# Performance work log

Hardware: AMD Instinct MI355X
Metric: run time of the kernel (lower is better)

Reference implementation:

```python
"""Two-layer bidirectional hybrid encoder trunk (Griffin-style parallel gated branches).

Per layer:
  h = RMSNorm(x)
  z = h @ W_in   (one combined projection; columns split among mixers A, B, C and three gate blocks)
  A: dilated sliding-window attention, 3 head groups with (window, dilation) = (128,1), (512,4), (2048,16),
     keys gathered by stride, QK-norm, shared T5 relative bias; the group outputs are merged per position
     weighted by their softmax denominators.
  B: 2-D neighbourhood attention on the (ROWS x GRID_W) token grid, min(8,ROWS) x 16 clamped window,
     QK-norm, learned per-head 2-D relative position bias.
  C: grouped-query attention (8 q heads, 2 kv heads), QK-norm, 2-D axial rotary (row / column), 128-query blocks.
  merged = sum_b sigmoid(gate_b(h)) * (o_b @ P_b);  x = x + merged @ W_o
  x = x + SwiGLU(RMSNorm(x))

Inputs:  x (BATCH, SEQ, D_MODEL) float32 plus parameters (leading DEPTH axis = per-layer).
Output:  (BATCH, SEQ, D_MODEL).
"""
import math
import jax, jax.numpy as jnp
from jax import lax
import numpy as np

D_MODEL = 1024
BATCH = 2
SEQ = 8192
DEPTH = 2

HEAD_DIM = 64
GRID_W = 64
RMS_EPS = 1e-6
NEG = -1e30
A_PATTERNS = ((128, 1), (512, 4), (2048, 16))
A_GROUPS = 3
A_HEADS = 4
A_W = A_GROUPS * A_HEADS * HEAD_DIM
A_OUT = A_HEADS * HEAD_DIM
B_HEADS = 8
B_W = B_HEADS * HEAD_DIM
B_WIN_ROWS = 8
B_WIN_COLS = 16
B_QCOLS = 16
B_KCOLS = 32
C_Q_HEADS = 8
C_KV_HEADS = 2
C_QW = C_Q_HEADS * HEAD_DIM
C_KVW = C_KV_HEADS * HEAD_DIM
C_QBLOCK = 128
ROPE_THETA = 10000.0
ROPE_AXIS_DIM = HEAD_DIM // 2
T5_BUCKETS = 32
T5_MAX_DIST = 1024
N_BRANCH = 3
GATE_W = N_BRANCH * D_MODEL
IN_SIZES = (A_W, A_W, A_W, B_W, B_W, B_W, C_QW, C_KVW, C_KVW, GATE_W)
IN_W = sum(IN_SIZES)
D_FF = math.ceil(8 * D_MODEL / 3 / 256) * 256


def rms_norm(x, g):
    xf = x.astype(jnp.float32)
    y = xf * lax.rsqrt(jnp.mean(xf * xf, axis=-1, keepdims=True) + RMS_EPS)
    return (y * g.astype(jnp.float32)).astype(x.dtype)


def t5_bucket(rel):
    half = T5_BUCKETS // 2
    max_exact = half // 2
    ret = jnp.where(rel > 0, half, 0)
    n = jnp.abs(rel)
    nf = jnp.maximum(n, 1).astype(jnp.float32)
    large = max_exact + (jnp.log(nf / max_exact) / math.log(T5_MAX_DIST / max_exact)
                         * (half - max_exact)).astype(jnp.int32)
    large = jnp.minimum(large, half - 1)
    return ret + jnp.where(n < max_exact, n, large)


def t5_dilated_bias(table_g, window, rate):
    R = window // (2 * rate)
    i = jnp.arange(R)[:, None]
    j = jnp.arange(3 * R)[None, :]
    rel = (j - R - i) * rate
    return jnp.transpose(table_g[t5_bucket(rel)], (2, 0, 1)).astype(jnp.float32)


def dilated_window_attn(q, k, v, bias, window, rate):
    B, S, H, hd = q.shape
    R = window // (2 * rate)
    L = S // rate
    nb = -(-L // R)
    Lp = nb * R

    def to_sub(t):
        t = t.reshape(B, L, rate, H, hd).transpose(0, 2, 1, 3, 4)
        return jnp.pad(t, ((0, 0), (0, 0), (0, Lp - L), (0, 0), (0, 0)))

    def key_blocks(t):
        tp = jnp.pad(to_sub(t), ((0, 0), (0, 0), (R, R), (0, 0), (0, 0)))
        tp = tp.reshape(B, rate, nb + 2, R, H, hd)
        return jnp.concatenate([tp[:, :, :-2], tp[:, :, 1:-1], tp[:, :, 2:]], axis=3)

    qs = to_sub(q).reshape(B, rate, nb, R, H, hd)
    kb, vb = key_blocks(k), key_blocks(v)
    s = jnp.einsum('brnqhd,brnkhd->brnhqk', qs, kb,
                   preferred_element_type=jnp.float32) * (hd ** -0.5) + bias
    i = jnp.arange(R)[:, None]
    j = jnp.arange(3 * R)[None, :]
    in_win = jnp.abs(j - R - i) <= R
    kpos = jnp.arange(nb)[:, None] * R + jnp.arange(3 * R)[None, :] - R
    valid = (kpos >= 0) & (kpos < L)
    mask = in_win[None, :, :] & valid[:, None, :]
    s = jnp.where(mask[:, None], s, NEG)
    m = jnp.max(s, axis=-1, keepdims=True)
    e = jnp.exp(s - m)
    den = jnp.sum(e, axis=-1, keepdims=True)
    p = (e / den).astype(v.dtype)
    lse = (m + jnp.log(den))[..., 0]
    o = jnp.einsum('brnhqk,brnkhd->brnqhd', p, vb)
    o = o.reshape(B, rate, Lp, H, hd)[:, :, :L].transpose(0, 2, 1, 3, 4).reshape(B, S, H, hd)
    lse = lse.transpose(0, 1, 2, 4, 3).reshape(B, rate, Lp, H)[:, :, :L]
    lse = lse.transpose(0, 2, 1, 3).reshape(B, S, H)
    return o, lse


def neighbourhood_attn(q, k, v, rpb):
    B, S, H, hd = q.shape
    rows = S // GRID_W
    kh = min(B_WIN_ROWS, rows)
    qg = q.reshape(B, rows, GRID_W, H, hd)
    kg = k.reshape(B, rows, GRID_W, H, hd)
    vg = v.reshape(B, rows, GRID_W, H, hd)
    n_cb = GRID_W // B_QCOLS
    mb = jnp.arange(n_cb)
    cs = jnp.clip(mb * B_QCOLS - B_WIN_COLS // 2, 0, GRID_W - B_KCOLS)
    kcol = cs[:, None] + jnp.arange(B_KCOLS)[None, :]
    qcol = mb[:, None] * B_QCOLS + jnp.arange(B_QCOLS)[None, :]
    c0 = jnp.clip(qcol - B_WIN_COLS // 2, 0, GRID_W - B_WIN_COLS)
    col_ok = (kcol[:, None, :] >= c0[..., None]) & (kcol[:, None, :] < c0[..., None] + B_WIN_COLS)
    dc_idx = jnp.clip(kcol[:, None, :] - qcol[..., None] + B_WIN_COLS - 1, 0, 2 * B_WIN_COLS - 2)
    scale = hd ** -0.5

    def one_row(i):
        rs = jnp.clip(i - kh // 2, 0, rows - kh)
        kr = lax.dynamic_slice_in_dim(kg, rs, kh, axis=1)[:, :, kcol]
        vr = lax.dynamic_slice_in_dim(vg, rs, kh, axis=1)[:, :, kcol]
        qr = lax.dynamic_index_in_dim(qg, i, axis=1, keepdims=False).reshape(B, n_cb, B_QCOLS, H, hd)
        s = jnp.einsum('bmqhd,bamchd->bhmqac', qr, kr, preferred_element_type=jnp.float32) * scale
        dr_idx = rs + jnp.arange(kh) - i + B_WIN_ROWS - 1
        bias = rpb[:, dr_idx[None, None, :, None], dc_idx[:, :, None, :]]
        s = jnp.where(col_ok[:, :, None, :], s + bias.astype(jnp.float32), NEG)
        p = jax.nn.softmax(s.reshape(B, H, n_cb, B_QCOLS, kh * B_KCOLS), axis=-1)
        p = p.reshape(B, H, n_cb, B_QCOLS, kh, B_KCOLS).astype(v.dtype)
        o = jnp.einsum('bhmqac,bamchd->bmqhd', p, vr)
        return o.reshape(B, GRID_W, H, hd)

    o = lax.map(one_row, jnp.arange(rows))
    return o.transpose(1, 0, 2, 3, 4).reshape(B, S, H, hd)


def axial_rope_tables(S):
    t = jnp.arange(S)
    inv = ROPE_THETA ** (-jnp.arange(0, ROPE_AXIS_DIM, 2, dtype=jnp.float32) / ROPE_AXIS_DIM)
    ang_r = (t // GRID_W).astype(jnp.float32)[:, None] * inv[None, :]
    ang_c = (t % GRID_W).astype(jnp.float32)[:, None] * inv[None, :]
    return jnp.cos(ang_r), jnp.sin(ang_r), jnp.cos(ang_c), jnp.sin(ang_c)


def rotate(x, cos, sin):
    x1, x2 = jnp.split(x, 2, axis=-1)
    c = cos[None, :, None, :]
    s = sin[None, :, None, :]
    return jnp.concatenate([x1 * c - x2 * s, x1 * s + x2 * c], axis=-1)


def apply_axial_rope(x, tabs):
    cos_r, sin_r, cos_c, sin_c = tabs
    xf = x.astype(jnp.float32)
    out = jnp.concatenate([rotate(xf[..., :ROPE_AXIS_DIM], cos_r, sin_r),
                           rotate(xf[..., ROPE_AXIS_DIM:], cos_c, sin_c)], axis=-1)
    return out.astype(x.dtype)


def gqa_blocked(q, k, v):
    B, S, Hq, hd = q.shape
    Hkv = k.shape[2]
    G = Hq // Hkv
    nqb = S // C_QBLOCK
    qb = q.reshape(B, nqb, C_QBLOCK, Hkv, G, hd).transpose(1, 0, 2, 3, 4, 5)
    scale = hd ** -0.5

    def blk(qi):
        s = jnp.einsum('bqkgd,bskd->bkgqs', qi, k, preferred_element_type=jnp.float32) * scale
        p = jax.nn.softmax(s, axis=-1).astype(v.dtype)
        return jnp.einsum('bkgqs,bskd->bqkgd', p, v)

    o = lax.map(blk, qb)
    return o.transpose(1, 0, 2, 3, 4, 5).reshape(B, S, Hq, hd)


def hybrid_layer(x, t5_biases, rope_tabs, g1, w_in, qk_g, rpb, p_a, p_b, p_c, w_o, g2, w_up, w_down):
    B, S, D = x.shape
    h = rms_norm(x, g1)
    z = h @ w_in
    cuts = np.cumsum(IN_SIZES)[:-1].tolist()
    qa, ka, va, qb, kb, vb, qc, kc, vc, zg = jnp.split(z, cuts, axis=-1)
    qa = rms_norm(qa.reshape(B, S, A_GROUPS, A_HEADS, HEAD_DIM), qk_g[0])
    ka = rms_norm(ka.reshape(B, S, A_GROUPS, A_HEADS, HEAD_DIM), qk_g[1])
    va = va.reshape(B, S, A_GROUPS, A_HEADS, HEAD_DIM)
    outs, lses = [], []
    for g, (win, rate) in enumerate(A_PATTERNS):
        o_g, l_g = dilated_window_attn(qa[:, :, g], ka[:, :, g], va[:, :, g], t5_biases[g], win, rate)
        outs.append(o_g)
        lses.append(l_g)
    wts = jax.nn.softmax(jnp.stack(lses, axis=2), axis=2)
    o_a = jnp.sum(wts[..., None].astype(x.dtype) * jnp.stack(outs, axis=2), axis=2).reshape(B, S, A_OUT)
    qb = rms_norm(qb.reshape(B, S, B_HEADS, HEAD_DIM), qk_g[2])
    kb = rms_norm(kb.reshape(B, S, B_HEADS, HEAD_DIM), qk_g[3])
    o_b = neighbourhood_attn(qb, kb, vb.reshape(B, S, B_HEADS, HEAD_DIM), rpb).reshape(B, S, B_W)
    qc = apply_axial_rope(rms_norm(qc.reshape(B, S, C_Q_HEADS, HEAD_DIM), qk_g[4]), rope_tabs)
    kc = apply_axial_rope(rms_norm(kc.reshape(B, S, C_KV_HEADS, HEAD_DIM), qk_g[5]), rope_tabs)
    o_c = gqa_blocked(qc, kc, vc.reshape(B, S, C_KV_HEADS, HEAD_DIM)).reshape(B, S, C_QW)
    gates = jax.nn.sigmoid(zg.reshape(B, S, N_BRANCH, D))
    merged = gates[:, :, 0] * (o_a @ p_a) + gates[:, :, 1] * (o_b @ p_b) + gates[:, :, 2] * (o_c @ p_c)
    x = x + merged @ w_o
    u = rms_norm(x, g2) @ w_up
    a, b = jnp.split(u, 2, axis=-1)
    return x + (jax.nn.silu(a) * b) @ w_down


def setup_inputs(seed: int = 0) -> dict:
    key = jax.random.key(seed)
    ks = jax.random.split(key, 14)
    f32 = jnp.float32
    nrm = lambda k, shape, s: jax.random.normal(k, shape, f32) * s
    return {
        "x": nrm(ks[0], (BATCH, SEQ, D_MODEL), 1.0),
        "rel_bias_table": nrm(ks[1], (T5_BUCKETS, A_GROUPS * A_HEADS), 0.3),
        "norm1": 1.0 + nrm(ks[2], (DEPTH, D_MODEL), 0.05),
        "w_in": nrm(ks[3], (DEPTH, D_MODEL, IN_W), D_MODEL ** -0.5),
        "qk_gain": 1.0 + nrm(ks[4], (DEPTH, 6, HEAD_DIM), 0.05),
        "nat_rpb": nrm(ks[5], (DEPTH, B_HEADS, 2 * B_WIN_ROWS - 1, 2 * B_WIN_COLS - 1), 0.3),
        "w_br_a": nrm(ks[6], (DEPTH, A_OUT, D_MODEL), A_OUT ** -0.5),
        "w_br_b": nrm(ks[7], (DEPTH, B_W, D_MODEL), B_W ** -0.5),
        "w_br_c": nrm(ks[8], (DEPTH, C_QW, D_MODEL), C_QW ** -0.5),
        "w_o": nrm(ks[9], (DEPTH, D_MODEL, D_MODEL), D_MODEL ** -0.5),
        "norm2": 1.0 + nrm(ks[10], (DEPTH, D_MODEL), 0.05),
        "w_up": nrm(ks[11], (DEPTH, D_MODEL, 2 * D_FF), D_MODEL ** -0.5),
        "w_down": nrm(ks[12], (DEPTH, D_FF, D_MODEL), D_FF ** -0.5),
    }


def reference(x, rel_bias_table, norm1, w_in, qk_gain, nat_rpb, w_br_a, w_br_b, w_br_c, w_o,
              norm2, w_up, w_down):
    S = x.shape[1]
    t5_biases = [t5_dilated_bias(rel_bias_table[:, g * A_HEADS:(g + 1) * A_HEADS], win, rate)
                 for g, (win, rate) in enumerate(A_PATTERNS)]
    rope_tabs = axial_rope_tables(S)
    for l in range(DEPTH):
        x = hybrid_layer(x, t5_biases, rope_tabs, norm1[l], w_in[l], qk_gain[l], nat_rpb[l],
                         w_br_a[l], w_br_b[l], w_br_c[l], w_o[l], norm2[l], w_up[l], w_down[l])
    return x
```

## Files before the change

kernel.hip:

```cpp
#include <hip/hip_runtime.h>
#include <hip/hip_bf16.h>
#include <cstdio>
#include <cstdint>

#define LAS __attribute__((address_space(3)))
#define GAS __attribute__((address_space(1)))
typedef unsigned short bf16_t;
typedef short bf16x8 __attribute__((ext_vector_type(8)));
typedef short s16x4 __attribute__((ext_vector_type(4)));
typedef float f32x4 __attribute__((ext_vector_type(4)));
typedef float f32x2 __attribute__((ext_vector_type(2)));
typedef float f32x16 __attribute__((ext_vector_type(16)));
typedef unsigned u32x4 __attribute__((ext_vector_type(4)));
typedef unsigned u32x2 __attribute__((ext_vector_type(2)));

constexpr int BATCH = 2, SEQ = 8192, MTOK = BATCH * SEQ, DM = 1024, DEPTH = 2;
constexpr int ZP = 4608;
constexpr int ZQA = 0, ZKA = 768, ZVA = 1536, ZQB = 2304, ZKB = 2816, ZVB = 3328, ZQC = 3840, ZKC = 4352, ZVC = 4480;
constexpr int ZSL = 64;
constexpr size_t ZGOFF = (size_t)12 * 16384 * 64;
constexpr int ZGP = 3072;
constexpr int ZGATE = 768;
constexpr int INW = 7680, NQKV = 4608, NGATE = 3072;
constexpr int OP = 1280;
constexpr int DFF = 2816;
constexpr float RMS_EPS = 1e-6f;
constexpr float LOG2E = 1.4426950408889634f;
constexpr float C2 = 0.125f * LOG2E;
constexpr float NEGBIG = -1e30f;

constexpr size_t MiB = 1u << 20;
constexpr size_t WS_CTL = 0, CTL_ZERO_BYTES = 64 * 1024;
constexpr size_t WS_SSQ = 1 * MiB;
constexpr size_t WS_WIN = 2 * MiB;
constexpr size_t WS_PCAT = 17 * MiB;
constexpr size_t WS_WO = WS_PCAT + 1024 * 1280 * 2;
constexpr size_t WS_WUP = WS_WO + 2 * MiB;
constexpr size_t WS_WDN = WS_WUP + 11 * MiB;
constexpr size_t WS_XB0 = 38 * MiB;
constexpr size_t WS_BIG = 70 * MiB;
constexpr size_t WS_OBUF = 214 * MiB;
constexpr size_t WS_LSE = 254 * MiB;
constexpr size_t WS_END = 256 * MiB;
static_assert(WS_WDN + (size_t)1024 * 2816 * 2 <= WS_XB0, "weights fit");
constexpr int CW_BAR = 4096;

constexpr int RING_BYTES = 131072;
constexpr int LDSCTL_OFF = RING_BYTES, MISC_OFF = LDSCTL_OFF + 320;
constexpr int STG_OFF = 132096, STG_ROW = 144, STG_WAVE = 16 * STG_ROW;
constexpr int RSTAB_OFF = STG_OFF + 8 * STG_WAVE;
constexpr int LDS_BYTES = 151552;
static_assert(MISC_OFF + 128 <= STG_OFF && RSTAB_OFF + 1024 <= LDS_BYTES, "LDS map");

typedef __bf16 bf16x2_t __attribute__((ext_vector_type(2)));
__device__ __forceinline__ unsigned cvt_pk_bf16(float lo, float hi) { f32x2 v = {lo, hi}; bf16x2_t b = __builtin_convertvector(v, bf16x2_t); return __builtin_bit_cast(unsigned, b); }
__device__ __forceinline__ float bf_lo(unsigned u) { return __uint_as_float(u << 16); }
__device__ __forceinline__ float bf_hi(unsigned u) { return __uint_as_float(u & 0xffff0000u); }
__device__ __forceinline__ float fast_exp2(float x) { return __builtin_amdgcn_exp2f(x); }
__device__ __forceinline__ float fast_rcp(float x) { return __builtin_amdgcn_rcpf(x); }
__device__ __forceinline__ float sigmoidf_(float x) { return fast_rcp(1.0f + fast_exp2(-x * LOG2E)); }

struct RsFill { f32x4 a, b, c, d; };
__device__ __forceinline__ void rs_fill_issue(RsFill& f, const float* ssq, int row0, int nrows, int tid) {
    if (tid < nrows) { const f32x4* p = (const f32x4*)(ssq + (size_t)(row0 + tid) * 16); f.a = p[0]; f.b = p[1]; f.c = p[2]; f.d = p[3]; }
}
__device__ __forceinline__ void rs_fill_finish(const RsFill& f, LAS float* tab, int nrows, int tid) {
    if (tid < nrows) { const float sm = ((f.a.x + f.a.y) + (f.a.z + f.a.w)) + ((f.b.x + f.b.y) + (f.b.z + f.b.w)) + ((f.c.x + f.c.y) + (f.c.z + f.c.w)) + ((f.d.x + f.d.y) + (f.d.z + f.d.w));
        tab[tid] = __builtin_amdgcn_rsqf(sm * (1.0f / 1024.0f) + RMS_EPS); }
}
__device__ __forceinline__ void fill_rs_table(LAS float* tab, const float* ssq, int row0, int nrows, int tid) { RsFill f; rs_fill_issue(f, ssq, row0, nrows, tid); rs_fill_finish(f, tab, nrows, tid); }
namespace pg8 {
constexpr int BM = 256, BK = 64, HALF = 128, HTB = HALF * BK * 2, STAGE_BYTES = 8 * HTB, NXCD = 8, WGM = 8;
__host__ __device__ __forceinline__ int lds_byte(int r, int c) { const int st = (r >> 4) * 2 + (c >> 5), rr = r & 15, cc = c & 31, ob = rr * 64 + cc * 2; return st * 1024 + (ob ^ (((ob >> 9) & 1) << 5)); }
__host__ __device__ __forceinline__ void stage_rc(int b, int& R, int& C) { const int st = b / 1024, sb = b % 1024, swz = sb ^ (((sb >> 9) & 1) << 5); R = (st >> 1) * 16 + swz / 64; C = (st & 1) * 32 + (swz % 64) / 2; }

struct Unit { int pm, pn, seg, rowoff, nai; };
template <int NSEG> struct Order {
    int nM, nN, nwg, G, c, ntk, maxr;
    const char* A; const char* Bt; size_t tstepA, tstepB;
    __device__ __forceinline__ void tile_of(int L, Unit& u) const {
        int wgid = L; { const int q = nwg / NXCD, r = nwg % NXCD, xcd = wgid % NXCD, off = wgid / NXCD; wgid = (xcd < r ? xcd * (q + 1) : r * (q + 1) + (xcd - r) * q) + off; }
        const int nig = WGM * nN, gid = wgid / nig, fm = gid * WGM, gsz = (nM - fm) < WGM ? (nM - fm) : WGM;
        u.pm = fm + ((wgid % nig) % gsz); u.pn = (wgid % nig) / gsz; u.rowoff = 0; u.nai = 2;
    }
    __device__ __forceinline__ bool next(int i, Unit& u) const {
        const int ti = i / NSEG; u.seg = i - ti * NSEG;
        if (ti >= maxr) return false;
        const long L = (long)ti * G + c; if (L >= nwg) return false;
        tile_of((int)L, u); return true;
    }
    static __device__ __forceinline__ int koff(int seg) { return NSEG == 1 ? 0 : (seg == 0 ? 0 : (seg == 1 ? 512 : 1536)); }
    __device__ __forceinline__ const char* aptr(const Unit& u) const { return A + (size_t)u.pm * tstepA + koff(u.seg); }
    __device__ __forceinline__ const char* bptr(const Unit& u) const { return Bt + (size_t)u.pn * tstepB + koff(u.seg); }
    __device__ __forceinline__ int nt(const Unit& u) const { return NSEG == 1 ? ntk : (u.seg == 0 ? 4 : 8); }
};
template <int NSEG> __device__ __forceinline__ Order<NSEG> make_order(const bf16_t* A, int lda, const bf16_t* Bt, int ldb, int M, int N, int K, int G, int c) {
    Order<NSEG> o; o.nM = M / BM; o.nN = N / BM; o.nwg = o.nM * o.nN; o.G = G; o.c = c; o.ntk = K / BK; o.maxr = 1 << 20;
    o.A = (const char*)A; o.Bt = (const char*)Bt; o.tstepA = (size_t)BM * lda * 2; o.tstepB = (size_t)BM * ldb * 2; return o;
}

struct NoPre { __device__ __forceinline__ void operator()() const {} };
template <class Epi, class Ord, class Pre = NoPre>
__device__ __forceinline__ void gemm_phase(LAS unsigned char* lds, const Ord S, const int lda, const int ldb, const Epi E, const char* tailA = nullptr, const char* tailB = nullptr, const Pre pre = Pre()) {
    int tid = threadIdx.x; asm volatile("" : "+v"(tid));
    const int wid = __builtin_amdgcn_readfirstlane(tid >> 6), lane = tid & 63, wr = wid >> 2, wc = wid & 3, fr = lane & 15, fq = lane >> 4;
    unsigned voffA[2], voffB[2];
#pragma unroll
    for (int i = 0; i < 2; ++i) { int R, C; stage_rc(tid * 16 + i * 8192, R, C); voffA[i] = (unsigned)(R * lda + C) * 2u; voffB[i] = (unsigned)(R * ldb + C) * 2u; }
    const size_t kstep = (size_t)(BK * 2);
    const size_t hstepA = (size_t)HALF * lda * 2, hstepB = (size_t)HALF * ldb * 2;
    const unsigned ldsw = (unsigned)wid * 1024u;
    const int aoff = lds_byte(wr * 64 + fr, fq * 8), boff = lds_byte(wc * 32 + fr, fq * 8);
#define PG8_SA(b, h) (((b) * 2 + (h)) * HTB)
#define PG8_SB(b, h) ((4 + (b) * 2 + (h)) * HTB)
#define PG8_STAGE(bufoff, gbase, voff) do { _Pragma("unroll") for (int _i = 0; _i < 2; ++_i) \
        __builtin_amdgcn_global_load_lds((const unsigned*)((const char*)(gbase) + (voff)[_i]), (LAS unsigned*)(lds + (bufoff) + ldsw + _i * 8192), 16, 0, 0); } while (0)
#define PG8_LDA(dst, b, h) do { _Pragma("unroll") for (int m = 0; m < 4; ++m) _Pragma("unroll") for (int k = 0; k < 2; ++k) dst[m][k] = *(const LAS bf16x8*)(lds + PG8_SA(b, h) + aoff + m * 2048 + k * 1024); } while (0)
#define PG8_LDB(dst, b, h) do { _Pragma("unroll") for (int n = 0; n < 2; ++n) _Pragma("unroll") for (int k = 0; k < 2; ++k) dst[n][k] = *(const LAS bf16x8*)(lds + PG8_SB(b, h) + boff + n * 2048 + k * 1024); } while (0)
#define PG8_MMA(ai, bj, At, Bt) do { __builtin_amdgcn_s_setprio(1); _Pragma("unroll") for (int m = 0; m < 4; ++m) _Pragma("unroll") for (int n = 0; n < 2; ++n) _Pragma("unroll") for (int k = 0; k < 2; ++k) \
        acc[ai][bj][m][n] = __builtin_amdgcn_mfma_f32_16x16x32_bf16(Bt[n][k], At[m][k], acc[ai][bj][m][n], 0, 0, 0); __builtin_amdgcn_s_setprio(0); } while (0)
#define PG8_WAIT_V(n) asm volatile("s_waitcnt vmcnt(" #n ")" ::: "memory")
#define PG8_WAIT_L(n) asm volatile("s_waitcnt lgkmcnt(" #n ")" ::: "memory")
#define PG8_BAR __builtin_amdgcn_s_barrier()
#define PG8_SCHED __builtin_amdgcn_sched_barrier(0)
    Unit cur, nxt; int ui = 0;
    if (!S.next(0, cur)) return;
    f32x4 acc[2][2][4][2];
#pragma unroll
    for (int a = 0; a < 2; ++a)
#pragma unroll
        for (int b = 0; b < 2; ++b)
#pragma unroll
            for (int m = 0; m < 4; ++m)
#pragma unroll
                for (int n = 0; n < 2; ++n) acc[a][b][m][n] = (f32x4){0.f, 0.f, 0.f, 0.f};
    bf16x8 At[4][2], B0[2][2], B1[2][2];
    const char* cA = S.aptr(cur); const char* cB = S.bptr(cur); int nt = S.nt(cur);
    RsFill rsf; if constexpr (Epi::NEEDS_RS) rs_fill_issue(rsf, E.ssq, cur.pm * 256, 256, tid);
    PG8_STAGE(PG8_SB(0, 0), cB, voffB); PG8_STAGE(PG8_SB(0, 1), cB + hstepB, voffB); PG8_STAGE(PG8_SA(0, 0), cA, voffA); PG8_STAGE(PG8_SA(0, 1), cA + hstepA, voffA);
    if constexpr (Epi::NEEDS_RS) rs_fill_finish(rsf, (LAS float*)(lds + RSTAB_OFF), 256, tid);
    pre();
    if (wr == 1) PG8_BAR;
    PG8_WAIT_V(2); PG8_BAR;
    PG8_STAGE(PG8_SB(1, 0), cB + kstep, voffB); PG8_STAGE(PG8_SA(1, 0), cA + kstep, voffA); PG8_STAGE(PG8_SB(1, 1), cB + hstepB + kstep, voffB);
    PG8_WAIT_V(6); PG8_BAR;
    for (;;) {
        const bool has_next = S.next(ui + 1, nxt);
        const char* nA = has_next ? S.aptr(nxt) : (tailA ? tailA : cA); const char* nB = has_next ? S.bptr(nxt) : (tailB ? tailB : cB);
        for (int t = 0; t < nt; t += 2) {
            const bool last = (t == nt - 2);
            unsigned tk = (unsigned)t * (unsigned)kstep; asm volatile("" : "+s"(tk));
            asm volatile("" : "+v"(voffA[0]), "+v"(voffA[1]), "+v"(voffB[0]), "+v"(voffB[1]));
            const char* a1 = cA + tk + kstep;
            const char* a2 = last ? nA : cA + tk + 2 * kstep; const char* b2 = last ? nB : cB + tk + 2 * kstep;
            const char* a3 = a2 + kstep; const char* b3 = b2 + kstep;
            PG8_LDB(B0, 0, 0); PG8_LDB(B1, 0, 1); PG8_SCHED; PG8_LDA(At, 0, 0); PG8_STAGE(PG8_SA(1, 1), a1 + hstepA, voffA);
            PG8_WAIT_V(8); PG8_WAIT_L(0); PG8_BAR; PG8_MMA(0, 0, At, B0); PG8_MMA(0, 1, At, B1); PG8_BAR; PG8_SCHED;
            PG8_LDA(At, 0, 1); PG8_STAGE(PG8_SB(0, 0), b2, voffB); PG8_STAGE(PG8_SB(0, 1), b2 + hstepB, voffB); PG8_STAGE(PG8_SA(0, 0), a2, voffA);
            PG8_WAIT_V(8); PG8_WAIT_L(0); PG8_BAR; PG8_MMA(1, 0, At, B0); PG8_MMA(1, 1, At, B1); PG8_BAR; PG8_SCHED;
            PG8_LDB(B0, 1, 0); PG8_LDB(B1, 1, 1); PG8_SCHED; PG8_LDA(At, 1, 0); PG8_STAGE(PG8_SA(0, 1), a2 + hstepA, voffA);
            PG8_WAIT_V(8); PG8_WAIT_L(0); PG8_BAR; PG8_MMA(0, 0, At, B0); PG8_MMA(0, 1, At, B1); PG8_BAR; PG8_SCHED;
            PG8_LDA(At, 1, 1); PG8_STAGE(PG8_SB(1, 0), b3, voffB); PG8_STAGE(PG8_SB(1, 1), b3 + hstepB, voffB); PG8_STAGE(PG8_SA(1, 0), a3, voffA);
            PG8_WAIT_V(8); PG8_WAIT_L(0); PG8_BAR; PG8_MMA(1, 0, At, B0); PG8_MMA(1, 1, At, B1); PG8_BAR; PG8_SCHED;
        }
        if (wr == 0) PG8_BAR;
        int fr_ = fr, fq_ = fq; asm volatile("" : "+v"(fr_), "+v"(fq_));
#if defined(EPI_REP)
        if (Epi::IDEMP == EPI_REP) { (void)E(acc, cur, wr, wc, fr_, fq_, lds + STG_OFF + wid * STG_WAVE); }
#endif
        const bool zero = E(acc, cur, wr, wc, fr_, fq_, lds + STG_OFF + wid * STG_WAVE);
        if (!has_next) break;
        if (zero) {
#pragma unroll
        for (int a = 0; a < 2; ++a)
#pragma unroll
            for (int b = 0; b < 2; ++b)
#pragma unroll
                for (int m = 0; m < 4; ++m)
#pragma unroll
                    for (int n = 0; n < 2; ++n) acc[a][b][m][n] = (f32x4){0.f, 0.f, 0.f, 0.f};
        }
        if constexpr (Epi::NEEDS_RS) { if (nxt.pm != cur.pm) {
            asm volatile("s_waitcnt lgkmcnt(0)" ::: "memory"); PG8_BAR; fill_rs_table((LAS float*)(lds + RSTAB_OFF), E.ssq, nxt.pm * 256, 256, tid); asm volatile("s_waitcnt lgkmcnt(0)" ::: "memory"); PG8_BAR; } }
        cur = nxt; cA = nA; cB = nB; nt = S.nt(cur); ++ui;
        if (wr == 1) PG8_BAR;
    }
    PG8_WAIT_V(0);
    PG8_BAR;
#undef PG8_SA
#undef PG8_SB
#undef PG8_STAGE
#undef PG8_LDA
#undef PG8_LDB
#undef PG8_MMA
#undef PG8_WAIT_V
#undef PG8_WAIT_L
#undef PG8_BAR
#undef PG8_SCHED
}

template <class Epi, class Ord>
__device__ __forceinline__ void gemm_half_phase(LAS unsigned char* lds, const Ord S, const int L, const int half, const int lda, const int ldb, const Epi E, const bool prestaged = false) {
    int tid = threadIdx.x; asm volatile("" : "+v"(tid));
    const int wid = __builtin_amdgcn_readfirstlane(tid >> 6), lane = tid & 63, wr = wid >> 2, wc = wid & 3, fr = lane & 15, fq = lane >> 4;
    unsigned voffA[2], voffB[2];
#pragma unroll
    for (int i = 0; i < 2; ++i) { int R, C; stage_rc(tid * 16 + i * 8192, R, C); voffA[i] = (unsigned)(R * lda + C) * 2u; voffB[i] = (unsigned)(R * ldb + C) * 2u; }
    const size_t kstep = (size_t)(BK * 2);
    const size_t hstepA = (size_t)HALF * lda * 2, hstepB = (size_t)HALF * ldb * 2;
    const unsigned ldsw = (unsigned)wid * 1024u;
    const int aoff = lds_byte(wr * 64 + fr, fq * 8), boff = lds_byte(wc * 32 + fr, fq * 8);
#define PG8_SA(b, h) (((b) * 2 + (h)) * HTB)
#define PG8_SB(b, h) ((4 + (b) * 2 + (h)) * HTB)
#define PG8_STAGE(bufoff, gbase, voff) do { _Pragma("unroll") for (int _i = 0; _i < 2; ++_i) \
        __builtin_amdgcn_global_load_lds((const unsigned*)((const char*)(gbase) + (voff)[_i]), (LAS unsigned*)(lds + (bufoff) + ldsw + _i * 8192), 16, 0, 0); } while (0)
#define PG8_LDA(dst, b, h) do { _Pragma("unroll") for (int m = 0; m < 4; ++m) _Pragma("unroll") for (int k = 0; k < 2; ++k) dst[m][k] = *(const LAS bf16x8*)(lds + PG8_SA(b, h) + aoff + m * 2048 + k * 1024); } while (0)
#define PG8_LDB(dst, b, h) do { _Pragma("unroll") for (int n = 0; n < 2; ++n) _Pragma("unroll") for (int k = 0; k < 2; ++k) dst[n][k] = *(const LAS bf16x8*)(lds + PG8_SB(b, h) + boff + n * 2048 + k * 1024); } while (0)
#define PG8_MMA(ai, bj, At, Bt) do { __builtin_amdgcn_s_setprio(1); _Pragma("unroll") for (int m = 0; m < 4; ++m) _Pragma("unroll") for (int n = 0; n < 2; ++n) _Pragma("unroll") for (int k = 0; k < 2; ++k) \
        acc[ai][bj][m][n] = __builtin_amdgcn_mfma_f32_16x16x32_bf16(Bt[n][k], At[m][k], acc[ai][bj][m][n], 0, 0, 0); __builtin_amdgcn_s_setprio(0); } while (0)
#define PG8_WAIT_V(n) asm volatile("s_waitcnt vmcnt(" #n ")" ::: "memory")
#define PG8_WAIT_L(n) asm volatile("s_waitcnt lgkmcnt(" #n ")" ::: "memory")
#define PG8_BAR __builtin_amdgcn_s_barrier()
#define PG8_SCHED __builtin_amdgcn_sched_barrier(0)
    Unit u; S.tile_of(L, u); u.seg = 0; u.rowoff = 128 * half; u.nai = 1;
    f32x4 acc[2][2][4][2];
#pragma unroll
    for (int a = 0; a < 2; ++a)
#pragma unroll
        for (int b = 0; b < 2; ++b)
#pragma unroll
            for (int m = 0; m < 4; ++m)
#pragma unroll
                for (int n = 0; n < 2; ++n) acc[a][b][m][n] = (f32x4){0.f, 0.f, 0.f, 0.f};
    bf16x8 At[4][2], B0[2][2], B1[2][2], Au[4][2], C0[2][2], C1[2][2];
    const char* cA = S.A + (size_t)u.pm * S.tstepA + (size_t)half * hstepA; const char* cB = S.Bt + (size_t)u.pn * S.tstepB; const int nt = S.ntk;
    RsFill rsf; if constexpr (Epi::NEEDS_RS) rs_fill_issue(rsf, E.ssq, u.pm * 256 + 128 * half, 128, tid);
    if (!prestaged) {
        PG8_STAGE(PG8_SB(0, 0), cB, voffB); PG8_STAGE(PG8_SB(0, 1), cB + hstepB, voffB); PG8_STAGE(PG8_SA(0, 0), cA, voffA);
        PG8_STAGE(PG8_SB(1, 0), cB + kstep, voffB); PG8_STAGE(PG8_SB(1, 1), cB + hstepB + kstep, voffB); PG8_STAGE(PG8_SA(1, 0), cA + kstep, voffA);
        PG8_WAIT_V(6); PG8_BAR; }
    PG8_LDB(B0, 0, 0); PG8_LDB(B1, 0, 1); PG8_LDA(At, 0, 0); PG8_WAIT_L(0);
    for (int t = 0; t < nt; t += 2) {
        unsigned tk = (unsigned)t * (unsigned)kstep; asm volatile("" : "+s"(tk));
        asm volatile("" : "+v"(voffA[0]), "+v"(voffA[1]), "+v"(voffB[0]), "+v"(voffB[1]));
        const bool more = (t + 2 < nt);
        PG8_WAIT_V(0); PG8_BAR; PG8_SCHED;
        if (more) { PG8_STAGE(PG8_SB(0, 0), cB + tk + 2 * kstep, voffB); PG8_STAGE(PG8_SB(0, 1), cB + hstepB + tk + 2 * kstep, voffB); PG8_STAGE(PG8_SA(0, 0), cA + tk + 2 * kstep, voffA); }
        PG8_LDB(C0, 1, 0); PG8_LDB(C1, 1, 1); PG8_LDA(Au, 1, 0); PG8_SCHED;
        PG8_MMA(0, 0, At, B0); PG8_MMA(0, 1, At, B1);
        PG8_WAIT_L(0);
        if (more) { PG8_WAIT_V(0); PG8_BAR; PG8_SCHED;
            PG8_STAGE(PG8_SB(1, 0), cB + tk + 3 * kstep, voffB); PG8_STAGE(PG8_SB(1, 1), cB + hstepB + tk + 3 * kstep, voffB); PG8_STAGE(PG8_SA(1, 0), cA + tk + 3 * kstep, voffA);
            PG8_LDB(B0, 0, 0); PG8_LDB(B1, 0, 1); PG8_LDA(At, 0, 0); PG8_SCHED; }
        PG8_MMA(0, 0, Au, C0); PG8_MMA(0, 1, Au, C1);
        PG8_WAIT_L(0);
    }
    if constexpr (Epi::NEEDS_RS) { rs_fill_finish(rsf, (LAS float*)(lds + RSTAB_OFF), 128, tid); PG8_WAIT_L(0); PG8_BAR; }
    int fr_ = fr, fq_ = fq; asm volatile("" : "+v"(fr_), "+v"(fq_));
    (void)E(acc, u, wr, wc, fr_, fq_, lds + STG_OFF + wid * STG_WAVE);
    PG8_WAIT_V(0); PG8_BAR;
#undef PG8_SA
#undef PG8_SB
#undef PG8_STAGE
#undef PG8_LDA
#undef PG8_LDB
#undef PG8_MMA
#undef PG8_WAIT_V
#undef PG8_WAIT_L
#undef PG8_BAR
#undef PG8_SCHED
}
}

__device__ __forceinline__ int zperm(int tok, int lr) { return (tok & ~(SEQ - 1)) + ((tok & ((1 << lr) - 1)) << (13 - lr)) + ((tok & (SEQ - 1)) >> lr); }
__device__ __forceinline__ size_t zplane(int slot) { return (size_t)slot * MTOK * ZSL; }
__device__ __forceinline__ float shx(float v, int o) {
    int l; asm volatile("v_mbcnt_lo_u32_b32 %0, -1, 0\n\tv_mbcnt_hi_u32_b32 %0, -1, %0" : "=v"(l));
    return __int_as_float(__builtin_amdgcn_ds_bpermute((l ^ o) << 2, __float_as_int(v)));
}

__device__ __forceinline__ float row_rs(const float* ssq, int row, int fq) {
    const f32x4 a = *(const f32x4*)(ssq + (size_t)row * 16 + 4 * fq);
    float s = (a.x + a.y) + (a.z + a.w);
    s += shx(s, 16); s += shx(s, 32);
    return __builtin_amdgcn_rsqf(s * (1.0f / 1024.0f) + RMS_EPS);
}
__device__ __forceinline__ float sum_fq4(float x) {
    { auto r = __builtin_amdgcn_permlane32_swap(__float_as_uint(x), __float_as_uint(x), false, false); x = __uint_as_float(r[0]) + __uint_as_float(r[1]); }
    { auto r = __builtin_amdgcn_permlane16_swap(__float_as_uint(x), __float_as_uint(x), false, false); x = __uint_as_float(r[0]) + __uint_as_float(r[1]); }
    return x;
}
#ifndef WT_STORES
#define WT_STORES 1
#endif
__device__ __forceinline__ void store16_wt(void* p, u32x4 v) {
#if WT_STORES
    asm volatile("global_store_dwordx4 %0, %1, off sc1\n\ts_nop 1" :: "v"(p), "v"(v) : "memory");
#else
    *(u32x4*)p = v;
#endif
}
typedef f32x4 acc_t[2][2][4][2];
__device__ __forceinline__ void rows_rs(float (&rs)[8], const float* ssq, int row0, int fq, int nai) {
    f32x4 t[8];
#pragma unroll
    for (int k = 0; k < 8; ++k) t[k] = ((k >> 2) < nai) ? *(const f32x4*)(ssq + (size_t)(row0 + (k >> 2) * 128 + (k & 3) * 16) * 16 + 4 * fq) : (f32x4){1.f, 1.f, 1.f, 1.f};
#pragma unroll
    for (int k = 0; k < 8; ++k) { float s = (t[k].x + t[k].y) + (t[k].z + t[k].w); s += shx(s, 16); s += shx(s, 32); rs[k] = __builtin_amdgcn_rsqf(s * (1.0f / 1024.0f) + RMS_EPS); }
}

struct EpiQKV {
    static constexpr int IDEMP = 1; static constexpr bool NEEDS_RS = true;
    bf16_t* Z; const float* ssq; const float* qkg;
    __device__ __forceinline__ bool operator()(acc_t& acc, const pg8::Unit& u, int wr, int wc, int fr, int fq, LAS unsigned char* stg) const {
        const int pn = u.pn;
        int kind = 0, gi = 0; bool scale = false;
        if (pn < 3) { kind = 1; gi = 0; scale = true; } else if (pn < 6) { kind = 1; gi = 1; } else if (pn < 9) { kind = 0; }
        else if (pn < 11) { kind = 1; gi = 2; scale = true; } else if (pn < 13) { kind = 1; gi = 3; } else if (pn < 15) { kind = 0; }
        else if (pn < 17) { kind = 2; gi = 4; scale = true; } else { if (wc < 2) { kind = 2; gi = 5; } else kind = 0; }
        f32x4 g[2][2];
#pragma unroll
        for (int bj = 0; bj < 2; ++bj)
#pragma unroll
            for (int n = 0; n < 2; ++n) g[bj][n] = kind ? *(const f32x4*)(qkg + gi * 64 + 32 * bj + 16 * n + 4 * fq) : (f32x4){1.f, 1.f, 1.f, 1.f};
        float inv[4];
#pragma unroll
        for (int e = 0; e < 4; ++e) inv[e] = fast_exp2(-(float)(4 * fq + e) * (13.287712379549449f / 16.0f)) * 0.15915494309189535f;
        const float sc = scale ? C2 : 1.0f;
        const LAS float* rstab = (const LAS float*)(stg - (wr * 4 + wc) * STG_WAVE + 8 * STG_WAVE) + wr * 64 + fr;
#pragma unroll
        for (int ai = 0; ai < 2; ++ai)
#pragma unroll
            for (int m = 0; m < 4; ++m) {
                if (ai >= u.nai) continue;
                const int row = u.pm * 256 + u.rowoff + ai * 128 + wr * 64 + m * 16 + fr;
                const float rs = rstab[ai * 128 + m * 16];
                f32x4 v[2][2];
#pragma unroll
                for (int bj = 0; bj < 2; ++bj)
#pragma unroll
                    for (int n = 0; n < 2; ++n) v[bj][n] = acc[ai][bj][m][n] * rs;
                if (kind) {
                    float ss = 0.f;
#pragma unroll
                    for (int bj = 0; bj < 2; ++bj)
#pragma unroll
                        for (int n = 0; n < 2; ++n) { const f32x4 x = v[bj][n]; ss += (x.x * x.x + x.y * x.y) + (x.z * x.z + x.w * x.w); }
                    ss = sum_fq4(ss);
                    const float r = __builtin_amdgcn_rsqf(ss * (1.0f / 64.0f) + RMS_EPS);
#pragma unroll
                    for (int bj = 0; bj < 2; ++bj)
#pragma unroll
                        for (int n = 0; n < 2; ++n) v[bj][n] = v[bj][n] * r * g[bj][n];
                }
                if (kind == 2) {
                    const int t = row & (SEQ - 1); const float pr = (float)(t >> 6), pc = (float)(t & 63);
#pragma unroll
                    for (int bj = 0; bj < 2; ++bj) { const float pos = bj ? pc : pr;
#pragma unroll
                        for (int e = 0; e < 4; ++e) { const float rev = pos * inv[e]; const float c = __builtin_amdgcn_cosf(rev), s = __builtin_amdgcn_sinf(rev);
                            const float x1 = v[bj][0][e], x2 = v[bj][1][e]; v[bj][0][e] = x1 * c - x2 * s; v[bj][1][e] = x1 * s + x2 * c; } }
                }
#pragma unroll
                for (int bj = 0; bj < 2; ++bj)
#pragma unroll
                    for (int n = 0; n < 2; ++n) { const f32x4 x = v[bj][n] * sc; u32x2 w; w.x = cvt_pk_bf16(x.x, x.y); w.y = cvt_pk_bf16(x.z, x.w); *(LAS u32x2*)(stg + fr * STG_ROW + 64 * bj + 32 * n + 8 * fq) = w; }
                { const int lane_ = fq * 16 + fr, r8 = lane_ >> 3, ch = lane_ & 7; const int rowg = row - fr;
                  const u32x4 w0 = *(const LAS u32x4*)(stg + r8 * STG_ROW + 16 * ch), w1 = *(const LAS u32x4*)(stg + (r8 + 8) * STG_ROW + 16 * ch);
                  const int lr_ = (pn < 9) ? 2 * (pn % 3) : 0;
                  bf16_t* zp_ = Z + zplane(4 * pn + wc) + 8 * ch;
                  store16_wt(zp_ + (size_t)zperm(rowg + r8, lr_) * ZSL, w0); store16_wt(zp_ + (size_t)zperm(rowg + r8 + 8, lr_) * ZSL, w1); }
                asm volatile("" ::: "memory");
            }
        return true;
    }
};
struct EpiGate {
    static constexpr int IDEMP = 2; static constexpr bool NEEDS_RS = true;
    bf16_t* G; const float* ssq;
    __device__ __forceinline__ bool operator()(acc_t& acc, const pg8::Unit& u, int wr, int wc, int fr, int fq, LAS unsigned char* stg) const {
        const LAS float* rstab = (const LAS float*)(stg - (wr * 4 + wc) * STG_WAVE + 8 * STG_WAVE) + wr * 64 + fr;
        const int lane_ = fq * 16 + fr, r8 = lane_ >> 3, ch = lane_ & 7;
#pragma unroll
        for (int ai = 0; ai < 2; ++ai)
#pragma unroll
            for (int m = 0; m < 4; ++m) {
                if (ai >= u.nai) continue;
                const int row = u.pm * 256 + u.rowoff + ai * 128 + wr * 64 + m * 16 + fr;
                const float rsn = rstab[ai * 128 + m * 16] * (-LOG2E);
#define GATE_E(v) (1.0f + fast_exp2(fminf((v) * rsn, 60.0f)))
#pragma unroll
                for (int bj = 0; bj < 2; ++bj) { const f32x4 a = acc[ai][bj][m][0], b = acc[ai][bj][m][1]; u32x4 w;
                    w.x = cvt_pk_bf16(GATE_E(a.x), GATE_E(a.y)); w.y = cvt_pk_bf16(GATE_E(a.z), GATE_E(a.w));
                    w.z = cvt_pk_bf16(GATE_E(b.x), GATE_E(b.y)); w.w = cvt_pk_bf16(GATE_E(b.z), GATE_E(b.w));
                    *(LAS u32x4*)(stg + fr * STG_ROW + 64 * bj + 16 * fq) = w; }
#undef GATE_E
                { const u32x4 w0 = *(const LAS u32x4*)(stg + r8 * STG_ROW + 16 * ch), w1 = *(const LAS u32x4*)(stg + (r8 + 8) * STG_ROW + 16 * ch);
                  bf16_t* gp = G + (size_t)(row - fr + r8) * ZGP + 256 * u.pn + 64 * wc + 8 * ch;
                  store16_wt(gp, w0); store16_wt(gp + (size_t)8 * ZGP, w1); }
                asm volatile("" ::: "memory");
            }
        return true;
    }
};
struct EpiBranch {
    static constexpr int IDEMP = 0; static constexpr bool NEEDS_RS = false;
    const bf16_t* G; bf16_t* Mg;
    __device__ __forceinline__ bool operator()(acc_t& acc, const pg8::Unit& u, int wr, int wc, int fr, int fq, LAS unsigned char* stg) const {
        const int seg = u.seg; const int rowb = u.pm * 256 + wr * 64; const int colw = 256 * u.pn + 64 * wc;
        const int lane_ = fq * 16 + fr, r8 = lane_ >> 3, ch = lane_ & 7;
        u32x4 gbuf[2][4];
#define EBR_ISSUE(k, pp) do { const bf16_t* gp_ = G + (size_t)(rowb + ((k) >> 2) * 128 + ((k) & 3) * 16 + r8) * ZGP + seg * 1024 + colw + 8 * ch; \
            gbuf[pp][0] = __builtin_nontemporal_load((const u32x4*)gp_); gbuf[pp][1] = __builtin_nontemporal_load((const u32x4*)(gp_ + (size_t)8 * ZGP)); \
            if (seg < 2) { gbuf[pp][2] = __builtin_nontemporal_load((const u32x4*)(gp_ + 1024)); gbuf[pp][3] = __builtin_nontemporal_load((const u32x4*)(gp_ + (size_t)8 * ZGP + 1024)); } } while (0)
        EBR_ISSUE(0, 0);
#pragma unroll
        for (int k = 0; k < 8; ++k) {
            if (k + 1 < 8) EBR_ISSUE(k + 1, (k + 1) & 1);
            const int ai = k >> 2, m = k & 3; const int rowg = rowb + ai * 128 + m * 16;
            u32x4 gc[2], gn[2];
            *(LAS u32x4*)(stg + r8 * STG_ROW + 16 * ch) = gbuf[k & 1][0]; *(LAS u32x4*)(stg + (r8 + 8) * STG_ROW + 16 * ch) = gbuf[k & 1][1];
            gc[0] = *(const LAS u32x4*)(stg + fr * STG_ROW + 16 * fq); gc[1] = *(const LAS u32x4*)(stg + fr * STG_ROW + 64 + 16 * fq);
            if (seg < 2) {
                *(LAS u32x4*)(stg + r8 * STG_ROW + 16 * ch) = gbuf[k & 1][2]; *(LAS u32x4*)(stg + (r8 + 8) * STG_ROW + 16 * ch) = gbuf[k & 1][3];
                gn[0] = *(const LAS u32x4*)(stg + fr * STG_ROW + 16 * fq); gn[1] = *(const LAS u32x4*)(stg + fr * STG_ROW + 64 + 16 * fq); }
#pragma unroll
            for (int bj = 0; bj < 2; ++bj) {
                const u32x4 gw = gc[bj];
                float f0 = fast_rcp(bf_lo(gw.x)), f1 = fast_rcp(bf_hi(gw.x)), f2 = fast_rcp(bf_lo(gw.y)), f3 = fast_rcp(bf_hi(gw.y)), f4 = fast_rcp(bf_lo(gw.z)), f5 = fast_rcp(bf_hi(gw.z)), f6 = fast_rcp(bf_lo(gw.w)), f7 = fast_rcp(bf_hi(gw.w));
                if (seg < 2) { const u32x4 nw = gn[bj];
                    f0 *= bf_lo(nw.x); f1 *= bf_hi(nw.x); f2 *= bf_lo(nw.y); f3 *= bf_hi(nw.y);
                    f4 *= bf_lo(nw.z); f5 *= bf_hi(nw.z); f6 *= bf_lo(nw.w); f7 *= bf_hi(nw.w); }
                f32x4 a = acc[ai][bj][m][0], b = acc[ai][bj][m][1];
                a.x *= f0; a.y *= f1; a.z *= f2; a.w *= f3; b.x *= f4; b.y *= f5; b.z *= f6; b.w *= f7;
                if (seg < 2) { acc[ai][bj][m][0] = a; acc[ai][bj][m][1] = b; }
                else { u32x4 w; w.x = cvt_pk_bf16(a.x, a.y); w.y = cvt_pk_bf16(a.z, a.w); w.z = cvt_pk_bf16(b.x, b.y); w.w = cvt_pk_bf16(b.z, b.w);
                    *(LAS u32x4*)(stg + fr * STG_ROW + 64 * bj + 16 * fq) = w; } }
            if (seg == 2) { const u32x4 w0 = *(const LAS u32x4*)(stg + r8 * STG_ROW + 16 * ch), w1 = *(const LAS u32x4*)(stg + (r8 + 8) * STG_ROW + 16 * ch);
                bf16_t* mp = Mg + (size_t)(rowg + r8) * DM + colw + 8 * ch;
                store16_wt(mp, w0); store16_wt(mp + (size_t)8 * DM, w1); }
            asm volatile("" ::: "memory");
        }
#undef EBR_ISSUE
        return seg == 2;
    }
};
template <bool RES_F32, bool OUT_F32> struct EpiRes {
    static constexpr int IDEMP = 0; static constexpr bool NEEDS_RS = false;
    const void* xin; float* xout; bf16_t* xb; float* ssq;
    __device__ __forceinline__ bool operator()(acc_t& acc, const pg8::Unit& u, int wr, int wc, int fr, int fq, LAS unsigned char* stg) const {
        const int rowb = u.pm * 256 + wr * 64; const int colw = 256 * u.pn + 64 * wc;
        const int lane_ = fq * 16 + fr, r8 = lane_ >> 3, ch = lane_ & 7;
        f32x4 buf[2][4]; u32x4 bbuf[2][2];
        const float* xf = (const float*)xin; const bf16_t* xh = (const bf16_t*)xin;
#define ERES_ISSUE(k, pp) do { const size_t row_ = (size_t)(rowb + ((k) >> 2) * 128 + ((k) & 3) * 16 + r8); \
            if (RES_F32) { const size_t off_ = row_ * DM + colw + 4 * ch; buf[pp][0] = __builtin_nontemporal_load((const f32x4*)(xf + off_)); buf[pp][1] = __builtin_nontemporal_load((const f32x4*)(xf + off_ + (size_t)8 * DM)); \
                buf[pp][2] = __builtin_nontemporal_load((const f32x4*)(xf + off_ + 32)); buf[pp][3] = __builtin_nontemporal_load((const f32x4*)(xf + off_ + (size_t)8 * DM + 32)); } \
            else { const size_t off_ = row_ * DM + colw + 8 * ch; bbuf[pp][0] = __builtin_nontemporal_load((const u32x4*)(xh + off_)); bbuf[pp][1] = __builtin_nontemporal_load((const u32x4*)(xh + off_ + (size_t)8 * DM)); } } while (0)
        ERES_ISSUE(0, 0);
#pragma unroll
        for (int k = 0; k < 8; ++k) {
            if (k + 1 < 8) ERES_ISSUE(k + 1, (k + 1) & 1);
            const int ai = k >> 2, m = k & 3; const int rowg = rowb + ai * 128 + m * 16;
            float sq = 0.f; f32x4 x[4];
            if (!RES_F32) {
                *(LAS u32x4*)(stg + r8 * STG_ROW + 16 * ch) = bbuf[k & 1][0]; *(LAS u32x4*)(stg + (r8 + 8) * STG_ROW + 16 * ch) = bbuf[k & 1][1];
#pragma unroll
                for (int q = 0; q < 4; ++q) { const u32x2 rw = *(const LAS u32x2*)(stg + fr * STG_ROW + 64 * (q >> 1) + 32 * (q & 1) + 8 * fq);
                    x[q] = (f32x4){bf_lo(rw.x), bf_hi(rw.x), bf_lo(rw.y), bf_hi(rw.y)} + acc[ai][q >> 1][m][q & 1]; } }
#pragma unroll
            for (int bj = 0; bj < 2; ++bj) {
                if (RES_F32) {
                    *(LAS f32x4*)(stg + r8 * STG_ROW + 16 * ch) = buf[k & 1][2 * bj]; *(LAS f32x4*)(stg + (r8 + 8) * STG_ROW + 16 * ch) = buf[k & 1][2 * bj + 1];
                    const f32x4 r0 = *(const LAS f32x4*)(stg + fr * STG_ROW + 16 * fq), r1 = *(const LAS f32x4*)(stg + fr * STG_ROW + 64 + 16 * fq);
                    x[2 * bj] = r0 + acc[ai][bj][m][0]; x[2 * bj + 1] = r1 + acc[ai][bj][m][1]; }
                if (OUT_F32) {
                    *(LAS f32x4*)(stg + fr * STG_ROW + 16 * fq) = x[2 * bj]; *(LAS f32x4*)(stg + fr * STG_ROW + 64 + 16 * fq) = x[2 * bj + 1];
                    const f32x4 w0 = *(const LAS f32x4*)(stg + r8 * STG_ROW + 16 * ch), w1 = *(const LAS f32x4*)(stg + (r8 + 8) * STG_ROW + 16 * ch);
                    float* gp = xout + (size_t)(rowg + r8) * DM + colw + 32 * bj + 4 * ch;
                    __builtin_nontemporal_store(w0, (f32x4*)gp); __builtin_nontemporal_store(w1, (f32x4*)(gp + (size_t)8 * DM)); } }
            if (xb) {
#pragma unroll
                for (int q = 0; q < 4; ++q) sq += (x[q].x * x[q].x + x[q].y * x[q].y) + (x[q].z * x[q].z + x[q].w * x[q].w);
#pragma unroll
                for (int q = 0; q < 4; ++q) { u32x2 w; w.x = cvt_pk_bf16(x[q].x, x[q].y); w.y = cvt_pk_bf16(x[q].z, x[q].w); *(LAS u32x2*)(stg + fr * STG_ROW + 64 * (q >> 1) + 32 * (q & 1) + 8 * fq) = w; }
                const u32x4 w0 = *(const LAS u32x4*)(stg + r8 * STG_ROW + 16 * ch), w1 = *(const LAS u32x4*)(stg + (r8 + 8) * STG_ROW + 16 * ch);
                bf16_t* gp = xb + (size_t)(rowg + r8) * DM + colw + 8 * ch;
                store16_wt(gp, w0); store16_wt(gp + (size_t)8 * DM, w1);
                sq = sum_fq4(sq); if (fq == 0) ssq[(size_t)(rowg + fr) * 16 + u.pn * 4 + wc] = sq; }
            asm volatile("" ::: "memory");
        }
#undef ERES_ISSUE
        return true;
    }
};
struct EpiSwiglu {
    static constexpr int IDEMP = 3; static constexpr bool NEEDS_RS = true;
    bf16_t* H; const float* ssq;
    __device__ __forceinline__ bool operator()(acc_t& acc, const pg8::Unit& u, int wr, int wc, int fr, int fq, LAS unsigned char* stg) const {
        const LAS float* rstab = (const LAS float*)(stg - (wr * 4 + wc) * STG_WAVE + 8 * STG_WAVE) + wr * 64 + fr;
#pragma unroll
        for (int ai = 0; ai < 2; ++ai)
#pragma unroll
            for (int m = 0; m < 4; ++m) {
                if (ai >= u.nai) continue;
                const int row = u.pm * 256 + u.rowoff + ai * 128 + wr * 64 + m * 16 + fr;
                const float rs = rstab[ai * 128 + m * 16];
                float h[8];
#pragma unroll
                for (int n = 0; n < 2; ++n) { const f32x4 a = acc[ai][0][m][n] * rs, b = acc[ai][1][m][n] * rs;
#pragma unroll
                    for (int e = 0; e < 4; ++e) h[4 * n + e] = a[e] * sigmoidf_(a[e]) * b[e]; }
                u32x4 w; w.x = cvt_pk_bf16(h[0], h[1]); w.y = cvt_pk_bf16(h[2], h[3]); w.z = cvt_pk_bf16(h[4], h[5]); w.w = cvt_pk_bf16(h[6], h[7]);
                store16_wt(H + (size_t)row * DFF + 128 * u.pn + 32 * wc + 8 * fq, w);
                asm volatile("" ::: "memory");
            }
        return true;
    }
};

namespace att {
typedef LAS const char* lds_cptr;
__device__ __forceinline__ int crow(int r, int hi) { return (r & 3) + 8 * (r >> 2) + 4 * hi; }
constexpr int NSLOT = 5, SLOTB = 8192, LDS_K = 0, LDS_V = NSLOT * SLOTB, LDS_WS = 2 * NSLOT * SLOTB, LDS_OST = LDS_WS + 8 * 256, LDS_TAB = LDS_OST + 8 * 4096, LDS_END = LDS_TAB + 8192;
static_assert(LDS_END <= RING_BYTES, "attention LDS");
__device__ __forceinline__ void glds16(const void* gsrc, unsigned lds_dst) { unsigned keep;
    asm volatile("s_mov_b32 %0, m0\n\ts_mov_b32 m0, %2\n\ts_nop 0\n\tglobal_load_lds_dwordx4 %1, off\n\ts_mov_b32 m0, %0" : "=&s"(keep) : "v"(gsrc), "s"(lds_dst) : "memory"); }
#define ATT_WAIT_BAR(N) asm volatile("s_waitcnt vmcnt(" #N ") lgkmcnt(0)\n\ts_barrier" ::: "memory")
#define ATT_LBAR() asm volatile("s_waitcnt lgkmcnt(0)\n\ts_barrier" ::: "memory")
#define MFMA32(a, b, c) __builtin_amdgcn_mfma_f32_32x32x16_bf16(a, b, c, 0, 0, 0)
__device__ __forceinline__ void qkt(f32x16& p0, f32x16& p1, lds_cptr kb, const bf16x8* qr, const f32x16& c0, const f32x16& c1) {
#pragma unroll
    for (int d0 = 0; d0 < 4; ++d0) {
        const bf16x8 b0 = *(const LAS bf16x8*)(kb + d0 * 2048);
        const bf16x8 b1 = *(const LAS bf16x8*)(kb + d0 * 2048 + 512);
        if (d0 == 0) { p0 = MFMA32(b0, qr[0], c0); p1 = MFMA32(b1, qr[0], c1); }
        else { p0 = MFMA32(b0, qr[d0], p0); p1 = MFMA32(b1, qr[d0], p1); } }
}
__device__ __forceinline__ float rowmax(const f32x16& p0, const f32x16& p1) {
    float a = fmaxf(p0[0], p1[0]);
#pragma unroll
    for (int r = 1; r < 16; ++r) a = fmaxf(a, fmaxf(p0[r], p1[r]));
    auto rr = __builtin_amdgcn_permlane32_swap(__float_as_uint(a), __float_as_uint(a), false, false);
    return fmaxf(__uint_as_float(rr[0]), __uint_as_float(rr[1]));
}
template <unsigned KS> __device__ __forceinline__ void pv(f32x16* o, int vb, int vbB, bf16x8 pa0, bf16x8 pa1, bf16x8 pa2, bf16x8 pa3) {
#pragma unroll
    for (int d0 = 0; d0 < 2; ++d0) { s16x4 lo[4], hi[4];
#pragma unroll
        for (int ks = 0; ks < 4; ++ks) if ((KS >> ks) & 1u) {
            asm volatile("ds_read_b64_tr_b16 %0,%1 offset:%c2" : "=&v"(lo[ks]) : "v"(ks < 2 ? vb : vbB), "i"(d0 * 4096 + (ks & 1) * 1024) : "memory");
            asm volatile("ds_read_b64_tr_b16 %0,%1 offset:%c2" : "=&v"(hi[ks]) : "v"(ks < 2 ? vb : vbB), "i"(d0 * 4096 + (ks & 1) * 1024 + 512) : "memory"); }
        asm volatile("s_waitcnt lgkmcnt(0)" ::: "memory"); __builtin_amdgcn_sched_barrier(0);
#define PK(k) (bf16x8){lo[k][0], lo[k][1], lo[k][2], lo[k][3], hi[k][0], hi[k][1], hi[k][2], hi[k][3]}
        if (KS & 1u) o[d0] = MFMA32(pa0, PK(0), o[d0]);
        if (KS & 2u) o[d0] = MFMA32(pa1, PK(1), o[d0]);
        if (KS & 4u) o[d0] = MFMA32(pa2, PK(2), o[d0]);
        if (KS & 8u) o[d0] = MFMA32(pa3, PK(3), o[d0]);
#undef PK
    }
}
template <unsigned L0, unsigned L1, bool HASCM, class P> __device__ __forceinline__ void att_step(const P& p, int j, int wid, f32x16& cm0, f32x16& cm1, lds_cptr kb, lds_cptr kbB, int vb, int vbB, const bf16x8* qr,
                                                                             float& mhat, float& lrun, f32x16* o, LAS float* wsf, bool& first, int r32, int hi) {
    f32x16 p0, p1, c0, c1;
    p.template cinit<L0, L1>(c0, c1, cm0, cm1, mhat, j, wid, r32, hi);
#pragma unroll
    for (int d0 = 0; d0 < 4; ++d0) {
        if (L0) { const bf16x8 b0 = *(const LAS bf16x8*)(kb + d0 * 2048); p0 = MFMA32(b0, qr[d0], d0 == 0 ? c0 : p0); }
        if (L1) { const bf16x8 b1 = *(const LAS bf16x8*)(kbB + d0 * 2048); p1 = MFMA32(b1, qr[d0], d0 == 0 ? c1 : p1); }
        if (HASCM && d0 == 1) __builtin_amdgcn_sched_barrier(0); }
    float s4[4] = {0.f, 0.f, 0.f, 0.f};
#pragma unroll
    for (int r = 0; r < 16; ++r) { if ((L0 >> r) & 1u) { p0[r] = fast_exp2(p0[r]); s4[r & 3] += p0[r]; } else p0[r] = 0.f; if ((L1 >> r) & 1u) { p1[r] = fast_exp2(p1[r]); s4[r & 3] += p1[r]; } else p1[r] = 0.f; }
    lrun += (s4[0] + s4[1]) + (s4[2] + s4[3]);
    u32x4 pw0, pw1, pw2, pw3;
    pw0 = (u32x4){cvt_pk_bf16(p0[0], p0[1]), cvt_pk_bf16(p0[2], p0[3]), cvt_pk_bf16(p0[4], p0[5]), cvt_pk_bf16(p0[6], p0[7])};
    pw1 = (u32x4){cvt_pk_bf16(p0[8], p0[9]), cvt_pk_bf16(p0[10], p0[11]), cvt_pk_bf16(p0[12], p0[13]), cvt_pk_bf16(p0[14], p0[15])};
    pw2 = (u32x4){cvt_pk_bf16(p1[0], p1[1]), cvt_pk_bf16(p1[2], p1[3]), cvt_pk_bf16(p1[4], p1[5]), cvt_pk_bf16(p1[6], p1[7])};
    pw3 = (u32x4){cvt_pk_bf16(p1[8], p1[9]), cvt_pk_bf16(p1[10], p1[11]), cvt_pk_bf16(p1[12], p1[13]), cvt_pk_bf16(p1[14], p1[15])};
    constexpr unsigned KS = ((L0 & 0x00FFu) ? 1u : 0u) | ((L0 & 0xFF00u) ? 2u : 0u) | ((L1 & 0x00FFu) ? 4u : 0u) | ((L1 & 0xFF00u) ? 8u : 0u);
    pv<KS>(o, vb, vbB, __builtin_bit_cast(bf16x8, pw0), __builtin_bit_cast(bf16x8, pw1), __builtin_bit_cast(bf16x8, pw2), __builtin_bit_cast(bf16x8, pw3));
}
template <class P> __device__ __forceinline__ void unit_simple(const P& p, bool prestaged, const P& pn, bool has_next, const float Bref, LAS char* shm) {
    int tid = threadIdx.x; asm volatile("" : "+v"(tid));
    const int lane = tid & 63, r32 = lane & 31, hi = lane >> 5; const int wid = __builtin_amdgcn_readfirstlane(tid >> 6);
    const unsigned lds0 = (unsigned)(uintptr_t)shm;
    LAS float* wsf = (LAS float*)(shm + LDS_WS) + wid * 64;
    const unsigned kdst = lds0 + LDS_K + wid * 1024, vdst = lds0 + LDS_V + wid * 1024;
    const int vb0 = (int)(lds0 + LDS_V) + ((lane >> 4) & 1) * 32 + (lane & 3) * 8 + (4 * hi + ((lane & 15) >> 2)) * 64;
    const lds_cptr kp0 = (lds_cptr)shm + LDS_K + hi * 1024 + r32 * 16;
    const int NT = p.ntiles();
#define ATT_STAGE_P(pp, j, slot) do { const bf16_t* kp_ = (pp).kptr((j), lane) + wid * 8; const bf16_t* vp_ = (pp).vptr((j), 16 * (wid & 3) + (lane >> 2)) + (wid >> 2) * 32 + (lane & 3) * 8; \
        glds16(kp_, (unsigned)__builtin_amdgcn_readfirstlane(kdst + (slot) * SLOTB)); glds16(vp_, (unsigned)__builtin_amdgcn_readfirstlane(vdst + (slot) * SLOTB)); } while (0)
#define ATT_STAGE(j, slot) ATT_STAGE_P(p, j, slot)
    constexpr int NPRE = (P::KIND == 2) ? 5 : 4;
    bf16x8 qr[4];
    { const bf16_t* qrow = p.qrow(wid, r32);
#pragma unroll
      for (int d0 = 0; d0 < 4; ++d0) qr[d0] = *(const bf16x8*)(qrow + d0 * 16 + hi * 8); }
    asm volatile("" ::: "memory");
    if (!prestaged) {
#pragma unroll
        for (int j0 = 0; j0 < NPRE; ++j0) if (j0 < NT) ATT_STAGE(j0, j0); }
    float mrun = Bref, lrun = 0.f; f32x16 o[2]; o[0] = f32x16{}; o[1] = f32x16{}; bool first = false;
    f32x16 cm0 = f32x16{}, cm1 = f32x16{}; p.prep(cm0, cm1, wid, r32, hi);
    if constexpr (P::KIND == 2) {
#pragma unroll
        for (int st = 0; st < 3; ++st) {
            if (st == 0) { ATT_WAIT_BAR(2); } else { ATT_WAIT_BAR(0); }
            if (st == 1) ATT_STAGE(5, 0);
            const int t = (wid >> 1) + st, sl = (t == 5) ? 0 : t;
            if (p.active(t, wid)) {
                const lds_cptr kb = kp0 + sl * SLOTB; const int vb = vb0 + sl * SLOTB;
                if (st == 0 && (wid & 1))       att_step<0x0000u, 0xFFFFu, false>(p, t, wid, cm0, cm1, kb, kb + 512, vb, vb + 2048, qr, mrun, lrun, o, wsf, first, r32, hi);
                else if (st == 2 && !(wid & 1)) att_step<0xFFFFu, 0x0000u, false>(p, t, wid, cm0, cm1, kb, kb + 512, vb, vb + 2048, qr, mrun, lrun, o, wsf, first, r32, hi);
                else                            att_step<0xFFFFu, 0xFFFFu, false>(p, t, wid, cm0, cm1, kb, kb + 512, vb, vb + 2048, qr, mrun, lrun, o, wsf, first, r32, hi);
            }
        }
    } else {
    int slot = 0, slot4 = 4;
    for (int j = 0; j < NT; ++j) {
        const int rem = NT - 1 - j;
        if (rem >= 3) { ATT_WAIT_BAR(6); } else if (rem == 2) { ATT_WAIT_BAR(4); } else if (rem == 1) { ATT_WAIT_BAR(2); } else { ATT_WAIT_BAR(0); }
        if (j + 4 < NT) ATT_STAGE(j + 4, slot4);
        if (p.active(j, wid)) {
            const lds_cptr kb = kp0 + slot * SLOTB; const int vb = vb0 + slot * SLOTB;
            const int pat = p.pattern(j, wid);
            if constexpr (P::KIND == 1) {
                if (pat == 1) att_step<0xFFFFu, 0x000Fu, true>(p, j, wid, cm0, cm1, kb, kb + 512, vb, vb + 2048, qr, mrun, lrun, o, wsf, first, r32, hi);
                else          att_step<0xF000u, 0xFFFFu, true>(p, j, wid, cm0, cm1, kb, kb + 512, vb, vb + 2048, qr, mrun, lrun, o, wsf, first, r32, hi);
            } else if constexpr (P::KIND == 2) {
                if (pat == 3)      att_step<0x0000u, 0xFFFFu, false>(p, j, wid, cm0, cm1, kb, kb + 512, vb, vb + 2048, qr, mrun, lrun, o, wsf, first, r32, hi);
                else if (pat == 4) att_step<0xFFFFu, 0x0000u, false>(p, j, wid, cm0, cm1, kb, kb + 512, vb, vb + 2048, qr, mrun, lrun, o, wsf, first, r32, hi);
                else               att_step<0xFFFFu, 0xFFFFu, false>(p, j, wid, cm0, cm1, kb, kb + 512, vb, vb + 2048, qr, mrun, lrun, o, wsf, first, r32, hi);
            } else att_step<0xFFFFu, 0xFFFFu, false>(p, j, wid, cm0, cm1, kb, kb + 512, vb, vb + 2048, qr, mrun, lrun, o, wsf, first, r32, hi);
        }
        slot = (slot == NSLOT - 1) ? 0 : slot + 1; slot4 = (slot4 == NSLOT - 1) ? 0 : slot4 + 1;
    }
    }
    ATT_LBAR();
    if (has_next) { const int NTn = pn.ntiles();
#pragma unroll
        for (int j0 = 0; j0 < NPRE; ++j0) if (j0 < NTn) ATT_STAGE_P(pn, j0, j0); }
    { auto rr = __builtin_amdgcn_permlane32_swap(__float_as_uint(lrun), __float_as_uint(lrun), false, false); lrun = __uint_as_float(rr[0]) + __uint_as_float(rr[1]); }
    if (p.skip_out()) return;
    p.store_lse(wid, r32, hi, mrun, lrun);
    if (hi == 0) wsf[32 + r32] = lrun;
    asm volatile("s_waitcnt lgkmcnt(0)" ::: "memory");
    float rli[16];
#pragma unroll
    for (int r = 0; r < 16; ++r) rli[r] = fast_rcp(wsf[32 + crow(r, hi)]);
    { LAS bf16_t* stg = (LAS bf16_t*)(shm + LDS_OST) + wid * 2048;
#pragma unroll
      for (int r = 0; r < 16; ++r) { const int orow = crow(r, hi);
#pragma unroll
        for (int d0 = 0; d0 < 2; ++d0) { const float v = o[d0][r] * rli[r]; stg[orow * 64 + d0 * 32 + r32] = (bf16_t)(cvt_pk_bf16(v, v) & 0xffffu); } }
      asm volatile("s_waitcnt lgkmcnt(0)" ::: "memory");
#pragma unroll
      for (int i = 0; i < 4; ++i) { const int row = i * 8 + (lane >> 3), ch = lane & 7; const u32x4 v = *(const LAS u32x4*)(stg + row * 64 + ch * 8); *(u32x4*)(p.optr(wid, row) + ch * 8) = v; } }
#undef ATT_STAGE
#undef ATT_STAGE_P
}

struct PolC {
    static constexpr int KIND = 0;
    const bf16_t* Z; bf16_t* O; int b, h, qb;
    __device__ __forceinline__ int ntiles() const { return SEQ / 64; }
    __device__ __forceinline__ const bf16_t* qrow(int wid, int r32) const { return Z + (size_t)(b * SEQ + qb * 256 + wid * 32 + r32) * ZP + ZQC + 64 * h; }
    __device__ __forceinline__ const bf16_t* kptr(int j, int row) const { return Z + (size_t)(b * SEQ + 64 * j + row) * ZP + ZKC + 64 * (h >> 2); }
    __device__ __forceinline__ const bf16_t* vptr(int j, int row) const { return Z + (size_t)(b * SEQ + 64 * j + row) * ZP + ZVC + 64 * (h >> 2); }
    __device__ __forceinline__ bool active(int, int) const { return true; }
    __device__ __forceinline__ void prep(f32x16&, f32x16&, int, int, int) const {}
    template <unsigned L0, unsigned L1> __device__ __forceinline__ void cinit(f32x16& c0, f32x16& c1, const f32x16&, const f32x16&, float mhat, int, int, int, int) const {
#pragma unroll
        for (int r = 0; r < 16; ++r) { c0[r] = -mhat; c1[r] = -mhat; } }
    __device__ __forceinline__ bool skip_out() const { return false; }
    __device__ __forceinline__ int pattern(int, int) const { return 0; }
    __device__ __forceinline__ void store_lse(int, int, int, float, float) const {}
    __device__ __forceinline__ bf16_t* optr(int wid, int row) const { return O + (size_t)(b * SEQ + qb * 256 + wid * 32 + row) * OP + 768 + 64 * h; }
};
struct PolB {
    static constexpr int KIND = 1;
    const bf16_t* Z; bf16_t* O; const LAS float* tab; int b, h, i0, kr0, nt;
    __device__ __forceinline__ int ntiles() const { return nt; }
    __device__ __forceinline__ const bf16_t* qrow(int wid, int r32) const { return Z + (size_t)(b * SEQ + (i0 + (wid >> 1)) * 64 + 32 * (wid & 1) + r32) * ZP + ZQB + 64 * h; }
    __device__ __forceinline__ const bf16_t* kptr(int j, int row) const { return Z + (size_t)(b * SEQ + (kr0 + j) * 64 + row) * ZP + ZKB + 64 * h; }
    __device__ __forceinline__ const bf16_t* vptr(int j, int row) const { return Z + (size_t)(b * SEQ + (kr0 + j) * 64 + row) * ZP + ZVB + 64 * h; }
    __device__ __forceinline__ bool active(int j, int wid) const { const int gi = i0 + (wid >> 1); int rs = gi - 4; rs = rs < 0 ? 0 : (rs > 120 ? 120 : rs); const int kr = kr0 + j; return kr >= rs && kr <= rs + 7; }
    __device__ __forceinline__ void prep(f32x16& cm0, f32x16& cm1, int wid, int r32, int hi) const {
        const int c = 32 * (wid & 1) + r32; int c0 = c - 8; c0 = c0 < 0 ? 0 : (c0 > 48 ? 48 : c0);
#pragma unroll
        for (int r = 0; r < 16; ++r) { const int k0 = crow(r, hi), k1 = k0 + 32; cm0[r] = (k0 >= c0 && k0 < c0 + 16) ? 0.f : NEGBIG; cm1[r] = (k1 >= c0 && k1 < c0 + 16) ? 0.f : NEGBIG; }
    }
    template <unsigned L0, unsigned L1> __device__ __forceinline__ void cinit(f32x16& c0, f32x16& c1, const f32x16& cm0, const f32x16& cm1, float, int j, int wid, int r32, int hi) const {
        const int gi = i0 + (wid >> 1), c = 32 * (wid & 1) + r32; const int dr = kr0 + j - gi + 7;
        const LAS float* base = tab + dr * 128 + (48 + 15 + 4 * hi - c);
#pragma unroll
        for (int r = 0; r < 16; ++r) { const int kc = (r & 3) + 8 * (r >> 2); c0[r] = ((L0 >> r) & 1u) ? base[kc] + cm0[r] : 0.f; c1[r] = ((L1 >> r) & 1u) ? base[kc + 32] + cm1[r] : 0.f; }
    }
    __device__ __forceinline__ bool skip_out() const { return false; }
    __device__ __forceinline__ int pattern(int, int wid) const { return (wid & 1) ? 2 : 1; }
    __device__ __forceinline__ void store_lse(int, int, int, float, float) const {}
    __device__ __forceinline__ bf16_t* optr(int wid, int row) const { return O + (size_t)(b * SEQ + (i0 + (wid >> 1)) * 64 + 32 * (wid & 1) + row) * OP + 256 + 64 * h; }
};
constexpr int B2_NSLOT = 4, B2_K = 0, B2_V = B2_NSLOT * SLOTB, B2_WS = 2 * B2_NSLOT * SLOTB, B2_OST = B2_WS + 8 * 256, B2_TAB = B2_OST + 8 * 4096, B2_END = B2_TAB + 16 * 128 * 4;
static_assert(B2_END <= RING_BYTES, "mixer B LDS");
struct PolB2 {
    const LAS float* tab; int i0, R0;
    template <unsigned L0, unsigned L1> __device__ __forceinline__ void cinit(f32x16& c0, f32x16& c1, const f32x16& cm0, const f32x16&, float, int s, int wid, int r32, int hi) const {
        const int p = wid >> 2, mb = wid & 3; int cs = 16 * mb - 8; cs = cs < 0 ? 0 : (cs > 32 ? 32 : cs);
        const int qrow = i0 + 2 * p + (r32 >> 4), qcol = 16 * mb + (r32 & 15); int rsq = qrow - 4; rsq = rsq < 0 ? 0 : (rsq > 120 ? 120 : rsq);
        const int krA = R0 + 2 * s, krB = krA + 1;
        const int drA = (krA >= rsq && krA <= rsq + 7) ? krA - qrow + 7 : 15, drB = (krB >= rsq && krB <= rsq + 7) ? krB - qrow + 7 : 15;
        const int off = 48 + 15 + cs + 4 * hi - qcol;
        const LAS float* bA = tab + drA * 128 + off; const LAS float* bB = tab + drB * 128 + off;
#pragma unroll
        for (int r = 0; r < 16; ++r) { const int kc = (r & 3) + 8 * (r >> 2); c0[r] = ((L0 >> r) & 1u) ? bA[kc] + cm0[r] : 0.f; c1[r] = ((L1 >> r) & 1u) ? bB[kc] + cm0[r] : 0.f; }
    }
};
__device__ __forceinline__ void unit_b2(const bf16_t* Z, bf16_t* O, const LAS float* tab, int b, int h, int i0, const float Bref, LAS char* shm) {
    int tid = threadIdx.x; asm volatile("" : "+v"(tid));
    const int lane = tid & 63, r32 = lane & 31, hi = lane >> 5; const int wid = __builtin_amdgcn_readfirstlane(tid >> 6);
    const int p = wid >> 2, mb = wid & 3; int cs = 16 * mb - 8; cs = cs < 0 ? 0 : (cs > 32 ? 32 : cs);
    int R0 = i0 - 4; R0 = R0 < 0 ? 0 : (R0 > 120 ? 120 : R0); int rs3 = i0 - 1; rs3 = rs3 < 0 ? 0 : (rs3 > 120 ? 120 : rs3);
    const int NS = (rs3 + 8 - R0 + 1) >> 1, NR = 2 * NS;
    const unsigned lds0 = (unsigned)(uintptr_t)shm;
    LAS float* wsf = (LAS float*)(shm + B2_WS) + wid * 64;
    const unsigned kdst = lds0 + B2_K + wid * 1024, vdst = lds0 + B2_V + wid * 1024;
    const int vbl = (int)(lds0 + B2_V) + cs * 64 + ((lane >> 4) & 1) * 32 + (lane & 3) * 8 + (4 * hi + ((lane & 15) >> 2)) * 64;
    const lds_cptr kpl = (lds_cptr)shm + B2_K + hi * 1024 + (cs + r32) * 16;
    const bf16_t* Zb = Z + (size_t)(b * SEQ) * ZP + 64 * h;
#define B2_STAGE(ri) do { int kr_ = R0 + (ri); kr_ = kr_ > 127 ? 127 : kr_; const int sl_ = (ri) & (B2_NSLOT - 1); \
        const bf16_t* kp_ = Zb + (size_t)(kr_ * 64 + lane) * ZP + ZKB + wid * 8; const bf16_t* vp_ = Zb + (size_t)(kr_ * 64 + 16 * (wid & 3) + (lane >> 2)) * ZP + ZVB + (wid >> 2) * 32 + (lane & 3) * 8; \
        glds16(kp_, (unsigned)__builtin_amdgcn_readfirstlane(kdst + sl_ * SLOTB)); glds16(vp_, (unsigned)__builtin_amdgcn_readfirstlane(vdst + sl_ * SLOTB)); } while (0)
#pragma unroll
    for (int ri = 0; ri < 4; ++ri) B2_STAGE(ri);
    const int qrow = i0 + 2 * p + (r32 >> 4), qcol = 16 * mb + (r32 & 15);
    bf16x8 qr[4];
    { const bf16_t* qp = Zb + (size_t)(qrow * 64 + qcol) * ZP + ZQB;
#pragma unroll
      for (int d0 = 0; d0 < 4; ++d0) qr[d0] = *(const bf16x8*)(qp + d0 * 16 + hi * 8); }
    float mrun = Bref, lrun = 0.f; f32x16 o[2]; o[0] = f32x16{}; o[1] = f32x16{}; bool first = false;
    f32x16 cm0, cm1 = f32x16{};
    { int c0w = qcol - 8; c0w = c0w < 0 ? 0 : (c0w > 48 ? 48 : c0w);
#pragma unroll
      for (int r = 0; r < 16; ++r) { const int kc = cs + crow(r, hi); cm0[r] = (kc >= c0w && kc < c0w + 16) ? -Bref : NEGBIG; } }
    const PolB2 P{tab, i0, R0};
    int rs0p = i0 + 2 * p - 4; rs0p = rs0p < 0 ? 0 : (rs0p > 120 ? 120 : rs0p); int rs1p = i0 + 2 * p - 3; rs1p = rs1p < 0 ? 0 : (rs1p > 120 ? 120 : rs1p);
    for (int s = 0; s < NS; ++s) {
        if (s == 0) { ATT_WAIT_BAR(4); } else { ATT_WAIT_BAR(0); }
        if (s >= 1 && 2 * s + 2 < NR) { B2_STAGE(2 * s + 2); B2_STAGE(2 * s + 3); }
        const int krA = R0 + 2 * s;
        if (krA + 1 >= rs0p && krA <= rs1p + 7) {
            const int slA = (2 * s) & (B2_NSLOT - 1), slB = (2 * s + 1) & (B2_NSLOT - 1);
            const lds_cptr kbA = kpl + slA * SLOTB, kbB = kpl + slB * SLOTB; const int vbA = vbl + slA * SLOTB, vbB = vbl + slB * SLOTB;
            if (mb == 0)      att_step<0x0FFFu, 0x0FFFu, true>(P, s, wid, cm0, cm1, kbA, kbB, vbA, vbB, qr, mrun, lrun, o, wsf, first, r32, hi);
            else if (mb == 3) att_step<0xFFF0u, 0xFFF0u, true>(P, s, wid, cm0, cm1, kbA, kbB, vbA, vbB, qr, mrun, lrun, o, wsf, first, r32, hi);
            else              att_step<0xFFFFu, 0xFFFFu, true>(P, s, wid, cm0, cm1, kbA, kbB, vbA, vbB, qr, mrun, lrun, o, wsf, first, r32, hi);
        }
    }
    ATT_LBAR();
    { auto rr = __builtin_amdgcn_permlane32_swap(__float_as_uint(lrun), __float_as_uint(lrun), false, false); lrun = __uint_as_float(rr[0]) + __uint_as_float(rr[1]); }
    if (hi == 0) wsf[32 + r32] = lrun;
    asm volatile("s_waitcnt lgkmcnt(0)" ::: "memory");
    float rli[16];
#pragma unroll
    for (int r = 0; r < 16; ++r) rli[r] = fast_rcp(wsf[32 + crow(r, hi)]);
    { LAS bf16_t* stg = (LAS bf16_t*)(shm + B2_OST) + wid * 2048;
#pragma unroll
      for (int r = 0; r < 16; ++r) { const int orow = crow(r, hi);
#pragma unroll
        for (int d0 = 0; d0 < 2; ++d0) { const float v = o[d0][r] * rli[r]; stg[orow * 64 + d0 * 32 + r32] = (bf16_t)(cvt_pk_bf16(v, v) & 0xffffu); } }
      asm volatile("s_waitcnt lgkmcnt(0)" ::: "memory");
      bf16_t* Ob = O + (size_t)(b * SEQ) * OP + 256 + 64 * h;
#pragma unroll
      for (int i = 0; i < 4; ++i) { const int row = i * 8 + (lane >> 3), ch = lane & 7; const u32x4 v = *(const LAS u32x4*)(stg + row * 64 + ch * 8);
          *(u32x4*)(Ob + (size_t)((i0 + 2 * p + (row >> 4)) * 64 + 16 * mb + (row & 15)) * OP + ch * 8) = v; } }
    ATT_LBAR();
#undef B2_STAGE
}
__device__ __forceinline__ void unit_b8(const bf16_t* Z, bf16_t* O, const LAS float* tab, int b, int h, int i0, const float Bref, LAS char* shm) {
    int tid = threadIdx.x; asm volatile("" : "+v"(tid));
    const int lane = tid & 63, r32 = lane & 31, hi = lane >> 5; const int wid = __builtin_amdgcn_readfirstlane(tid >> 6);
    const int p = wid >> 2, mb = wid & 3; int cs = 16 * mb - 8; cs = cs < 0 ? 0 : (cs > 32 ? 32 : cs);
    int R0 = i0 - 4; R0 = R0 < 0 ? 0 : (R0 > 120 ? 120 : R0); int rsl = i0 + 3; rsl = rsl < 0 ? 0 : (rsl > 120 ? 120 : rsl);
    const int NS = (rsl + 8 - R0 + 1) >> 1, NR = 2 * NS;
    const unsigned lds0 = (unsigned)(uintptr_t)shm;
    LAS float* wsf = (LAS float*)(shm + B2_WS) + wid * 64;
    const unsigned kdst = lds0 + B2_K + wid * 1024, vdst = lds0 + B2_V + wid * 1024;
    const int vbl = (int)(lds0 + B2_V) + cs * 64 + ((lane >> 4) & 1) * 32 + (lane & 3) * 8 + (4 * hi + ((lane & 15) >> 2)) * 64;
    const lds_cptr kpl = (lds_cptr)shm + B2_K + hi * 1024 + (cs + r32) * 16;
    const bf16_t* ZbQ = Z + zplane(36 + h) + (size_t)(b * SEQ) * ZSL; const bf16_t* ZbK = Z + zplane(44 + h) + (size_t)(b * SEQ) * ZSL; const bf16_t* ZbV = Z + zplane(52 + h) + (size_t)(b * SEQ) * ZSL;
#define B8_STAGE(ri) do { int kr_ = R0 + (ri); kr_ = kr_ > 127 ? 127 : kr_; const int sl_ = (ri) & (B2_NSLOT - 1); \
        const bf16_t* kp_ = ZbK + (size_t)(kr_ * 64 + lane) * ZSL + wid * 8; const bf16_t* vp_ = ZbV + (size_t)(kr_ * 64 + 16 * (wid & 3) + (lane >> 2)) * ZSL + (wid >> 2) * 32 + (lane & 3) * 8; \
        glds16(kp_, (unsigned)__builtin_amdgcn_readfirstlane(kdst + sl_ * SLOTB)); glds16(vp_, (unsigned)__builtin_amdgcn_readfirstlane(vdst + sl_ * SLOTB)); } while (0)
    const int qcol = 16 * mb + (r32 & 15), qrowA = i0 + 2 * p + (r32 >> 4), qrowB = qrowA + 4;
    bf16x8 qa[4], qb[4];
    { const bf16_t* qp = ZbQ + (size_t)(qrowA * 64 + qcol) * ZSL; const bf16_t* qq = ZbQ + (size_t)(qrowB * 64 + qcol) * ZSL;
#pragma unroll
      for (int d0 = 0; d0 < 4; ++d0) { qa[d0] = *(const bf16x8*)(qp + d0 * 16 + hi * 8); qb[d0] = *(const bf16x8*)(qq + d0 * 16 + hi * 8); } }
    asm volatile("" ::: "memory");
#pragma unroll
    for (int ri = 0; ri < 4; ++ri) B8_STAGE(ri);
    float mrun = Bref, lrA = 0.f, lrB = 0.f; f32x16 oa[2], ob[2]; oa[0] = f32x16{}; oa[1] = f32x16{}; ob[0] = f32x16{}; ob[1] = f32x16{}; bool first = false;
    f32x16 cm0, cm1 = f32x16{};
    { int c0w = qcol - 8; c0w = c0w < 0 ? 0 : (c0w > 48 ? 48 : c0w);
#pragma unroll
      for (int r = 0; r < 16; ++r) { const int kc = cs + crow(r, hi); cm0[r] = (kc >= c0w && kc < c0w + 16) ? -Bref : NEGBIG; } }
    const PolB2 PA{tab, i0, R0}, PB{tab, i0 + 4, R0};
    int a0 = i0 + 2 * p - 4; a0 = a0 < 0 ? 0 : (a0 > 120 ? 120 : a0); int a1 = i0 + 2 * p - 3; a1 = a1 < 0 ? 0 : (a1 > 120 ? 120 : a1);
    int b0 = i0 + 2 * p;     b0 = b0 < 0 ? 0 : (b0 > 120 ? 120 : b0); int b1 = i0 + 2 * p + 1; b1 = b1 < 0 ? 0 : (b1 > 120 ? 120 : b1);
#define B8_STEP(PP, QQ, LR, OO) do { __builtin_amdgcn_sched_barrier(0); \
        if (mb == 0)      att_step<0x0FFFu, 0x0FFFu, true>(PP, s, wid, cm0, cm1, kbA, kbB, vbA, vbB, QQ, mrun, LR, OO, wsf, first, r32, hi); \
        else if (mb == 3) att_step<0xFFF0u, 0xFFF0u, true>(PP, s, wid, cm0, cm1, kbA, kbB, vbA, vbB, QQ, mrun, LR, OO, wsf, first, r32, hi); \
        else              att_step<0xFFFFu, 0xFFFFu, true>(PP, s, wid, cm0, cm1, kbA, kbB, vbA, vbB, QQ, mrun, LR, OO, wsf, first, r32, hi); \
        __builtin_amdgcn_sched_barrier(0); } while (0)
#pragma unroll 1
    for (int s = 0; s < NS; ++s) {
        if (s == 0) { ATT_WAIT_BAR(4); } else { ATT_WAIT_BAR(0); }
        if (s >= 1 && 2 * s + 2 < NR) { B8_STAGE(2 * s + 2); B8_STAGE(2 * s + 3); }
        const int krA = R0 + 2 * s;
        const int slA = (2 * s) & (B2_NSLOT - 1), slB = (2 * s + 1) & (B2_NSLOT - 1);
        const lds_cptr kbA = kpl + slA * SLOTB, kbB = kpl + slB * SLOTB; const int vbA = vbl + slA * SLOTB, vbB = vbl + slB * SLOTB;
        if (krA + 1 >= a0 && krA <= a1 + 7) B8_STEP(PA, qa, lrA, oa);
        if (krA + 1 >= b0 && krA <= b1 + 7) B8_STEP(PB, qb, lrB, ob);
    }
    ATT_LBAR();
    bf16_t* Ob = O + (size_t)(b * SEQ) * OP + 256 + 64 * h;
    LAS bf16_t* stg = (LAS bf16_t*)(shm + B2_OST) + wid * 2048;
#define B8_OUT(LR, OO, ROW0) do { float l_ = LR; \
        { auto rr = __builtin_amdgcn_permlane32_swap(__float_as_uint(l_), __float_as_uint(l_), false, false); l_ = __uint_as_float(rr[0]) + __uint_as_float(rr[1]); } \
        if (hi == 0) wsf[32 + r32] = l_; \
        asm volatile("s_waitcnt lgkmcnt(0)" ::: "memory"); \
        _Pragma("unroll") for (int r = 0; r < 16; ++r) { const int orow = crow(r, hi); const float rl_ = fast_rcp(wsf[32 + orow]); \
            _Pragma("unroll") for (int d0 = 0; d0 < 2; ++d0) { const float v = OO[d0][r] * rl_; stg[orow * 64 + d0 * 32 + r32] = (bf16_t)(cvt_pk_bf16(v, v) & 0xffffu); } } \
        asm volatile("s_waitcnt lgkmcnt(0)" ::: "memory"); \
        _Pragma("unroll") for (int i = 0; i < 4; ++i) { const int row = i * 8 + (lane >> 3), ch = lane & 7; const u32x4 v = *(const LAS u32x4*)(stg + row * 64 + ch * 8); \
            *(u32x4*)(Ob + (size_t)(((ROW0) + (row >> 4)) * 64 + 16 * mb + (row & 15)) * OP + ch * 8) = v; } \
        asm volatile("s_waitcnt lgkmcnt(0)" ::: "memory"); } while (0)
    B8_OUT(lrA, oa, i0 + 2 * p);
    B8_OUT(lrB, ob, i0 + 4 + 2 * p);
    ATT_LBAR();
#undef B8_STAGE
#undef B8_STEP
#undef B8_OUT
}
struct PolA {
    static constexpr int KIND = 2;
    bf16_t* Z; float* LSE; const LAS float* tab; int b, g, h, rate, rho, u, nblk; bool dry;
    __device__ __forceinline__ int ntiles() const { return 6; }
    __device__ __forceinline__ size_t tokrow(int didx) const { return (size_t)(b * SEQ + didx * rate + rho); }
    __device__ __forceinline__ size_t zrow(int didx) const { return (size_t)(b * SEQ + rho * (SEQ / rate) + didx); }
    __device__ __forceinline__ const bf16_t* qrow(int wid, int r32) const { return Z + zplane(4 * g + h) + zrow(256 * u + 32 * wid + r32) * ZSL; }
    __device__ __forceinline__ int blk(int j) const { int bj = 4 * u - 1 + j; return bj < 0 ? 0 : (bj >= nblk ? nblk - 1 : bj); }
    __device__ __forceinline__ const bf16_t* kptr(int j, int row) const { return Z + zplane(12 + 4 * g + h) + zrow(64 * blk(j) + row) * ZSL; }
    __device__ __forceinline__ const bf16_t* vptr(int j, int row) const { return Z + zplane(24 + 4 * g + h) + zrow(64 * blk(j) + row) * ZSL; }
    __device__ __forceinline__ bool active(int j, int wid) const { const int bj = 4 * u - 1 + j, d = bj - (4 * u + (wid >> 1)); return bj >= 0 && bj < nblk && d >= -1 && d <= 1; }
    __device__ __forceinline__ void prep(f32x16&, f32x16&, int, int, int) const {}
    template <unsigned L0, unsigned L1> __device__ __forceinline__ void cinit(f32x16& c0, f32x16& c1, const f32x16&, const f32x16&, float mhat, int j, int wid, int r32, int hi) const {
        const int qi = 256 * u + 32 * wid + r32; const LAS float* base = tab + (64 * (4 * u - 1 + j) - qi + 4 * hi + 127);
#pragma unroll
        for (int r = 0; r < 16; ++r) { const int kc = (r & 3) + 8 * (r >> 2); c0[r] = L0 ? base[kc] - mhat : 0.f; c1[r] = L1 ? base[kc + 32] - mhat : 0.f; }
    }
    __device__ __forceinline__ bool skip_out() const { return dry; }
    __device__ __forceinline__ int pattern(int j, int wid) const { const int d = (4 * u - 1 + j) - (4 * u + (wid >> 1)); return (d < 0 && (wid & 1)) ? 3 : ((d > 0 && !(wid & 1)) ? 4 : 0); }
    __device__ __forceinline__ void store_lse(int wid, int r32, int hi, float m, float l) const {
        if (hi == 0) LSE[tokrow(256 * u + 32 * wid + r32) * 12 + g * 4 + h] = (m + __builtin_amdgcn_logf(l)) * 0.6931471805599453f;
    }
    __device__ __forceinline__ bf16_t* optr(int wid, int row) const { return Z + zplane(4 * g + h) + zrow(256 * u + 32 * wid + row) * ZSL; }
};
__device__ __forceinline__ int t5_bucket(int rel) {
    const int ret = rel > 0 ? 16 : 0; const int n = rel < 0 ? -rel : rel;
    const float nf = (float)(n < 1 ? 1 : n);
    int large = 8 + (int)(__logf(nf / 8.0f) / 4.852030263919617f * 8.0f);
    large = large > 15 ? 15 : large;
    return ret + (n < 8 ? n : large);
}
}

namespace attp {
using bf16=__hip_bfloat16;
__device__ __forceinline__ int crow(int r,int hi){return (r&3)+8*(r>>2)+4*hi;}
#define SBAR() __builtin_amdgcn_sched_barrier(0)
constexpr int NSLOT=3, SLOTB=8192;
constexpr int NW=8, QBLK=32, KVBLK=64; constexpr int LDS_K=0, LDS_V=NSLOT*SLOTB, LDS_WS=2*NSLOT*SLOTB, LDS_OST=LDS_WS+NW*64*4, LDS_BYTES=LDS_OST+NW*4096;
__device__ __forceinline__ void glds16(const void*gsrc,unsigned lds_dst){unsigned keep;
  asm volatile("s_mov_b32 %0, m0\n\ts_mov_b32 m0, %2\n\ts_nop 0\n\tglobal_load_lds_dwordx4 %1, off\n\ts_mov_b32 m0, %0":"=&s"(keep):"v"(gsrc),"s"(lds_dst):"memory");}
__device__ __forceinline__ float max3f(float a,float b,float c){float r;asm("v_max3_f32 %0, %1, %2, %3":"=v"(r):"v"(a),"v"(b),"v"(c));return r;}
__device__ __forceinline__ float max2f(float a,float b){float r;asm("v_max_f32_e32 %0, %1, %2":"=v"(r):"v"(a),"v"(b));return r;}
__device__ __forceinline__ float fadd_s(float a,float b){float r;asm("v_add_f32_e32 %0, %1, %2":"=v"(r):"v"(a),"v"(b));return r;}
__device__ __forceinline__ float fsub_s(float a,float b){float r;asm("v_sub_f32_e32 %0, %1, %2":"=v"(r):"v"(a),"v"(b));return r;}
typedef float f32x2_t __attribute__((ext_vector_type(2)));
__device__ __forceinline__ unsigned cvtpk_s(float lo,float hi){f32x2_t v={lo,hi};bf16x2_t b=__builtin_convertvector(v,bf16x2_t);return __builtin_bit_cast(unsigned,b);}
#define WAIT_BAR(N) asm volatile("s_waitcnt vmcnt(" #N ") lgkmcnt(0)\n\ts_barrier":::"memory")

typedef __attribute__((address_space(3))) const char* lds_cptr;
__device__ __forceinline__ void qkt(f32x16&p0,f32x16&p1,lds_cptr Kslot,const bf16x8*qr,const f32x16&negm,int r32,int hi){
  lds_cptr kb=Kslot+hi*1024+r32*16;
  #pragma unroll
  for(int d0=0;d0<4;++d0){
    const bf16x8 b0=*(const __attribute__((address_space(3))) bf16x8*)(kb+d0*2048);
    const bf16x8 b1=*(const __attribute__((address_space(3))) bf16x8*)(kb+d0*2048+512);
    if(d0==0){p0=__builtin_amdgcn_mfma_f32_32x32x16_bf16(b0,qr[0],negm,0,0,0);p1=__builtin_amdgcn_mfma_f32_32x32x16_bf16(b1,qr[0],negm,0,0,0);}
    else{p0=__builtin_amdgcn_mfma_f32_32x32x16_bf16(b0,qr[d0],p0,0,0,0);p1=__builtin_amdgcn_mfma_f32_32x32x16_bf16(b1,qr[d0],p1,0,0,0);}}
}
typedef short v4i16_t __attribute__((ext_vector_type(4)));
__device__ __forceinline__ void kload8(bf16x8*kf,lds_cptr kp){
  kf[0]=*(const __attribute__((address_space(3))) bf16x8*)(kp);      kf[1]=*(const __attribute__((address_space(3))) bf16x8*)(kp+512);
  kf[2]=*(const __attribute__((address_space(3))) bf16x8*)(kp+2048); kf[3]=*(const __attribute__((address_space(3))) bf16x8*)(kp+2560);
  kf[4]=*(const __attribute__((address_space(3))) bf16x8*)(kp+4096); kf[5]=*(const __attribute__((address_space(3))) bf16x8*)(kp+4608);
  kf[6]=*(const __attribute__((address_space(3))) bf16x8*)(kp+6144); kf[7]=*(const __attribute__((address_space(3))) bf16x8*)(kp+6656);
}
__device__ __forceinline__ void kload2(bf16x8*kf,lds_cptr kp,int j){ kf[2*j]=*(const __attribute__((address_space(3))) bf16x8*)(kp+j*2048); kf[2*j+1]=*(const __attribute__((address_space(3))) bf16x8*)(kp+j*2048+512); }
__device__ __forceinline__ s16x4 vtr(lds_cptr p){ return __builtin_bit_cast(s16x4,__builtin_amdgcn_ds_read_tr16_b64_v4i16((__attribute__((address_space(3))) v4i16_t*)p)); }
__device__ __forceinline__ float rowmax(const f32x16&p0,const f32x16&p1){
  float a=max3f(p0[0],p0[1],p1[0]),b=max3f(p0[2],p0[3],p1[1]);a=max3f(a,p1[2],p1[3]);
  #pragma unroll
  for(int r=4;r<16;r+=4){a=max3f(a,p0[r],p0[r+1]);b=max3f(b,p0[r+2],p0[r+3]);a=max3f(a,p1[r],p1[r+1]);b=max3f(b,p1[r+2],p1[r+3]);}
  const float m=max2f(a,b);
  auto rr=__builtin_amdgcn_permlane32_swap(__float_as_uint(m),__float_as_uint(m),false,false);
  return max2f(__uint_as_float(rr[0]),__uint_as_float(rr[1]));
}
__device__ __forceinline__ void pv(f32x16*o,int vb,bf16x8 pa0,bf16x8 pa1,bf16x8 pa2,bf16x8 pa3){
  #pragma unroll
  for(int d0=0;d0<2;++d0){s16x4 lo[4],hi[4];
    #pragma unroll
    for(int ks=0;ks<4;++ks){
      asm volatile("ds_read_b64_tr_b16 %0,%1 offset:%c2":"=&v"(lo[ks]):"v"(vb),"i"(d0*4096+ks*1024):"memory");
      asm volatile("ds_read_b64_tr_b16 %0,%1 offset:%c2":"=&v"(hi[ks]):"v"(vb),"i"(d0*4096+ks*1024+512):"memory");}
    asm volatile("s_waitcnt lgkmcnt(0)":::"memory");SBAR();
    #define PK(k) (bf16x8){lo[k][0],lo[k][1],lo[k][2],lo[k][3],hi[k][0],hi[k][1],hi[k][2],hi[k][3]}
    o[d0]=__builtin_amdgcn_mfma_f32_32x32x16_bf16(pa0,PK(0),o[d0],0,0,0);
    o[d0]=__builtin_amdgcn_mfma_f32_32x32x16_bf16(pa1,PK(1),o[d0],0,0,0);
    o[d0]=__builtin_amdgcn_mfma_f32_32x32x16_bf16(pa2,PK(2),o[d0],0,0,0);
    o[d0]=__builtin_amdgcn_mfma_f32_32x32x16_bf16(pa3,PK(3),o[d0],0,0,0);
    #undef PK
  }
}
#ifndef ATTN_STORE16
#define ATTN_STORE16(p,v) (*(u32x4*)(p)=(v))
#endif
template<int THRL,int KP,int OPITCH,bool FIXREF> __device__ __forceinline__ void attn_unit(const bf16*Qw,const bf16*__restrict__ Kh,const bf16*__restrict__ Vh,bf16*Ow,const int NT,const float Bref,__attribute__((address_space(3))) char*shm){
  int tid=threadIdx.x; asm volatile("":"+v"(tid)); const int lane=tid&63,r32=lane&31,hi=lane>>5; const int wid=__builtin_amdgcn_readfirstlane(tid>>6);
  const unsigned lds0=(unsigned)(uintptr_t)shm;
  __attribute__((address_space(3))) float*wsf=(__attribute__((address_space(3))) float*)(shm+LDS_WS)+wid*64;
  const bf16*ksrc=Kh+(long)lane*KP+wid*8;
  const bf16*vsrc=Vh+(long)(16*(wid&3)+(lane>>2))*KP+(wid>>2)*32+(lane&3)*8;
  const unsigned kdst=lds0+LDS_K+wid*1024, vdst=lds0+LDS_V+wid*1024;
  #define DMA_K(t,slot) glds16(ksrc+(long)(t)*KVBLK*KP,(unsigned)__builtin_amdgcn_readfirstlane(kdst+(slot)))
  #define DMA_V(t,slot) glds16(vsrc+(long)(t)*KVBLK*KP,(unsigned)__builtin_amdgcn_readfirstlane(vdst+(slot)))
  const int vb0=(int)(lds0+LDS_V)+((lane>>4)&1)*32+(lane&3)*8+(4*hi+((lane&15)>>2))*64;
  bf16x8 kf[8];
  const lds_cptr shm3=(lds_cptr)shm; const lds_cptr kp0=shm3+LDS_K+hi*1024+r32*16; const lds_cptr vp0=shm3+LDS_V+((lane>>4)&1)*32+(lane&3)*8+(4*hi+((lane&15)>>2))*64;
  DMA_K(0,0);DMA_V(0,0);DMA_K(1,SLOTB);
  bf16x8 qr[4];
  #pragma unroll
  for(int d0=0;d0<4;++d0)qr[d0]=*reinterpret_cast<const bf16x8*>(&Qw[(long)r32*KP+d0*16+hi*8]);
  float mhat=FIXREF?Bref:0.f,l_reg=0.f;f32x16 o[2];o[0]=f32x16{};o[1]=f32x16{};f32x16 negm=f32x16{};
  if constexpr(FIXREF){ _Pragma("unroll") for(int r=0;r<16;++r)negm[r]=-Bref; }
  asm volatile("":"+v"(negm));
  #define CMASK(P0,P1,t) do{}while(0)
  bool resc=false;
  #define START(P0,P1) do{ resc=false; if constexpr(!FIXREF) { const float rm=rowmax(P0,P1); \
    { const float dl=rm; mhat=fadd_s(mhat,dl); \
      _Pragma("unroll") for(int r=0;r<16;++r){P0[r]=fsub_s(P0[r],dl);P1[r]=fsub_s(P1[r],dl);} \
      _Pragma("unroll") for(int r=0;r<16;++r)negm[r]=-mhat; asm volatile("":"+v"(negm)); } } \
    _Pragma("unroll") for(int r=0;r<16;++r)P0[r]=__builtin_amdgcn_exp2f(P0[r]); }while(0)
  #define RESC() do{ if(resc){ asm volatile("s_waitcnt lgkmcnt(0)":::"memory"); \
      _Pragma("unroll") for(int d_=0;d_<2;++d_) _Pragma("unroll") for(int r=0;r<16;++r)o[d_][r]*=wsf[crow(r,hi)]; } }while(0)
  f32x16 pA0,pA1,pB0,pB1;
  int sl_prev=0,sl_cur=0,sl_next=SLOTB;
  #define ROT() do{sl_prev=sl_cur;sl_cur=sl_next;sl_next=(sl_next==(NSLOT-1)*SLOTB)?0:sl_next+SLOTB;}while(0)
  DMA_K(2,2*SLOTB);
  WAIT_BAR(3);
  qkt(pA0,pA1,shm3+LDS_K,qr,negm,r32,hi);asm volatile("s_nop 15\n\ts_nop 7":"+v"(pA0),"+v"(pA1));CMASK(pA0,pA1,0);
  START(pA0,pA1);
  _Pragma("unroll") for(int r=0;r<16;++r)pA1[r]=__builtin_amdgcn_exp2f(pA1[r]);
  WAIT_BAR(0);
  DMA_K(3,0);DMA_V(1,SLOTB);
  ROT();
  kload8(kf,kp0+sl_cur);
  WAIT_BAR(2);
  s16x4 vlo[8],vhi[8]; u32x4 pw0,pw1,pw2,pw3;
  #define PKW(P,B) cvtpk_s(P[B],P[B+1])
  #define PAF(k) __builtin_bit_cast(bf16x8,pw##k)
  #define VFR(i) (bf16x8){vlo[i][0],vlo[i][1],vlo[i][2],vlo[i][3],vhi[i][0],vhi[i][1],vhi[i][2],vhi[i][3]}
  #define PIN(x) asm volatile("":"+v"(x))
  #define MX3(a,b,c) __builtin_fmaxf(__builtin_fmaxf((a),(b)),(c))
  #define GAPA(MF,A0,A1,A2,A3,W0,W1,PW) do{ MF; sacc+=A0; sacc+=A1; sacc+=A2; sacc+=A3; PIN(sacc); W0; W1; PIN(PW); SBAR(); }while(0)
  #define EX(v) __builtin_amdgcn_exp2f(v)
  #define GAPB(MF,X,B) do{ MF; X[B]=EX(X[B]); X[B+1]=EX(X[B+1]); X[B+2]=EX(X[B+2]); X[B+3]=EX(X[B+3]); PIN(X); SBAR(); }while(0)
  #define VRD(i) do{ vlo[i]=vtr(vp_+(((i)>>2)*4096+((i)&3)*1024)); vhi[i]=vtr(vp_+(((i)>>2)*4096+((i)&3)*1024+512)); }while(0)
  #define KRD(G,j) do{ if(G){ kload2(kf,kp0+sl_next,j); SBAR(); } }while(0)
  #define STEP(C0,C1,P0,P1,t,GK,GV,GL) do{ SBAR(); \
    const lds_cptr vp_=vp0+sl_prev; \
    VRD(0); SBAR(); float sacc=(P0[0]+P0[1]); \
    GAPA(C0=__builtin_amdgcn_mfma_f32_32x32x16_bf16(kf[0],qr[0],negm,0,0,0), P0[2],P0[3],P0[4],P0[5],     pw0[0]=PKW(P0,0), pw0[1]=PKW(P0,2), pw0); \
    VRD(4); SBAR(); GAPA(C1=__builtin_amdgcn_mfma_f32_32x32x16_bf16(kf[1],qr[0],negm,0,0,0), P0[6],P0[7],P0[8],P0[9],     pw0[2]=PKW(P0,4), pw0[3]=PKW(P0,6), pw0); \
    VRD(1); SBAR(); GAPA(C0=__builtin_amdgcn_mfma_f32_32x32x16_bf16(kf[2],qr[1],C0,0,0,0),   P0[10],P0[11],P0[12],P0[13], pw1[0]=PKW(P0,8), pw1[1]=PKW(P0,10), pw1); \
    VRD(5); SBAR(); GAPA(C1=__builtin_amdgcn_mfma_f32_32x32x16_bf16(kf[3],qr[1],C1,0,0,0),   P0[14],P0[15],P1[0],P1[1],   pw1[2]=PKW(P0,12),pw1[3]=PKW(P0,14), pw1); \
    VRD(2); SBAR(); GAPA(C0=__builtin_amdgcn_mfma_f32_32x32x16_bf16(kf[4],qr[2],C0,0,0,0),   P1[2],P1[3],P1[4],P1[5],     pw2[0]=PKW(P1,0), pw2[1]=PKW(P1,2), pw2); \
    VRD(6); SBAR(); GAPA(C1=__builtin_amdgcn_mfma_f32_32x32x16_bf16(kf[5],qr[2],C1,0,0,0),   P1[6],P1[7],P1[8],P1[9],     pw2[2]=PKW(P1,4), pw2[3]=PKW(P1,6), pw2); \
    VRD(3); SBAR(); GAPA(C0=__builtin_amdgcn_mfma_f32_32x32x16_bf16(kf[6],qr[3],C0,0,0,0),   P1[10],P1[11],P1[12],P1[13], pw3[0]=PKW(P1,8), pw3[1]=PKW(P1,10), pw3); \
    VRD(7); SBAR(); GAPA(C1=__builtin_amdgcn_mfma_f32_32x32x16_bf16(kf[7],qr[3],C1,0,0,0),   P1[14],P1[15],0.f,0.f,       pw3[2]=PKW(P1,12),pw3[3]=PKW(P1,14), pw3); \
    l_reg+=sacc; \
    if(GK){DMA_K((t)+3,sl_cur);} if(GV){DMA_V((t)+1,sl_next);} \
    CMASK(C0,C1,t); \
    resc=false; \
    if constexpr(!FIXREF) { float a=MX3(C0[0],C0[1],C1[0]),b=MX3(C0[2],C0[3],C1[1]); a=MX3(a,C1[2],C1[3]); \
      _Pragma("unroll") for(int r=4;r<16;r+=4){a=MX3(a,C0[r],C0[r+1]);b=MX3(b,C0[r+2],C0[r+3]);a=MX3(a,C1[r],C1[r+1]);b=MX3(b,C1[r+2],C1[r+3]);} \
      float rm=__builtin_fmaxf(a,b); { auto rr=__builtin_amdgcn_permlane32_swap(__float_as_uint(rm),__float_as_uint(rm),false,false); rm=__builtin_fmaxf(__uint_as_float(rr[0]),__uint_as_float(rr[1])); } \
      resc=false; \
      if(__builtin_expect(__any(rm>(float)THRL),0)){ const float dl=__builtin_fmaxf(rm,0.f); mhat+=dl; \
        _Pragma("unroll") for(int r=0;r<16;++r){C0[r]-=dl;C1[r]-=dl;} \
        _Pragma("unroll") for(int r=0;r<16;++r)negm[r]=-mhat; asm volatile("":"+v"(negm)); \
        const float f=__builtin_amdgcn_exp2f(-dl); l_reg*=f; if(hi==0)wsf[r32]=f; resc=true; } } \
    SBAR(); \
    GAPB(o[0]=__builtin_amdgcn_mfma_f32_32x32x16_bf16(PAF(0),VFR(0),o[0],0,0,0), C0,0); \
    GAPB(o[1]=__builtin_amdgcn_mfma_f32_32x32x16_bf16(PAF(0),VFR(4),o[1],0,0,0), C0,4); \
    KRD(GL,0); GAPB(o[0]=__builtin_amdgcn_mfma_f32_32x32x16_bf16(PAF(1),VFR(1),o[0],0,0,0), C0,8); \
    KRD(GL,1); GAPB(o[1]=__builtin_amdgcn_mfma_f32_32x32x16_bf16(PAF(1),VFR(5),o[1],0,0,0), C0,12); \
    KRD(GL,2); GAPB(o[0]=__builtin_amdgcn_mfma_f32_32x32x16_bf16(PAF(2),VFR(2),o[0],0,0,0), C1,0); \
    KRD(GL,3); GAPB(o[1]=__builtin_amdgcn_mfma_f32_32x32x16_bf16(PAF(2),VFR(6),o[1],0,0,0), C1,4); \
    GAPB(o[0]=__builtin_amdgcn_mfma_f32_32x32x16_bf16(PAF(3),VFR(3),o[0],0,0,0), C1,8); \
    GAPB(o[1]=__builtin_amdgcn_mfma_f32_32x32x16_bf16(PAF(3),VFR(7),o[1],0,0,0), C1,12); \
    }while(0)
  int t=1;
  for(;t+5<NT;t+=2){
    STEP(pB0,pB1,pA0,pA1,t,true,true,true);     WAIT_BAR(2); RESC(); ROT();
    STEP(pA0,pA1,pB0,pB1,t+1,true,true,true);   WAIT_BAR(2); RESC(); ROT();
  }
  #define ENDW(tt) do{ if((tt)+3<NT){WAIT_BAR(2);} else if((tt)+2<NT){WAIT_BAR(1);} else {WAIT_BAR(0);} }while(0)
  for(;t+1<NT;t+=2){
    STEP(pB0,pB1,pA0,pA1,t,(t+3<NT),(t+1<NT),(t+1<NT));       ENDW(t);   RESC(); ROT();
    STEP(pA0,pA1,pB0,pB1,t+1,(t+4<NT),(t+2<NT),(t+2<NT));     ENDW(t+1); RESC(); ROT();
  }
  STEP(pB0,pB1,pA0,pA1,NT-1,false,false,false); RESC();
  { float sacc=pB0[0]+pB0[1]; _Pragma("unroll") for(int r=2;r<16;++r)sacc+=pB0[r]; _Pragma("unroll") for(int r=0;r<16;++r)sacc+=pB1[r]; l_reg+=sacc;
    pw0=(u32x4){PKW(pB0,0),PKW(pB0,2),PKW(pB0,4),PKW(pB0,6)};pw1=(u32x4){PKW(pB0,8),PKW(pB0,10),PKW(pB0,12),PKW(pB0,14)};pw2=(u32x4){PKW(pB1,0),PKW(pB1,2),PKW(pB1,4),PKW(pB1,6)};pw3=(u32x4){PKW(pB1,8),PKW(pB1,10),PKW(pB1,12),PKW(pB1,14)};
    SBAR(); pv(o,vb0+sl_cur,PAF(0),PAF(1),PAF(2),PAF(3)); }
  #undef PKW
  #undef PAF
  #undef VFR
  #undef PIN
  #undef MX3
  #undef GAPA
  #undef GAPB
  #undef EX
  #undef VRD
  #undef KRD
  #undef STEP
  #undef ENDW
  {auto rr=__builtin_amdgcn_permlane32_swap(__float_as_uint(l_reg),__float_as_uint(l_reg),false,false);l_reg=__uint_as_float(rr[0])+__uint_as_float(rr[1]);}
  if(hi==0)wsf[32+r32]=l_reg;asm volatile("s_waitcnt lgkmcnt(0)":::"memory");
  float rli[16];
  #pragma unroll
  for(int r=0;r<16;++r)rli[r]=__builtin_amdgcn_rcpf(wsf[32+crow(r,hi)]);
  { __attribute__((address_space(3))) unsigned short*stg=(__attribute__((address_space(3))) unsigned short*)(shm+LDS_OST)+wid*2048;
    #pragma unroll
    for(int r=0;r<16;++r){const int orow=crow(r,hi);
      #pragma unroll
      for(int d0=0;d0<2;++d0){const float v_=o[d0][r]*rli[r]; stg[orow*64+d0*32+r32]=(unsigned short)(cvtpk_s(v_,v_)&0xffffu);}}
    asm volatile("s_waitcnt lgkmcnt(0)":::"memory");
    #pragma unroll
    for(int i=0;i<4;++i){const int row=i*8+(lane>>3),ch=lane&7; const u32x4 v=*(const __attribute__((address_space(3))) u32x4*)(stg+row*64+ch*8); ATTN_STORE16(Ow+(long)row*OPITCH+ch*8,v);} }
  asm volatile("s_waitcnt lgkmcnt(0)\n\ts_barrier":::"memory");
  #undef DMA_K
  #undef DMA_V
  #undef CMASK
  #undef START
  #undef RESC
  #undef ROT
}
constexpr int ATTN_LDS_BYTES=LDS_BYTES;
#undef SBAR
#undef WAIT_BAR
}

#define XB_TMO      128
#define XB_XCNT(j)  (256  + 64 * (j))
#define XB_XSUB(j)  (1280 + 64 * (j))
#define XB_XGEN(j)  (2304 + 64 * (j))
#define XB_TOP      3328
#define XB_TOPGEN   3392
#define XCD_BAR_WORDS 3456
#define XB_SPIN_CAP (1u << 22)
__device__ __forceinline__ unsigned xb_ld(unsigned* p)              { return __hip_atomic_load(p, __ATOMIC_RELAXED, __HIP_MEMORY_SCOPE_AGENT); }
__device__ __forceinline__ unsigned xb_add(unsigned* p, unsigned v) { return __hip_atomic_fetch_add(p, v, __ATOMIC_RELAXED, __HIP_MEMORY_SCOPE_AGENT); }
__device__ __forceinline__ unsigned xb_xcc_id() { return (unsigned)__builtin_amdgcn_s_getreg((3 << 11) | 20) & 0xFu; }
#define XB_SPIN(cond, bar) do { unsigned _sp = 0; while (cond) { __builtin_amdgcn_s_sleep(1); \
    if ((++_sp & 255u) == 0u) { if (xb_ld(&(bar)[XB_TMO])) break; if (_sp > XB_SPIN_CAP) { atomicAdd(&(bar)[XB_TMO], 1u); break; } } } } while (0)
struct XcdBarrier { unsigned* bar; unsigned x; volatile LAS unsigned* st; };
__device__ __forceinline__ XcdBarrier xcd_barrier_post(unsigned* bar, volatile LAS unsigned* st) {
    XcdBarrier b; b.bar = bar; b.x = xb_xcc_id(); b.st = st;
    if (threadIdx.x == 0) (void)xb_add(&bar[XB_XCNT(b.x)], 1u);
    return b;
}
__device__ __forceinline__ void xcd_barrier_complete(unsigned* bar, unsigned x, unsigned& nloc, unsigned& nx) {
    const unsigned G = gridDim.x * gridDim.y * gridDim.z;
    unsigned sum, cnt, mine, sp = 0u;
    for (;;) {
        sum = 0u; cnt = 0u; mine = 0u;
#pragma unroll
        for (unsigned j = 0; j < 16; ++j) { const unsigned c = xb_ld(&bar[XB_XCNT(j)]); sum += c; cnt += (c > 0u) ? 1u : 0u; mine = (j == x) ? c : mine; }
        if (sum == G) break;
        __builtin_amdgcn_s_sleep(1);
        if ((++sp & 255u) == 0u) { if (xb_ld(&bar[XB_TMO])) break; if (sp > XB_SPIN_CAP) { atomicAdd(&bar[XB_TMO], 1u); break; } }
    }
    nloc = mine > 0u ? mine : 1u; nx = cnt > 0u ? cnt : 1u;
}
__device__ __forceinline__ void xcd_barrier(const XcdBarrier& b) {
    asm volatile("s_waitcnt vmcnt(0)" ::: "memory");
    __syncthreads();
    if (threadIdx.x == 0) {
        unsigned* bar = b.bar;
        __builtin_amdgcn_s_waitcnt(0);
        unsigned nloc = b.st[0], nx = b.st[1];
        if (nloc == 0u) { xcd_barrier_complete(bar, b.x, nloc, nx); b.st[0] = nloc; b.st[1] = nx; }
        asm volatile("buffer_inv sc1" ::: "memory");
        const unsigned old = xb_add(&bar[XB_XSUB(b.x)], 1u);
        const unsigned gen = old / nloc;
        if (old + 1u == (gen + 1u) * nloc) {
            __builtin_amdgcn_fence(__ATOMIC_RELEASE, "agent");
            asm volatile("s_waitcnt vmcnt(0)" ::: "memory");
            const unsigned og = xb_add(&bar[XB_TOP], 1u);
            const unsigned tg = og / nx;
            if (og + 1u == (tg + 1u) * nx) xb_add(&bar[XB_TOPGEN], 1u);
            else XB_SPIN(xb_ld(&bar[XB_TOPGEN]) == tg, bar);
            asm volatile("" ::: "memory");
            xb_add(&bar[XB_XGEN(b.x)], 1u);
            asm volatile("s_waitcnt vmcnt(0)" ::: "memory");
        } else {
            XB_SPIN(xb_ld(&bar[XB_XGEN(b.x)]) == gen, bar);
            asm volatile("s_waitcnt vmcnt(0)" ::: "memory");
        }
    }
    __syncthreads();
}

__device__ __forceinline__ unsigned f2bf(float f) { unsigned u = __builtin_bit_cast(unsigned, f); return (u + 0x7fffu + ((u >> 16) & 1u)) >> 16; }
__device__ __forceinline__ unsigned pk2(float lo, float hi) { return f2bf(lo) | (f2bf(hi) << 16); }
__device__ __forceinline__ int perm32_inv(int s) { return 16 * ((s >> 2) & 1) + 4 * (s >> 3) + (s & 3); }
__device__ __forceinline__ int rowmap(int kind, int c) {
    if (kind == 0) {
        const int pn = c >> 8, wc = (c >> 6) & 3, bj = (c >> 5) & 1, low = c & 31;
        if (c < NQKV) return 256 * pn + 128 * bj + 32 * wc + low;
        return 256 * pn + 128 * bj + 32 * wc + perm32_inv(low);
    }
    if (kind == 1) { const int pn = c >> 8, wc = (c >> 6) & 3, bj = (c >> 5) & 1, low = c & 31; return 256 * pn + 128 * bj + 32 * wc + perm32_inv(low); }
    if (kind == 3) { const int half = c >= DFF ? 1 : 0, cc = c - DFF * half, pn = cc >> 7, q = cc & 127; return 256 * pn + 128 * half + (q & ~31) + perm32_inv(q & 31); }
    if (kind == 4) { const int pn = c >> 8, wc = (c >> 6) & 3, bj = (c >> 5) & 1, low = c & 31; return 256 * pn + 128 * bj + 32 * wc + low; }
    return c;
}
__device__ __forceinline__ void p0_transpose_item(const float* W, int N, const float* scale, bf16_t* WT, int ldk, int koff, int kind, LAS float* scr, int item, int lane) {
    const int nblk = N / 32, kb = item / nblk, nb = item % nblk, k0 = 64 * kb, n0 = 32 * nb;
    float wv[32];
#pragma unroll
    for (int i = 0; i < 32; ++i) wv[i] = __builtin_nontemporal_load(&W[(size_t)(k0 + 2 * i + (lane >> 5)) * N + n0 + (lane & 31)]);
    if (scale) {
#pragma unroll
        for (int i = 0; i < 32; ++i) wv[i] *= scale[k0 + 2 * i + (lane >> 5)];
    }
#pragma unroll
    for (int i = 0; i < 32; ++i) scr[(2 * i + (lane >> 5)) * 33 + (lane & 31)] = wv[i];
    asm volatile("s_waitcnt lgkmcnt(0)" ::: "memory");
    const int c = lane & 7;
#pragma unroll
    for (int j = 0; j < 4; ++j) { const int n = (lane >> 3) + 8 * j; const LAS float* s = scr + (8 * c) * 33 + n;
        u32x4 o; o.x = pk2(s[0 * 33], s[1 * 33]); o.y = pk2(s[2 * 33], s[3 * 33]); o.z = pk2(s[4 * 33], s[5 * 33]); o.w = pk2(s[6 * 33], s[7 * 33]);
        *(u32x4*)(WT + (size_t)rowmap(kind, n0 + n) * ldk + koff + k0 + 8 * c) = o; }
    asm volatile("s_waitcnt lgkmcnt(0)" ::: "memory");
}

struct Args { const float* in[13]; float* out; unsigned char* ws; int ph_lo, ph_hi, li, pad; };
constexpr int NPHASE = 1 + 8 * DEPTH;

__device__ __forceinline__ void convert_weights(const Args& args, int l, LAS unsigned char* lds, int gw, int NGW, int wave, int lane) {
    unsigned char* ws = args.ws;
    LAS float* scr = (LAS float*)(lds + wave * 16384);
    const float* w_in = args.in[3] + (size_t)l * DM * INW; const float* n1 = args.in[2] + l * DM;
    const float* pa = args.in[6] + (size_t)l * 256 * DM; const float* pb = args.in[7] + (size_t)l * 512 * DM; const float* pc = args.in[8] + (size_t)l * 512 * DM;
    const float* w_o = args.in[9] + (size_t)l * DM * DM; const float* n2 = args.in[10] + l * DM;
    const float* w_up = args.in[11] + (size_t)l * DM * 2 * DFF; const float* w_dn = args.in[12] + (size_t)l * DFF * DM;
    constexpr int I_IN = (DM / 64) * (INW / 32), I_PA = (256 / 64) * (DM / 32), I_PB = (512 / 64) * (DM / 32), I_O = (DM / 64) * (DM / 32), I_UP = (DM / 64) * (2 * DFF / 32), I_DN = (DFF / 64) * (DM / 32);
    constexpr int NITEMS = I_IN + I_PA + 2 * I_PB + I_O + I_UP + I_DN;
    for (int it = gw; it < NITEMS; it += NGW) {
        int r = it;
        if (r < I_IN) { p0_transpose_item(w_in, INW, n1, (bf16_t*)(ws + WS_WIN), DM, 0, 0, scr, r, lane); continue; } r -= I_IN;
        if (r < I_PA) { p0_transpose_item(pa, DM, nullptr, (bf16_t*)(ws + WS_PCAT), OP, 0, 1, scr, r, lane); continue; } r -= I_PA;
        if (r < I_PB) { p0_transpose_item(pb, DM, nullptr, (bf16_t*)(ws + WS_PCAT), OP, 256, 1, scr, r, lane); continue; } r -= I_PB;
        if (r < I_PB) { p0_transpose_item(pc, DM, nullptr, (bf16_t*)(ws + WS_PCAT), OP, 768, 1, scr, r, lane); continue; } r -= I_PB;
        if (r < I_O) { p0_transpose_item(w_o, DM, nullptr, (bf16_t*)(ws + WS_WO), DM, 0, 4, scr, r, lane); continue; } r -= I_O;
        if (r < I_UP) { p0_transpose_item(w_up, 2 * DFF, n2, (bf16_t*)(ws + WS_WUP), DM, 0, 3, scr, r, lane); continue; } r -= I_UP;
        p0_transpose_item(w_dn, DM, nullptr, (bf16_t*)(ws + WS_WDN), DFF, 0, 4, scr, r, lane);
    }
}

struct MergeA {
    const bf16_t* Z; bf16_t* OB; const float* LSE; int gw, NGW, lane;
    __device__ __forceinline__ void operator()() const {
#pragma unroll 1
        for (int t2 = 4 * gw; t2 < MTOK / 2; t2 += 4 * NGW) {
            u32x4 a[4], b[4], c[4]; float l0[4], l1[4], l2[4];
            const int q = lane & 31, h = q >> 3;
#pragma unroll
            for (int k = 0; k < 4; ++k) { const int tok = 2 * (t2 + k) + (lane >> 5);
                const float* ls = LSE + (size_t)tok * 12 + h; l0[k] = ls[0]; l1[k] = ls[4]; l2[k] = ls[8];
                const int dq = 8 * (q & 7);
                a[k] = __builtin_nontemporal_load((const u32x4*)(Z + zplane(h) + (size_t)tok * ZSL + dq));
                b[k] = __builtin_nontemporal_load((const u32x4*)(Z + zplane(4 + h) + (size_t)zperm(tok, 2) * ZSL + dq));
                c[k] = __builtin_nontemporal_load((const u32x4*)(Z + zplane(8 + h) + (size_t)zperm(tok, 4) * ZSL + dq)); }
#pragma unroll
            for (int k = 0; k < 4; ++k) { const int tok = 2 * (t2 + k) + (lane >> 5);
                const float mx = fmaxf(l0[k], fmaxf(l1[k], l2[k])); float w0 = fast_exp2((l0[k] - mx) * LOG2E), w1 = fast_exp2((l1[k] - mx) * LOG2E), w2 = fast_exp2((l2[k] - mx) * LOG2E);
                const float inv = fast_rcp(w0 + w1 + w2); w0 *= inv; w1 *= inv; w2 *= inv;
                u32x4 o;
                o.x = cvt_pk_bf16(w0 * bf_lo(a[k].x) + w1 * bf_lo(b[k].x) + w2 * bf_lo(c[k].x), w0 * bf_hi(a[k].x) + w1 * bf_hi(b[k].x) + w2 * bf_hi(c[k].x));
                o.y = cvt_pk_bf16(w0 * bf_lo(a[k].y) + w1 * bf_lo(b[k].y) + w2 * bf_lo(c[k].y), w0 * bf_hi(a[k].y) + w1 * bf_hi(b[k].y) + w2 * bf_hi(c[k].y));
                o.z = cvt_pk_bf16(w0 * bf_lo(a[k].z) + w1 * bf_lo(b[k].z) + w2 * bf_lo(c[k].z), w0 * bf_hi(a[k].z) + w1 * bf_hi(b[k].z) + w2 * bf_hi(c[k].z));
                o.w = cvt_pk_bf16(w0 * bf_lo(a[k].w) + w1 * bf_lo(b[k].w) + w2 * bf_lo(c[k].w), w0 * bf_hi(a[k].w) + w1 * bf_hi(b[k].w) + w2 * bf_hi(c[k].w));
                *(u32x4*)(OB + (size_t)tok * OP + 8 * q) = o; }
        }
    }
};
__device__ __forceinline__ float block_max8(float v, LAS float* scr, int tid) {
#pragma unroll
    for (int o = 1; o < 64; o <<= 1) v = fmaxf(v, shx(v, o));
    if ((tid & 63) == 0) scr[tid >> 6] = v;
    __syncthreads();
    float r = scr[0];
#pragma unroll
    for (int i = 1; i < 8; ++i) r = fmaxf(r, scr[i]);
    __syncthreads();
    return r;
}
#ifndef ATT_DO_A
#define ATT_DO_A 1
#endif
#ifndef ATT_DO_B
#define ATT_DO_B 1
#endif
#ifndef ATT_DO_C
#define ATT_DO_C 1
#endif
#ifndef TIME_G3
#define TIME_G3 1
#endif
#ifndef TIME_A
#define TIME_A 1
#endif
#ifndef TIME_G1A
#define TIME_G1A 1
#endif
#ifndef TIME_G1B
#define TIME_G1B 1
#endif
#ifndef TIME_G2
#define TIME_G2 1
#endif
#ifndef TIME_G4
#define TIME_G4 1
#endif
#ifndef TIME_C
#define TIME_C 1
#endif
#ifndef TIME_B
#define TIME_B 1
#endif
#ifndef PHMASK
#define PHMASK 0x1FF
#endif
#define PHON(j) (((PHMASK) >> (j)) & 1)
#define OPAQUE_S(x) asm volatile("" : "+s"(x))
#define OPAQUE_V(x) asm volatile("" : "+v"(x))
__global__ void __launch_bounds__(512, 2) fwd_megakernel(Args args) {
    extern __shared__ __attribute__((aligned(16))) unsigned char lds_raw[];
    LAS unsigned char* lds = (LAS unsigned char*)lds_raw;
    volatile LAS unsigned* MISC = (volatile LAS unsigned*)(lds + MISC_OFF);
    const int G = gridDim.x; const int bx = blockIdx.x;
    { const int tid0 = threadIdx.x; for (int u = tid0; u < (STG_OFF - LDSCTL_OFF) / 4; u += 512) ((LAS unsigned*)(lds + LDSCTL_OFF))[u] = 0u; }
    __syncthreads();
    const int lo = args.ph_lo, hi = args.ph_hi;
    const bool multi = (hi - lo) > 1;
    XcdBarrier bar; bar.bar = (unsigned*)(args.ws + WS_CTL) + CW_BAR + args.li * XCD_BAR_WORDS; bar.x = 0; bar.st = nullptr;
    if (multi) bar = xcd_barrier_post((unsigned*)(args.ws + WS_CTL) + CW_BAR + args.li * XCD_BAR_WORDS, MISC + 8);
#define IN(k) (lo <= (k) && (k) < hi)
#define SEAM(k) do { if (IN(k) && IN((k) + 1)) xcd_barrier(bar); } while (0)
#define PHASE_LOCALS() unsigned zoff_ = 0u; OPAQUE_S(zoff_); unsigned char* ws = args.ws + zoff_; int tid = threadIdx.x; OPAQUE_V(tid); const int lane = tid & 63, wave = __builtin_amdgcn_readfirstlane(tid >> 6); \
    const int vcu = (G % 8 == 0) ? (bx % 8) * (G / 8) + bx / 8 : bx; const int gw = vcu * 8 + wave, NGW = G * 8; (void)lane; (void)gw; (void)NGW; (void)vcu

    if (PHON(0) && IN(0)) {
        PHASE_LOCALS();
        convert_weights(args, 0, lds, gw, NGW, wave, lane);
        float* ssq = (float*)(ws + WS_SSQ); bf16_t* XB0 = (bf16_t*)(ws + WS_XB0); const float* xin0 = args.in[0];
#pragma unroll 1
        for (int m0 = 4 * gw; m0 < MTOK; m0 += 4 * NGW) {
            f32x4 v[4][4];
#pragma unroll
            for (int rr = 0; rr < 4; ++rr) { const f32x4* xr = (const f32x4*)(xin0 + (size_t)(m0 + rr) * DM) + lane;
#pragma unroll
                for (int j = 0; j < 4; ++j) v[rr][j] = __builtin_nontemporal_load(&xr[64 * j]); }
#pragma unroll
            for (int rr = 0; rr < 4; ++rr) { float s = 0.f;
#pragma unroll
                for (int j = 0; j < 4; ++j) s += (v[rr][j].x * v[rr][j].x + v[rr][j].y * v[rr][j].y) + (v[rr][j].z * v[rr][j].z + v[rr][j].w * v[rr][j].w);
#pragma unroll
                for (int o = 1; o < 64; o <<= 1) s += shx(s, o);
                u32x2* o8 = (u32x2*)(XB0 + (size_t)(m0 + rr) * DM) + lane;
#pragma unroll
                for (int j = 0; j < 4; ++j) { u32x2 w; w.x = cvt_pk_bf16(v[rr][j].x, v[rr][j].y); w.y = cvt_pk_bf16(v[rr][j].z, v[rr][j].w); o8[64 * j] = w; }
                if (lane < 16) ssq[(size_t)(m0 + rr) * 16 + lane] = (lane == 0) ? s : 0.f; }
        }
    }
    SEAM(0);

#pragma unroll 1
    for (int l = 0; l < DEPTH; ++l) {
        const int pb = 1 + 8 * l;
        if (PHON(0) && IN(pb)) { if (l > 0) { PHASE_LOCALS(); (void)ws; convert_weights(args, l, lds, gw, NGW, wave, lane); } }
        if (l > 0) SEAM(pb);
        if (PHON(1) && IN(pb + 1)) {
            PHASE_LOCALS();
            const pg8::Order<1> S = pg8::make_order<1>((l == 0) ? (const bf16_t*)(ws + WS_XB0) : (const bf16_t*)args.out, DM, (const bf16_t*)(ws + WS_WIN), DM, MTOK, NQKV, DM, G, bx);
            EpiQKV E{(bf16_t*)(ws + WS_BIG), (const float*)(ws + WS_SSQ), args.in[4] + l * 6 * 64};
            for (int rep = 0; rep < TIME_G1A; ++rep) {
                const int fullr = S.nwg / G, tailn = S.nwg - fullr * G;
                if (2 * tailn == G) { pg8::Order<1> S2 = S; S2.maxr = fullr;
                    pg8::Unit tu; S.tile_of(fullr * G + (bx % tailn), tu);
                    pg8::gemm_phase(lds, S2, DM, DM, E, S.A + (size_t)tu.pm * S.tstepA + (size_t)(bx / tailn) * 128 * DM * 2, S.Bt + (size_t)tu.pn * S.tstepB);
                    pg8::gemm_half_phase(lds, S, fullr * G + (bx % tailn), bx / tailn, DM, DM, E, true); }
                else pg8::gemm_phase(lds, S, DM, DM, E); }
        }
        SEAM(pb + 1);
        if (PHON(2) && IN(pb + 2)) {
            PHASE_LOCALS();
            bf16_t* Z = (bf16_t*)(ws + WS_BIG); bf16_t* OB = (bf16_t*)(ws + WS_OBUF); float* LSE = (float*)(ws + WS_LSE);
            LAS char* shm = (LAS char*)lds;
            float BrefA, BrefB, BrefC;
            LAS float* mxscr = (LAS float*)(shm + att::LDS_TAB + 4096);
            { const float* gq = args.in[4] + l * 6 * 64;
              if (tid < 64) { float v[6];
#pragma unroll
                  for (int t = 0; t < 6; ++t) v[t] = fabsf(gq[t * 64 + tid]);
#pragma unroll
                  for (int o = 1; o < 64; o <<= 1)
#pragma unroll
                      for (int t = 0; t < 6; ++t) v[t] = fmaxf(v[t], shx(v[t], o));
                  if (tid == 0) {
#pragma unroll
                      for (int t = 0; t < 6; ++t) mxscr[8 + t] = v[t]; } }
              __syncthreads();
              BrefA = 64.0f * mxscr[8] * mxscr[9] * C2 * 1.02f; BrefB = 64.0f * mxscr[10] * mxscr[11] * C2 * 1.02f; BrefC = 64.0f * mxscr[12] * mxscr[13] * C2 * 1.02f; }
#pragma unroll 1
            for (int i = 0; i < 2 * TIME_C * ATT_DO_C; ++i) { const int id = vcu * 2 + (i & 1); const int bh = id >> 5; const int b = bh >> 3, h = bh & 7, qb = id & 31;
                const bf16_t* Qw = Z + zplane(60 + h) + (size_t)(b * SEQ + qb * 256 + wave * 32) * ZSL;
                const bf16_t* Kh = Z + zplane(68 + (h >> 2)) + (size_t)(b * SEQ) * ZSL; const bf16_t* Vh = Z + zplane(70 + (h >> 2)) + (size_t)(b * SEQ) * ZSL;
                bf16_t* Ow = OB + (size_t)(b * SEQ + qb * 256 + wave * 32) * OP + 768 + 64 * h;
                attp::attn_unit<8, ZSL, OP, true>((const attp::bf16*)Qw, (const attp::bf16*)Kh, (const attp::bf16*)Vh, (attp::bf16*)Ow, SEQ / 64, BrefC, shm); }
            LAS float* tab = (LAS float*)(shm + att::LDS_TAB);
            const float* rpb = args.in[5] + (size_t)l * 8 * 15 * 31;
            for (int rep = 0; rep < TIME_B * ATT_DO_B; ++rep) { const int idb = vcu;
                const int hB = (idb >> 4) & 7;
                LAS float* tabB = (LAS float*)(shm + att::B2_TAB);
                float bmx = 0.f;
                for (int e = tid; e < 16 * 128; e += 512) { const int dr = e >> 7, dc = (e & 127) - 48; const float tv = dr == 15 ? NEGBIG : ((dc >= 0 && dc <= 30) ? rpb[hB * 465 + dr * 31 + dc] * LOG2E : 0.f); tabB[e] = tv; if (dr != 15) bmx = fmaxf(bmx, tv); }
                const float BrefBu = BrefB + block_max8(bmx, mxscr, tid);
                att::unit_b8(Z, OB, tabB, (idb >> 7) & 1, hB, 8 * (idb & 15), BrefBu, shm); }
            const float* rbt = args.in[1];
            { const float bv = (tid < 32 * 12) ? fabsf(rbt[tid]) * LOG2E : 0.f; BrefA += block_max8(bv, mxscr, tid); }
#define MK_POLA(ii, PA) const int ida_##PA = vcu * 3 + ((ii) % 3); const int bgh_##PA = ida_##PA >> 5, sub_##PA = ida_##PA & 31; const int g_##PA = (bgh_##PA % 12) >> 2; \
            const int rate_##PA = g_##PA == 0 ? 1 : (g_##PA == 1 ? 4 : 16); const int rho_##PA = g_##PA == 0 ? 0 : (g_##PA == 1 ? (sub_##PA >> 3) : (sub_##PA >> 1)); const int u_##PA = g_##PA == 0 ? sub_##PA : (g_##PA == 1 ? (sub_##PA & 7) : (sub_##PA & 1)); \
            const att::PolA PA{Z, LSE, tab, bgh_##PA / 12, g_##PA, bgh_##PA & 3, rate_##PA, rho_##PA, u_##PA, (SEQ / rate_##PA) / 64, (ii) >= 3}
            int tab_gh = -1;
#pragma unroll 1
            for (int i = 3 * (TIME_A - 1); i >= 0 && i < 3 * TIME_A * ATT_DO_A; i = (i == 5 ? 0 : (i == 2 ? 99 : i + 1))) { MK_POLA(i, Pc); MK_POLA((i % 3) + 1 < 3 ? i + 1 : i, Pn);
                if (Pc.g * 4 + Pc.h != tab_gh) { tab_gh = Pc.g * 4 + Pc.h;
                    if (tid < 255) { const int d = tid - 127; tab[tid] = (d >= -64 && d <= 64) ? rbt[att::t5_bucket(d * Pc.rate) * 12 + Pc.g * 4 + Pc.h] * LOG2E : NEGBIG; } }
                att::unit_simple<att::PolA>(Pc, (i % 3) > 0, Pn, (i % 3) + 1 < 3, BrefA, shm); }
#undef MK_POLA
        }
        SEAM(pb + 2);
        if (PHON(3) && IN(pb + 3)) {
            PHASE_LOCALS();
            const MergeA mrg{(const bf16_t*)(ws + WS_BIG), (bf16_t*)(ws + WS_OBUF), (const float*)(ws + WS_LSE), gw, NGW, lane};
            const pg8::Order<1> S = pg8::make_order<1>((l == 0) ? (const bf16_t*)(ws + WS_XB0) : (const bf16_t*)args.out, DM, (const bf16_t*)(ws + WS_WIN) + (size_t)NQKV * DM, DM, MTOK, NGATE, DM, G, bx);
            EpiGate E{(bf16_t*)(ws + WS_BIG) + ZGOFF, (const float*)(ws + WS_SSQ)};
            for (int rep = 0; rep < TIME_G1B; ++rep) pg8::gemm_phase(lds, S, DM, DM, E, nullptr, nullptr, mrg);
        }
        SEAM(pb + 3);
        if (PHON(4) && IN(pb + 4)) {
            PHASE_LOCALS();
            const pg8::Order<3> S = pg8::make_order<3>((const bf16_t*)(ws + WS_OBUF), OP, (const bf16_t*)(ws + WS_PCAT), OP, MTOK, DM, 256, G, bx);
            EpiBranch E{(const bf16_t*)(ws + WS_BIG) + ZGOFF, (bf16_t*)(ws + WS_XB0)};
            for (int rep = 0; rep < TIME_G2; ++rep) pg8::gemm_phase(lds, S, OP, OP, E);
        }
        SEAM(pb + 4);
        if (PHON(5) && IN(pb + 5)) {
            PHASE_LOCALS();
            const pg8::Order<1> S = pg8::make_order<1>((const bf16_t*)(ws + WS_XB0), DM, (const bf16_t*)(ws + WS_WO), DM, MTOK, DM, DM, G, bx);
            if (l == 0) { EpiRes<true, false> E{(const void*)args.in[0], nullptr, (bf16_t*)(ws + WS_OBUF), (float*)(ws + WS_SSQ)}; pg8::gemm_phase(lds, S, DM, DM, E); }
            else { EpiRes<false, false> E{(const void*)args.out, nullptr, (bf16_t*)(ws + WS_OBUF), (float*)(ws + WS_SSQ)}; pg8::gemm_phase(lds, S, DM, DM, E); }
        }
        SEAM(pb + 5);
        if (PHON(6) && IN(pb + 6)) {
            PHASE_LOCALS();
            const pg8::Order<1> S = pg8::make_order<1>((const bf16_t*)(ws + WS_OBUF), DM, (const bf16_t*)(ws + WS_WUP), DM, MTOK, 2 * DFF, DM, G, bx);
            EpiSwiglu E{(bf16_t*)(ws + WS_BIG), (const float*)(ws + WS_SSQ)};
            for (int rep = 0; rep < TIME_G4; ++rep) {
                const int fullr = S.nwg / G, tailn = S.nwg - fullr * G;
                if (2 * tailn == G) { pg8::Order<1> S2 = S; S2.maxr = fullr;
                    pg8::Unit tu; S.tile_of(fullr * G + (bx % tailn), tu);
                    pg8::gemm_phase(lds, S2, DM, DM, E, S.A + (size_t)tu.pm * S.tstepA + (size_t)(bx / tailn) * 128 * DM * 2, S.Bt + (size_t)tu.pn * S.tstepB);
                    pg8::gemm_half_phase(lds, S, fullr * G + (bx % tailn), bx / tailn, DM, DM, E, true); }
                else pg8::gemm_phase(lds, S, DM, DM, E); }
        }
        SEAM(pb + 6);
        if (PHON(7) && IN(pb + 7)) {
            PHASE_LOCALS();
            const pg8::Order<1> S = pg8::make_order<1>((const bf16_t*)(ws + WS_BIG), DFF, (const bf16_t*)(ws + WS_WDN), DFF, MTOK, DM, DFF, G, bx);
            if (l + 1 < DEPTH) { EpiRes<false, false> E{(const void*)(ws + WS_OBUF), nullptr, (bf16_t*)args.out, (float*)(ws + WS_SSQ)}; pg8::gemm_phase(lds, S, DFF, DFF, E); }
            else { EpiRes<false, true> E{(const void*)(ws + WS_OBUF), args.out, nullptr, (float*)(ws + WS_SSQ)}; pg8::gemm_phase(lds, S, DFF, DFF, E); }
        }
        SEAM(pb + 7);
    }
#undef IN
#undef SEAM
}

#ifndef MK_PER_PHASE
#define MK_PER_PHASE 0
#endif
extern "C" void kernel_launch(void* const* d_in, const int* in_sizes, int n_in, void* d_out, int out_size, void* d_ws, size_t ws_size, hipStream_t stream) {
    static int grid = 0;
    if (grid == 0) {
        if (n_in != 13 || out_size != MTOK * DM || ws_size < WS_END) { fprintf(stderr, "kernel_launch: unexpected shapes (n_in %d, out %d, ws %zu)\n", n_in, out_size, ws_size); grid = -1; return; }
        int dev = 0, cus = 0, per_cu = 0;
        if (hipGetDevice(&dev) != hipSuccess || hipDeviceGetAttribute(&cus, hipDeviceAttributeMultiprocessorCount, dev) != hipSuccess) { grid = -1; return; }
        if (hipFuncSetAttribute((const void*)fwd_megakernel, hipFuncAttributeMaxDynamicSharedMemorySize, LDS_BYTES) != hipSuccess) { fprintf(stderr, "kernel_launch: hipFuncSetAttribute failed\n"); grid = -1; return; }
        if (hipOccupancyMaxActiveBlocksPerMultiprocessor(&per_cu, (const void*)fwd_megakernel, 512, LDS_BYTES) != hipSuccess || per_cu < 1) { fprintf(stderr, "kernel_launch: occupancy query says %d blocks per CU\n", per_cu); grid = -1; (void)hipGetLastError(); return; }
        (void)hipGetLastError();
        grid = cus;
        if (grid != 256) fprintf(stderr, "kernel_launch: %d CUs (built for 256)\n", grid);
    }
    if (grid < 0) return;
    if (hipMemsetAsync((char*)d_ws + WS_CTL, 0, CTL_ZERO_BYTES, stream) != hipSuccess) return;
    Args a{};
    for (int i = 0; i < 13; ++i) a.in[i] = (const float*)d_in[i];
    a.out = (float*)d_out; a.ws = (unsigned char*)d_ws;
#if MK_PER_PHASE
    for (int p = 0; p < NPHASE; ++p) { a.ph_lo = p; a.ph_hi = p + 1; a.li = 0; hipLaunchKernelGGL(fwd_megakernel, dim3(grid), dim3(512), LDS_BYTES, stream, a); }
#else
    a.ph_lo = 0; a.ph_hi = NPHASE; a.li = 0;
    hipLaunchKernelGGL(fwd_megakernel, dim3(grid), dim3(512), LDS_BYTES, stream, a);
#endif
}
```

Before: 1.796 ms.

## Prefetch next attention Q/K tiles, deepen epilogue load pipelines, fold norm scales

Several independent changes land together. The GQA attention unit now prestages the next unit's K tiles and Q registers at the tail of the current one, and the dilated attention also carries Q across units. The bias-table and Bref reductions are hoisted into a single setup block with one barrier, and the Bref offset is folded into the T5 table. The gate and residual epilogues use deeper global-load prefetch (3-4 stages instead of 2). The QKV, gate and SwiGLU epilogues fold row-scale multiplies into fewer ops, and QK-MFMA operand loads are batched ahead of the MFMAs. Register pressure grows, and dropping the gate exp clamp in favour of a clamp on the consumer side could change behaviour on overflow.

```diff
diff --git a/kernel.hip b/kernel.hip
--- a/kernel.hip
+++ b/kernel.hip
@@ -1,3 +1,4 @@
+#define ATT_PRE0 1
 #include <hip/hip_runtime.h>
 #include <hip/hip_bf16.h>
 #include <cstdio>
@@ -322,11 +323,10 @@
 #pragma unroll
         for (int bj = 0; bj < 2; ++bj)
 #pragma unroll
-            for (int n = 0; n < 2; ++n) g[bj][n] = kind ? *(const f32x4*)(qkg + gi * 64 + 32 * bj + 16 * n + 4 * fq) : (f32x4){1.f, 1.f, 1.f, 1.f};
+            for (int n = 0; n < 2; ++n) g[bj][n] = kind ? *(const f32x4*)(qkg + gi * 64 + 32 * bj + 16 * n + 4 * fq) * (scale ? C2 : 1.0f) : (f32x4){1.f, 1.f, 1.f, 1.f};
         float inv[4];
 #pragma unroll
         for (int e = 0; e < 4; ++e) inv[e] = fast_exp2(-(float)(4 * fq + e) * (13.287712379549449f / 16.0f)) * 0.15915494309189535f;
-        const float sc = scale ? C2 : 1.0f;
         const LAS float* rstab = (const LAS float*)(stg - (wr * 4 + wc) * STG_WAVE + 8 * STG_WAVE) + wr * 64 + fr;
 #pragma unroll
         for (int ai = 0; ai < 2; ++ai)
@@ -339,7 +339,7 @@
 #pragma unroll
                 for (int bj = 0; bj < 2; ++bj)
 #pragma unroll
-                    for (int n = 0; n < 2; ++n) v[bj][n] = acc[ai][bj][m][n] * rs;
+                    for (int n = 0; n < 2; ++n) v[bj][n] = acc[ai][bj][m][n];
                 if (kind) {
                     float ss = 0.f;
 #pragma unroll
@@ -347,11 +347,17 @@
 #pragma unroll
                         for (int n = 0; n < 2; ++n) { const f32x4 x = v[bj][n]; ss += (x.x * x.x + x.y * x.y) + (x.z * x.z + x.w * x.w); }
                     ss = sum_fq4(ss);
-                    const float r = __builtin_amdgcn_rsqf(ss * (1.0f / 64.0f) + RMS_EPS);
+                    const float r = __builtin_amdgcn_rsqf(ss * (rs * rs * (1.0f / 64.0f)) + RMS_EPS);
+                    const float sr = rs * r;
 #pragma unroll
                     for (int bj = 0; bj < 2; ++bj)
 #pragma unroll
-                        for (int n = 0; n < 2; ++n) v[bj][n] = v[bj][n] * r * g[bj][n];
+                        for (int n = 0; n < 2; ++n) v[bj][n] = v[bj][n] * sr * g[bj][n];
+                } else {
+#pragma unroll
+                    for (int bj = 0; bj < 2; ++bj)
+#pragma unroll
+                        for (int n = 0; n < 2; ++n) v[bj][n] = v[bj][n] * rs;
                 }
                 if (kind == 2) {
                     const int t = row & (SEQ - 1); const float pr = (float)(t >> 6), pc = (float)(t & 63);
@@ -364,7 +370,7 @@
 #pragma unroll
                 for (int bj = 0; bj < 2; ++bj)
 #pragma unroll
-                    for (int n = 0; n < 2; ++n) { const f32x4 x = v[bj][n] * sc; u32x2 w; w.x = cvt_pk_bf16(x.x, x.y); w.y = cvt_pk_bf16(x.z, x.w); *(LAS u32x2*)(stg + fr * STG_ROW + 64 * bj + 32 * n + 8 * fq) = w; }
+                    for (int n = 0; n < 2; ++n) { const f32x4 x = v[bj][n]; u32x2 w; w.x = cvt_pk_bf16(x.x, x.y); w.y = cvt_pk_bf16(x.z, x.w); *(LAS u32x2*)(stg + fr * STG_ROW + 64 * bj + 32 * n + 8 * fq) = w; }
                 { const int lane_ = fq * 16 + fr, r8 = lane_ >> 3, ch = lane_ & 7; const int rowg = row - fr;
                   const u32x4 w0 = *(const LAS u32x4*)(stg + r8 * STG_ROW + 16 * ch), w1 = *(const LAS u32x4*)(stg + (r8 + 8) * STG_ROW + 16 * ch);
                   const int lr_ = (pn < 9) ? 2 * (pn % 3) : 0;
@@ -388,7 +394,7 @@
                 if (ai >= u.nai) continue;
                 const int row = u.pm * 256 + u.rowoff + ai * 128 + wr * 64 + m * 16 + fr;
                 const float rsn = rstab[ai * 128 + m * 16] * (-LOG2E);
-#define GATE_E(v) (1.0f + fast_exp2(fminf((v) * rsn, 60.0f)))
+#define GATE_E(v) (1.0f + fast_exp2((v) * rsn))
 #pragma unroll
                 for (int bj = 0; bj < 2; ++bj) { const f32x4 a = acc[ai][bj][m][0], b = acc[ai][bj][m][1]; u32x4 w;
                     w.x = cvt_pk_bf16(GATE_E(a.x), GATE_E(a.y)); w.y = cvt_pk_bf16(GATE_E(a.z), GATE_E(a.w));
@@ -409,28 +415,32 @@
     __device__ __forceinline__ bool operator()(acc_t& acc, const pg8::Unit& u, int wr, int wc, int fr, int fq, LAS unsigned char* stg) const {
         const int seg = u.seg; const int rowb = u.pm * 256 + wr * 64; const int colw = 256 * u.pn + 64 * wc;
         const int lane_ = fq * 16 + fr, r8 = lane_ >> 3, ch = lane_ & 7;
-        u32x4 gbuf[2][4];
+        constexpr int NBG = 4, LAG = NBG - 1;
+        u32x4 gbuf[NBG][4];
 #define EBR_ISSUE(k, pp) do { const bf16_t* gp_ = G + (size_t)(rowb + ((k) >> 2) * 128 + ((k) & 3) * 16 + r8) * ZGP + seg * 1024 + colw + 8 * ch; \
             gbuf[pp][0] = __builtin_nontemporal_load((const u32x4*)gp_); gbuf[pp][1] = __builtin_nontemporal_load((const u32x4*)(gp_ + (size_t)8 * ZGP)); \
             if (seg < 2) { gbuf[pp][2] = __builtin_nontemporal_load((const u32x4*)(gp_ + 1024)); gbuf[pp][3] = __builtin_nontemporal_load((const u32x4*)(gp_ + (size_t)8 * ZGP + 1024)); } } while (0)
-        EBR_ISSUE(0, 0);
+#pragma unroll
+        for (int k0 = 0; k0 < LAG; ++k0) EBR_ISSUE(k0, k0 % NBG);
 #pragma unroll
         for (int k = 0; k < 8; ++k) {
-            if (k + 1 < 8) EBR_ISSUE(k + 1, (k + 1) & 1);
+            if (k + LAG < 8) EBR_ISSUE(k + LAG, (k + LAG) % NBG);
             const int ai = k >> 2, m = k & 3; const int rowg = rowb + ai * 128 + m * 16;
             u32x4 gc[2], gn[2];
-            *(LAS u32x4*)(stg + r8 * STG_ROW + 16 * ch) = gbuf[k & 1][0]; *(LAS u32x4*)(stg + (r8 + 8) * STG_ROW + 16 * ch) = gbuf[k & 1][1];
+            *(LAS u32x4*)(stg + r8 * STG_ROW + 16 * ch) = gbuf[k % NBG][0]; *(LAS u32x4*)(stg + (r8 + 8) * STG_ROW + 16 * ch) = gbuf[k % NBG][1];
             gc[0] = *(const LAS u32x4*)(stg + fr * STG_ROW + 16 * fq); gc[1] = *(const LAS u32x4*)(stg + fr * STG_ROW + 64 + 16 * fq);
             if (seg < 2) {
-                *(LAS u32x4*)(stg + r8 * STG_ROW + 16 * ch) = gbuf[k & 1][2]; *(LAS u32x4*)(stg + (r8 + 8) * STG_ROW + 16 * ch) = gbuf[k & 1][3];
+                *(LAS u32x4*)(stg + r8 * STG_ROW + 16 * ch) = gbuf[k % NBG][2]; *(LAS u32x4*)(stg + (r8 + 8) * STG_ROW + 16 * ch) = gbuf[k % NBG][3];
                 gn[0] = *(const LAS u32x4*)(stg + fr * STG_ROW + 16 * fq); gn[1] = *(const LAS u32x4*)(stg + fr * STG_ROW + 64 + 16 * fq); }
 #pragma unroll
             for (int bj = 0; bj < 2; ++bj) {
                 const u32x4 gw = gc[bj];
-                float f0 = fast_rcp(bf_lo(gw.x)), f1 = fast_rcp(bf_hi(gw.x)), f2 = fast_rcp(bf_lo(gw.y)), f3 = fast_rcp(bf_hi(gw.y)), f4 = fast_rcp(bf_lo(gw.z)), f5 = fast_rcp(bf_hi(gw.z)), f6 = fast_rcp(bf_lo(gw.w)), f7 = fast_rcp(bf_hi(gw.w));
+#define ECL(x) fminf((x), 1.152921504606847e18f)
+                float f0 = fast_rcp(ECL(bf_lo(gw.x))), f1 = fast_rcp(ECL(bf_hi(gw.x))), f2 = fast_rcp(ECL(bf_lo(gw.y))), f3 = fast_rcp(ECL(bf_hi(gw.y))), f4 = fast_rcp(ECL(bf_lo(gw.z))), f5 = fast_rcp(ECL(bf_hi(gw.z))), f6 = fast_rcp(ECL(bf_lo(gw.w))), f7 = fast_rcp(ECL(bf_hi(gw.w)));
                 if (seg < 2) { const u32x4 nw = gn[bj];
-                    f0 *= bf_lo(nw.x); f1 *= bf_hi(nw.x); f2 *= bf_lo(nw.y); f3 *= bf_hi(nw.y);
-                    f4 *= bf_lo(nw.z); f5 *= bf_hi(nw.z); f6 *= bf_lo(nw.w); f7 *= bf_hi(nw.w); }
+                    f0 *= ECL(bf_lo(nw.x)); f1 *= ECL(bf_hi(nw.x)); f2 *= ECL(bf_lo(nw.y)); f3 *= ECL(bf_hi(nw.y));
+                    f4 *= ECL(bf_lo(nw.z)); f5 *= ECL(bf_hi(nw.z)); f6 *= ECL(bf_lo(nw.w)); f7 *= ECL(bf_hi(nw.w)); }
+#undef ECL
                 f32x4 a = acc[ai][bj][m][0], b = acc[ai][bj][m][1];
                 a.x *= f0; a.y *= f1; a.z *= f2; a.w *= f3; b.x *= f4; b.y *= f5; b.z *= f6; b.w *= f7;
                 if (seg < 2) { acc[ai][bj][m][0] = a; acc[ai][bj][m][1] = b; }
@@ -451,27 +461,29 @@
     __device__ __forceinline__ bool operator()(acc_t& acc, const pg8::Unit& u, int wr, int wc, int fr, int fq, LAS unsigned char* stg) const {
         const int rowb = u.pm * 256 + wr * 64; const int colw = 256 * u.pn + 64 * wc;
         const int lane_ = fq * 16 + fr, r8 = lane_ >> 3, ch = lane_ & 7;
-        f32x4 buf[2][4]; u32x4 bbuf[2][2];
+        constexpr int NB = RES_F32 ? 3 : 4, LA = NB - 1;
+        f32x4 buf[RES_F32 ? NB : 1][4]; u32x4 bbuf[RES_F32 ? 1 : NB][2];
         const float* xf = (const float*)xin; const bf16_t* xh = (const bf16_t*)xin;
 #define ERES_ISSUE(k, pp) do { const size_t row_ = (size_t)(rowb + ((k) >> 2) * 128 + ((k) & 3) * 16 + r8); \
             if (RES_F32) { const size_t off_ = row_ * DM + colw + 4 * ch; buf[pp][0] = __builtin_nontemporal_load((const f32x4*)(xf + off_)); buf[pp][1] = __builtin_nontemporal_load((const f32x4*)(xf + off_ + (size_t)8 * DM)); \
                 buf[pp][2] = __builtin_nontemporal_load((const f32x4*)(xf + off_ + 32)); buf[pp][3] = __builtin_nontemporal_load((const f32x4*)(xf + off_ + (size_t)8 * DM + 32)); } \
             else { const size_t off_ = row_ * DM + colw + 8 * ch; bbuf[pp][0] = __builtin_nontemporal_load((const u32x4*)(xh + off_)); bbuf[pp][1] = __builtin_nontemporal_load((const u32x4*)(xh + off_ + (size_t)8 * DM)); } } while (0)
-        ERES_ISSUE(0, 0);
+#pragma unroll
+        for (int k0 = 0; k0 < LA; ++k0) ERES_ISSUE(k0, k0 % NB);
 #pragma unroll
         for (int k = 0; k < 8; ++k) {
-            if (k + 1 < 8) ERES_ISSUE(k + 1, (k + 1) & 1);
+            if (k + LA < 8) ERES_ISSUE(k + LA, (k + LA) % NB);
             const int ai = k >> 2, m = k & 3; const int rowg = rowb + ai * 128 + m * 16;
             float sq = 0.f; f32x4 x[4];
             if (!RES_F32) {
-                *(LAS u32x4*)(stg + r8 * STG_ROW + 16 * ch) = bbuf[k & 1][0]; *(LAS u32x4*)(stg + (r8 + 8) * STG_ROW + 16 * ch) = bbuf[k & 1][1];
+                *(LAS u32x4*)(stg + r8 * STG_ROW + 16 * ch) = bbuf[k % NB][0]; *(LAS u32x4*)(stg + (r8 + 8) * STG_ROW + 16 * ch) = bbuf[k % NB][1];
 #pragma unroll
                 for (int q = 0; q < 4; ++q) { const u32x2 rw = *(const LAS u32x2*)(stg + fr * STG_ROW + 64 * (q >> 1) + 32 * (q & 1) + 8 * fq);
                     x[q] = (f32x4){bf_lo(rw.x), bf_hi(rw.x), bf_lo(rw.y), bf_hi(rw.y)} + acc[ai][q >> 1][m][q & 1]; } }
 #pragma unroll
             for (int bj = 0; bj < 2; ++bj) {
                 if (RES_F32) {
-                    *(LAS f32x4*)(stg + r8 * STG_ROW + 16 * ch) = buf[k & 1][2 * bj]; *(LAS f32x4*)(stg + (r8 + 8) * STG_ROW + 16 * ch) = buf[k & 1][2 * bj + 1];
+                    *(LAS f32x4*)(stg + r8 * STG_ROW + 16 * ch) = buf[k % NB][2 * bj]; *(LAS f32x4*)(stg + (r8 + 8) * STG_ROW + 16 * ch) = buf[k % NB][2 * bj + 1];
                     const f32x4 r0 = *(const LAS f32x4*)(stg + fr * STG_ROW + 16 * fq), r1 = *(const LAS f32x4*)(stg + fr * STG_ROW + 64 + 16 * fq);
                     x[2 * bj] = r0 + acc[ai][bj][m][0]; x[2 * bj + 1] = r1 + acc[ai][bj][m][1]; }
                 if (OUT_F32) {
@@ -507,10 +519,11 @@
                 const int row = u.pm * 256 + u.rowoff + ai * 128 + wr * 64 + m * 16 + fr;
                 const float rs = rstab[ai * 128 + m * 16];
                 float h[8];
-#pragma unroll
-                for (int n = 0; n < 2; ++n) { const f32x4 a = acc[ai][0][m][n] * rs, b = acc[ai][1][m][n] * rs;
-#pragma unroll
-                    for (int e = 0; e < 4; ++e) h[4 * n + e] = a[e] * sigmoidf_(a[e]) * b[e]; }
+                const float rsn = rs * (-LOG2E), rs2 = rs * rs;
+#pragma unroll
+                for (int n = 0; n < 2; ++n) { const f32x4 a = acc[ai][0][m][n], b = acc[ai][1][m][n];
+#pragma unroll
+                    for (int e = 0; e < 4; ++e) h[4 * n + e] = (a[e] * b[e]) * rs2 * fast_rcp(1.0f + fast_exp2(a[e] * rsn)); }
                 u32x4 w; w.x = cvt_pk_bf16(h[0], h[1]); w.y = cvt_pk_bf16(h[2], h[3]); w.z = cvt_pk_bf16(h[4], h[5]); w.w = cvt_pk_bf16(h[6], h[7]);
                 store16_wt(H + (size_t)row * DFF + 128 * u.pn + 32 * wc + 8 * fq, w);
                 asm volatile("" ::: "memory");
@@ -564,11 +577,18 @@
                                                                              float& mhat, float& lrun, f32x16* o, LAS float* wsf, bool& first, int r32, int hi) {
     f32x16 p0, p1, c0, c1;
     p.template cinit<L0, L1>(c0, c1, cm0, cm1, mhat, j, wid, r32, hi);
-#pragma unroll
-    for (int d0 = 0; d0 < 4; ++d0) {
-        if (L0) { const bf16x8 b0 = *(const LAS bf16x8*)(kb + d0 * 2048); p0 = MFMA32(b0, qr[d0], d0 == 0 ? c0 : p0); }
-        if (L1) { const bf16x8 b1 = *(const LAS bf16x8*)(kbB + d0 * 2048); p1 = MFMA32(b1, qr[d0], d0 == 0 ? c1 : p1); }
-        if (HASCM && d0 == 1) __builtin_amdgcn_sched_barrier(0); }
+    constexpr int KBATCH = HASCM ? 2 : 4;
+#pragma unroll
+    for (int h0 = 0; h0 < 4; h0 += KBATCH) {
+        bf16x8 f0[KBATCH], f1[KBATCH];
+#pragma unroll
+        for (int j = 0; j < KBATCH; ++j) { if (L0) f0[j] = *(const LAS bf16x8*)(kb + (h0 + j) * 2048); if (L1) f1[j] = *(const LAS bf16x8*)(kbB + (h0 + j) * 2048); }
+        __builtin_amdgcn_sched_barrier(0);
+#pragma unroll
+        for (int j = 0; j < KBATCH; ++j) { const int d0 = h0 + j;
+            if (L0) p0 = MFMA32(f0[j], qr[d0], d0 == 0 ? c0 : p0);
+            if (L1) p1 = MFMA32(f1[j], qr[d0], d0 == 0 ? c1 : p1); }
+        __builtin_amdgcn_sched_barrier(0); }
     float s4[4] = {0.f, 0.f, 0.f, 0.f};
 #pragma unroll
     for (int r = 0; r < 16; ++r) { if ((L0 >> r) & 1u) { p0[r] = fast_exp2(p0[r]); s4[r & 3] += p0[r]; } else p0[r] = 0.f; if ((L1 >> r) & 1u) { p1[r] = fast_exp2(p1[r]); s4[r & 3] += p1[r]; } else p1[r] = 0.f; }
@@ -581,9 +601,10 @@
     constexpr unsigned KS = ((L0 & 0x00FFu) ? 1u : 0u) | ((L0 & 0xFF00u) ? 2u : 0u) | ((L1 & 0x00FFu) ? 4u : 0u) | ((L1 & 0xFF00u) ? 8u : 0u);
     pv<KS>(o, vb, vbB, __builtin_bit_cast(bf16x8, pw0), __builtin_bit_cast(bf16x8, pw1), __builtin_bit_cast(bf16x8, pw2), __builtin_bit_cast(bf16x8, pw3));
 }
-template <class P> __device__ __forceinline__ void unit_simple(const P& p, bool prestaged, const P& pn, bool has_next, const float Bref, LAS char* shm) {
+template <class P> __device__ __forceinline__ void unit_simple(const P& p, bool prestaged, const P& pn, bool has_next, const float Bref, LAS char* shm, bf16x8& qn0, bf16x8& qn1, bf16x8& qn2, bf16x8& qn3) {
     int tid = threadIdx.x; asm volatile("" : "+v"(tid));
     const int lane = tid & 63, r32 = lane & 31, hi = lane >> 5; const int wid = __builtin_amdgcn_readfirstlane(tid >> 6);
+    const int lw = wid ^ ((wid >> 2) & 1);
     const unsigned lds0 = (unsigned)(uintptr_t)shm;
     LAS float* wsf = (LAS float*)(shm + LDS_WS) + wid * 64;
     const unsigned kdst = lds0 + LDS_K + wid * 1024, vdst = lds0 + LDS_V + wid * 1024;
@@ -595,7 +616,8 @@
 #define ATT_STAGE(j, slot) ATT_STAGE_P(p, j, slot)
     constexpr int NPRE = (P::KIND == 2) ? 5 : 4;
     bf16x8 qr[4];
-    { const bf16_t* qrow = p.qrow(wid, r32);
+    if (prestaged) { qr[0] = qn0; qr[1] = qn1; qr[2] = qn2; qr[3] = qn3; }
+    else { const bf16_t* qrow = p.qrow(lw, r32);
 #pragma unroll
       for (int d0 = 0; d0 < 4; ++d0) qr[d0] = *(const bf16x8*)(qrow + d0 * 16 + hi * 8); }
     asm volatile("" ::: "memory");
@@ -603,18 +625,18 @@
 #pragma unroll
         for (int j0 = 0; j0 < NPRE; ++j0) if (j0 < NT) ATT_STAGE(j0, j0); }
     float mrun = Bref, lrun = 0.f; f32x16 o[2]; o[0] = f32x16{}; o[1] = f32x16{}; bool first = false;
-    f32x16 cm0 = f32x16{}, cm1 = f32x16{}; p.prep(cm0, cm1, wid, r32, hi);
+    f32x16 cm0 = f32x16{}, cm1 = f32x16{}; p.prep(cm0, cm1, lw, r32, hi);
     if constexpr (P::KIND == 2) {
 #pragma unroll
         for (int st = 0; st < 3; ++st) {
             if (st == 0) { ATT_WAIT_BAR(2); } else { ATT_WAIT_BAR(0); }
             if (st == 1) ATT_STAGE(5, 0);
-            const int t = (wid >> 1) + st, sl = (t == 5) ? 0 : t;
-            if (p.active(t, wid)) {
+            const int t = (lw >> 1) + st, sl = (t == 5) ? 0 : t;
+            if (p.active(t, lw)) {
                 const lds_cptr kb = kp0 + sl * SLOTB; const int vb = vb0 + sl * SLOTB;
-                if (st == 0 && (wid & 1))       att_step<0x0000u, 0xFFFFu, false>(p, t, wid, cm0, cm1, kb, kb + 512, vb, vb + 2048, qr, mrun, lrun, o, wsf, first, r32, hi);
-                else if (st == 2 && !(wid & 1)) att_step<0xFFFFu, 0x0000u, false>(p, t, wid, cm0, cm1, kb, kb + 512, vb, vb + 2048, qr, mrun, lrun, o, wsf, first, r32, hi);
-                else                            att_step<0xFFFFu, 0xFFFFu, false>(p, t, wid, cm0, cm1, kb, kb + 512, vb, vb + 2048, qr, mrun, lrun, o, wsf, first, r32, hi);
+                if (st == 0 && (lw & 1))        att_step<0x0000u, 0xFFFFu, false>(p, t, lw, cm0, cm1, kb, kb + 512, vb, vb + 2048, qr, mrun, lrun, o, wsf, first, r32, hi);
+                else if (st == 2 && !(lw & 1))  att_step<0xFFFFu, 0x0000u, false>(p, t, lw, cm0, cm1, kb, kb + 512, vb, vb + 2048, qr, mrun, lrun, o, wsf, first, r32, hi);
+                else                            att_step<0xFFFFu, 0xFFFFu, false>(p, t, lw, cm0, cm1, kb, kb + 512, vb, vb + 2048, qr, mrun, lrun, o, wsf, first, r32, hi);
             }
         }
     } else {
@@ -623,17 +645,17 @@
         const int rem = NT - 1 - j;
         if (rem >= 3) { ATT_WAIT_BAR(6); } else if (rem == 2) { ATT_WAIT_BAR(4); } else if (rem == 1) { ATT_WAIT_BAR(2); } else { ATT_WAIT_BAR(0); }
         if (j + 4 < NT) ATT_STAGE(j + 4, slot4);
-        if (p.active(j, wid)) {
+        if (p.active(j, lw)) {
             const lds_cptr kb = kp0 + slot * SLOTB; const int vb = vb0 + slot * SLOTB;
-            const int pat = p.pattern(j, wid);
+            const int pat = p.pattern(j, lw);
             if constexpr (P::KIND == 1) {
-                if (pat == 1) att_step<0xFFFFu, 0x000Fu, true>(p, j, wid, cm0, cm1, kb, kb + 512, vb, vb + 2048, qr, mrun, lrun, o, wsf, first, r32, hi);
-                else          att_step<0xF000u, 0xFFFFu, true>(p, j, wid, cm0, cm1, kb, kb + 512, vb, vb + 2048, qr, mrun, lrun, o, wsf, first, r32, hi);
+                if (pat == 1) att_step<0xFFFFu, 0x000Fu, true>(p, j, lw, cm0, cm1, kb, kb + 512, vb, vb + 2048, qr, mrun, lrun, o, wsf, first, r32, hi);
+                else          att_step<0xF000u, 0xFFFFu, true>(p, j, lw, cm0, cm1, kb, kb + 512, vb, vb + 2048, qr, mrun, lrun, o, wsf, first, r32, hi);
             } else if constexpr (P::KIND == 2) {
-                if (pat == 3)      att_step<0x0000u, 0xFFFFu, false>(p, j, wid, cm0, cm1, kb, kb + 512, vb, vb + 2048, qr, mrun, lrun, o, wsf, first, r32, hi);
-                else if (pat == 4) att_step<0xFFFFu, 0x0000u, false>(p, j, wid, cm0, cm1, kb, kb + 512, vb, vb + 2048, qr, mrun, lrun, o, wsf, first, r32, hi);
-                else               att_step<0xFFFFu, 0xFFFFu, false>(p, j, wid, cm0, cm1, kb, kb + 512, vb, vb + 2048, qr, mrun, lrun, o, wsf, first, r32, hi);
-            } else att_step<0xFFFFu, 0xFFFFu, false>(p, j, wid, cm0, cm1, kb, kb + 512, vb, vb + 2048, qr, mrun, lrun, o, wsf, first, r32, hi);
+                if (pat == 3)      att_step<0x0000u, 0xFFFFu, false>(p, j, lw, cm0, cm1, kb, kb + 512, vb, vb + 2048, qr, mrun, lrun, o, wsf, first, r32, hi);
+                else if (pat == 4) att_step<0xFFFFu, 0x0000u, false>(p, j, lw, cm0, cm1, kb, kb + 512, vb, vb + 2048, qr, mrun, lrun, o, wsf, first, r32, hi);
+                else               att_step<0xFFFFu, 0xFFFFu, false>(p, j, lw, cm0, cm1, kb, kb + 512, vb, vb + 2048, qr, mrun, lrun, o, wsf, first, r32, hi);
+            } else att_step<0xFFFFu, 0xFFFFu, false>(p, j, lw, cm0, cm1, kb, kb + 512, vb, vb + 2048, qr, mrun, lrun, o, wsf, first, r32, hi);
         }
         slot = (slot == NSLOT - 1) ? 0 : slot + 1; slot4 = (slot4 == NSLOT - 1) ? 0 : slot4 + 1;
     }
@@ -641,10 +663,12 @@
     ATT_LBAR();
     if (has_next) { const int NTn = pn.ntiles();
 #pragma unroll
-        for (int j0 = 0; j0 < NPRE; ++j0) if (j0 < NTn) ATT_STAGE_P(pn, j0, j0); }
+        for (int j0 = 0; j0 < NPRE; ++j0) if (j0 < NTn) ATT_STAGE_P(pn, j0, j0);
+        { const bf16_t* qrown = pn.qrow(lw, r32) + hi * 8;
+          qn0 = *(const bf16x8*)(qrown); qn1 = *(const bf16x8*)(qrown + 16); qn2 = *(const bf16x8*)(qrown + 32); qn3 = *(const bf16x8*)(qrown + 48); } }
     { auto rr = __builtin_amdgcn_permlane32_swap(__float_as_uint(lrun), __float_as_uint(lrun), false, false); lrun = __uint_as_float(rr[0]) + __uint_as_float(rr[1]); }
     if (p.skip_out()) return;
-    p.store_lse(wid, r32, hi, mrun, lrun);
+    p.store_lse(lw, r32, hi, mrun, lrun);
     if (hi == 0) wsf[32 + r32] = lrun;
     asm volatile("s_waitcnt lgkmcnt(0)" ::: "memory");
     float rli[16];
@@ -657,7 +681,7 @@
         for (int d0 = 0; d0 < 2; ++d0) { const float v = o[d0][r] * rli[r]; stg[orow * 64 + d0 * 32 + r32] = (bf16_t)(cvt_pk_bf16(v, v) & 0xffffu); } }
       asm volatile("s_waitcnt lgkmcnt(0)" ::: "memory");
 #pragma unroll
-      for (int i = 0; i < 4; ++i) { const int row = i * 8 + (lane >> 3), ch = lane & 7; const u32x4 v = *(const LAS u32x4*)(stg + row * 64 + ch * 8); *(u32x4*)(p.optr(wid, row) + ch * 8) = v; } }
+      for (int i = 0; i < 4; ++i) { const int row = i * 8 + (lane >> 3), ch = lane & 7; const u32x4 v = *(const LAS u32x4*)(stg + row * 64 + ch * 8); *(u32x4*)(p.optr(lw, row) + ch * 8) = v; } }
 #undef ATT_STAGE
 #undef ATT_STAGE_P
 }
@@ -782,7 +806,8 @@
 __device__ __forceinline__ void unit_b8(const bf16_t* Z, bf16_t* O, const LAS float* tab, int b, int h, int i0, const float Bref, LAS char* shm) {
     int tid = threadIdx.x; asm volatile("" : "+v"(tid));
     const int lane = tid & 63, r32 = lane & 31, hi = lane >> 5; const int wid = __builtin_amdgcn_readfirstlane(tid >> 6);
-    const int p = wid >> 2, mb = wid & 3; int cs = 16 * mb - 8; cs = cs < 0 ? 0 : (cs > 32 ? 32 : cs);
+    const int p = wid >> 2, mb = (wid & 3) ^ p; const int lw = 4 * p + mb;
+    int cs = 16 * mb - 8; cs = cs < 0 ? 0 : (cs > 32 ? 32 : cs);
     int R0 = i0 - 4; R0 = R0 < 0 ? 0 : (R0 > 120 ? 120 : R0); int rsl = i0 + 3; rsl = rsl < 0 ? 0 : (rsl > 120 ? 120 : rsl);
     const int NS = (rsl + 8 - R0 + 1) >> 1, NR = 2 * NS;
     const unsigned lds0 = (unsigned)(uintptr_t)shm;
@@ -802,6 +827,7 @@
     asm volatile("" ::: "memory");
 #pragma unroll
     for (int ri = 0; ri < 4; ++ri) B8_STAGE(ri);
+    asm volatile("" : "+v"(qa[0]), "+v"(qa[1]), "+v"(qa[2]), "+v"(qa[3]), "+v"(qb[0]), "+v"(qb[1]), "+v"(qb[2]), "+v"(qb[3]));
     float mrun = Bref, lrA = 0.f, lrB = 0.f; f32x16 oa[2], ob[2]; oa[0] = f32x16{}; oa[1] = f32x16{}; ob[0] = f32x16{}; ob[1] = f32x16{}; bool first = false;
     f32x16 cm0, cm1 = f32x16{};
     { int c0w = qcol - 8; c0w = c0w < 0 ? 0 : (c0w > 48 ? 48 : c0w);
@@ -810,21 +836,19 @@
     const PolB2 PA{tab, i0, R0}, PB{tab, i0 + 4, R0};
     int a0 = i0 + 2 * p - 4; a0 = a0 < 0 ? 0 : (a0 > 120 ? 120 : a0); int a1 = i0 + 2 * p - 3; a1 = a1 < 0 ? 0 : (a1 > 120 ? 120 : a1);
     int b0 = i0 + 2 * p;     b0 = b0 < 0 ? 0 : (b0 > 120 ? 120 : b0); int b1 = i0 + 2 * p + 1; b1 = b1 < 0 ? 0 : (b1 > 120 ? 120 : b1);
-#define B8_STEP(PP, QQ, LR, OO) do { __builtin_amdgcn_sched_barrier(0); \
-        if (mb == 0)      att_step<0x0FFFu, 0x0FFFu, true>(PP, s, wid, cm0, cm1, kbA, kbB, vbA, vbB, QQ, mrun, LR, OO, wsf, first, r32, hi); \
-        else if (mb == 3) att_step<0xFFF0u, 0xFFF0u, true>(PP, s, wid, cm0, cm1, kbA, kbB, vbA, vbB, QQ, mrun, LR, OO, wsf, first, r32, hi); \
-        else              att_step<0xFFFFu, 0xFFFFu, true>(PP, s, wid, cm0, cm1, kbA, kbB, vbA, vbB, QQ, mrun, LR, OO, wsf, first, r32, hi); \
-        __builtin_amdgcn_sched_barrier(0); } while (0)
-#pragma unroll 1
-    for (int s = 0; s < NS; ++s) {
-        if (s == 0) { ATT_WAIT_BAR(4); } else { ATT_WAIT_BAR(0); }
-        if (s >= 1 && 2 * s + 2 < NR) { B8_STAGE(2 * s + 2); B8_STAGE(2 * s + 3); }
-        const int krA = R0 + 2 * s;
-        const int slA = (2 * s) & (B2_NSLOT - 1), slB = (2 * s + 1) & (B2_NSLOT - 1);
-        const lds_cptr kbA = kpl + slA * SLOTB, kbB = kpl + slB * SLOTB; const int vbA = vbl + slA * SLOTB, vbB = vbl + slB * SLOTB;
-        if (krA + 1 >= a0 && krA <= a1 + 7) B8_STEP(PA, qa, lrA, oa);
-        if (krA + 1 >= b0 && krA <= b1 + 7) B8_STEP(PB, qb, lrB, ob);
-    }
+#define B8_LOOP(L0V, L1V) do { _Pragma("unroll 1") \
+    for (int s = 0; s < NS; ++s) { \
+        if (s == 0) { ATT_WAIT_BAR(4); } else { ATT_WAIT_BAR(0); } \
+        if (s >= 1 && 2 * s + 2 < NR) { B8_STAGE(2 * s + 2); B8_STAGE(2 * s + 3); } \
+        const int krA = R0 + 2 * s; \
+        const int slA = (2 * s) & (B2_NSLOT - 1), slB = (2 * s + 1) & (B2_NSLOT - 1); \
+        const lds_cptr kbA = kpl + slA * SLOTB, kbB = kpl + slB * SLOTB; const int vbA = vbl + slA * SLOTB, vbB = vbl + slB * SLOTB; \
+        if (krA + 1 >= a0 && krA <= a1 + 7) { __builtin_amdgcn_sched_barrier(0); att_step<L0V, L1V, true>(PA, s, lw, cm0, cm1, kbA, kbB, vbA, vbB, qa, mrun, lrA, oa, wsf, first, r32, hi); __builtin_amdgcn_sched_barrier(0); } \
+        if (krA + 1 >= b0 && krA <= b1 + 7) { __builtin_amdgcn_sched_barrier(0); att_step<L0V, L1V, true>(PB, s, lw, cm0, cm1, kbA, kbB, vbA, vbB, qb, mrun, lrB, ob, wsf, first, r32, hi); __builtin_amdgcn_sched_barrier(0); } \
+    } } while (0)
+    if (mb == 0)      B8_LOOP(0x0FFFu, 0x0FFFu);
+    else if (mb == 3) B8_LOOP(0xFFF0u, 0xFFF0u);
+    else              B8_LOOP(0xFFFFu, 0xFFFFu);
     ATT_LBAR();
     bf16_t* Ob = O + (size_t)(b * SEQ) * OP + 256 + 64 * h;
     LAS bf16_t* stg = (LAS bf16_t*)(shm + B2_OST) + wid * 2048;
@@ -842,7 +866,7 @@
     B8_OUT(lrB, ob, i0 + 4 + 2 * p);
     ATT_LBAR();
 #undef B8_STAGE
-#undef B8_STEP
+#undef B8_LOOP
 #undef B8_OUT
 }
 struct PolA {
@@ -860,7 +884,7 @@
     template <unsigned L0, unsigned L1> __device__ __forceinline__ void cinit(f32x16& c0, f32x16& c1, const f32x16&, const f32x16&, float mhat, int j, int wid, int r32, int hi) const {
         const int qi = 256 * u + 32 * wid + r32; const LAS float* base = tab + (64 * (4 * u - 1 + j) - qi + 4 * hi + 127);
 #pragma unroll
-        for (int r = 0; r < 16; ++r) { const int kc = (r & 3) + 8 * (r >> 2); c0[r] = L0 ? base[kc] - mhat : 0.f; c1[r] = L1 ? base[kc + 32] - mhat : 0.f; }
+        for (int r = 0; r < 16; ++r) { const int kc = (r & 3) + 8 * (r >> 2); c0[r] = L0 ? base[kc] : 0.f; c1[r] = L1 ? base[kc + 32] : 0.f; }
     }
     __device__ __forceinline__ bool skip_out() const { return dry; }
     __device__ __forceinline__ int pattern(int j, int wid) const { const int d = (4 * u - 1 + j) - (4 * u + (wid >> 1)); return (d < 0 && (wid & 1)) ? 3 : ((d > 0 && !(wid & 1)) ? 4 : 0); }
@@ -940,7 +964,20 @@
 #ifndef ATTN_STORE16
 #define ATTN_STORE16(p,v) (*(u32x4*)(p)=(v))
 #endif
-template<int THRL,int KP,int OPITCH,bool FIXREF> __device__ __forceinline__ void attn_unit(const bf16*Qw,const bf16*__restrict__ Kh,const bf16*__restrict__ Vh,bf16*Ow,const int NT,const float Bref,__attribute__((address_space(3))) char*shm){
+template<int KP> __device__ __forceinline__ void attn_prestage(const bf16*Qw,const bf16*Kh,const bf16*Vh,__attribute__((address_space(3))) char*shm,bf16x8&qn0,bf16x8&qn1,bf16x8&qn2,bf16x8&qn3){
+  int tid=threadIdx.x; asm volatile("":"+v"(tid)); const int lane=tid&63,r32=lane&31,hi=lane>>5; const int wid=__builtin_amdgcn_readfirstlane(tid>>6);
+  const unsigned lds0=(unsigned)(uintptr_t)shm;
+  const bf16*ksrc=Kh+(long)lane*KP+wid*8;
+  const bf16*vsrc=Vh+(long)(16*(wid&3)+(lane>>2))*KP+(wid>>2)*32+(lane&3)*8;
+  const unsigned kdst=lds0+LDS_K+wid*1024, vdst=lds0+LDS_V+wid*1024;
+  glds16(ksrc,(unsigned)__builtin_amdgcn_readfirstlane(kdst)); glds16(vsrc,(unsigned)__builtin_amdgcn_readfirstlane(vdst));
+  glds16(ksrc+(long)KVBLK*KP,(unsigned)__builtin_amdgcn_readfirstlane(kdst+SLOTB)); glds16(ksrc+(long)2*KVBLK*KP,(unsigned)__builtin_amdgcn_readfirstlane(kdst+2*SLOTB));
+  qn0=*reinterpret_cast<const bf16x8*>(&Qw[(long)r32*KP+hi*8]);qn1=*reinterpret_cast<const bf16x8*>(&Qw[(long)r32*KP+16+hi*8]);
+  qn2=*reinterpret_cast<const bf16x8*>(&Qw[(long)r32*KP+32+hi*8]);qn3=*reinterpret_cast<const bf16x8*>(&Qw[(long)r32*KP+48+hi*8]);
+}
+template<int THRL,int KP,int OPITCH,bool FIXREF> __device__ __forceinline__ void attn_unit(const bf16*Qw,const bf16*__restrict__ Kh,const bf16*__restrict__ Vh,bf16*Ow,const int NT,const float Bref,__attribute__((address_space(3))) char*shm,
+    const int pre,const bf16*Qn,bf16x8&qn0,bf16x8&qn1,bf16x8&qn2,bf16x8&qn3){
+  const bool prestaged=pre!=0;
   int tid=threadIdx.x; asm volatile("":"+v"(tid)); const int lane=tid&63,r32=lane&31,hi=lane>>5; const int wid=__builtin_amdgcn_readfirstlane(tid>>6);
   const unsigned lds0=(unsigned)(uintptr_t)shm;
   __attribute__((address_space(3))) float*wsf=(__attribute__((address_space(3))) float*)(shm+LDS_WS)+wid*64;
@@ -952,10 +989,13 @@
   const int vb0=(int)(lds0+LDS_V)+((lane>>4)&1)*32+(lane&3)*8+(4*hi+((lane&15)>>2))*64;
   bf16x8 kf[8];
   const lds_cptr shm3=(lds_cptr)shm; const lds_cptr kp0=shm3+LDS_K+hi*1024+r32*16; const lds_cptr vp0=shm3+LDS_V+((lane>>4)&1)*32+(lane&3)*8+(4*hi+((lane&15)>>2))*64;
-  DMA_K(0,0);DMA_V(0,0);DMA_K(1,SLOTB);
+  if(!prestaged){DMA_K(0,0);DMA_V(0,0);DMA_K(1,SLOTB);}
+  else if(pre==1){DMA_V(0,0);}
   bf16x8 qr[4];
+  if(prestaged){qr[0]=qn0;qr[1]=qn1;qr[2]=qn2;qr[3]=qn3;}
+  else{
   #pragma unroll
-  for(int d0=0;d0<4;++d0)qr[d0]=*reinterpret_cast<const bf16x8*>(&Qw[(long)r32*KP+d0*16+hi*8]);
+  for(int d0=0;d0<4;++d0)qr[d0]=*reinterpret_cast<const bf16x8*>(&Qw[(long)r32*KP+d0*16+hi*8]);}
   float mhat=FIXREF?Bref:0.f,l_reg=0.f;f32x16 o[2];o[0]=f32x16{};o[1]=f32x16{};f32x16 negm=f32x16{};
   if constexpr(FIXREF){ _Pragma("unroll") for(int r=0;r<16;++r)negm[r]=-Bref; }
   asm volatile("":"+v"(negm));
@@ -971,8 +1011,8 @@
   f32x16 pA0,pA1,pB0,pB1;
   int sl_prev=0,sl_cur=0,sl_next=SLOTB;
   #define ROT() do{sl_prev=sl_cur;sl_cur=sl_next;sl_next=(sl_next==(NSLOT-1)*SLOTB)?0:sl_next+SLOTB;}while(0)
-  DMA_K(2,2*SLOTB);
-  WAIT_BAR(3);
+  if(!prestaged){DMA_K(2,2*SLOTB);
+  WAIT_BAR(3);}else if(pre==1){WAIT_BAR(1);}else{WAIT_BAR(0);}
   qkt(pA0,pA1,shm3+LDS_K,qr,negm,r32,hi);asm volatile("s_nop 15\n\ts_nop 7":"+v"(pA0),"+v"(pA1));CMASK(pA0,pA1,0);
   START(pA0,pA1);
   _Pragma("unroll") for(int r=0;r<16;++r)pA1[r]=__builtin_amdgcn_exp2f(pA1[r]);
@@ -1036,6 +1076,9 @@
     STEP(pA0,pA1,pB0,pB1,t+1,(t+4<NT),(t+2<NT),(t+2<NT));     ENDW(t+1); RESC(); ROT();
   }
   STEP(pB0,pB1,pA0,pA1,NT-1,false,false,false); RESC();
+  if(Qn!=nullptr){ DMA_K(0,0);DMA_K(1,SLOTB);DMA_K(2,2*SLOTB);
+    qn0=*reinterpret_cast<const bf16x8*>(&Qn[(long)r32*KP+hi*8]);qn1=*reinterpret_cast<const bf16x8*>(&Qn[(long)r32*KP+16+hi*8]);
+    qn2=*reinterpret_cast<const bf16x8*>(&Qn[(long)r32*KP+32+hi*8]);qn3=*reinterpret_cast<const bf16x8*>(&Qn[(long)r32*KP+48+hi*8]); }
   { float sacc=pB0[0]+pB0[1]; _Pragma("unroll") for(int r=2;r<16;++r)sacc+=pB0[r]; _Pragma("unroll") for(int r=0;r<16;++r)sacc+=pB1[r]; l_reg+=sacc;
     pw0=(u32x4){PKW(pB0,0),PKW(pB0,2),PKW(pB0,4),PKW(pB0,6)};pw1=(u32x4){PKW(pB0,8),PKW(pB0,10),PKW(pB0,12),PKW(pB0,14)};pw2=(u32x4){PKW(pB1,0),PKW(pB1,2),PKW(pB1,4),PKW(pB1,6)};pw3=(u32x4){PKW(pB1,8),PKW(pB1,10),PKW(pB1,12),PKW(pB1,14)};
     SBAR(); pv(o,vb0+sl_cur,PAF(0),PAF(1),PAF(2),PAF(3)); }
@@ -1336,12 +1379,33 @@
             PHASE_LOCALS();
             bf16_t* Z = (bf16_t*)(ws + WS_BIG); bf16_t* OB = (bf16_t*)(ws + WS_OBUF); float* LSE = (float*)(ws + WS_LSE);
             LAS char* shm = (LAS char*)lds;
-            float BrefA, BrefB, BrefC;
+            float BrefC;
             LAS float* mxscr = (LAS float*)(shm + att::LDS_TAB + 4096);
+#define MK_POLA(ii, PA) const int ida_##PA = vcu * 3 + ((ii) % 3); const int bgh_##PA = ida_##PA >> 5, sub_##PA = ida_##PA & 31; const int g_##PA = (bgh_##PA % 12) >> 2; \
+            const int rate_##PA = g_##PA == 0 ? 1 : (g_##PA == 1 ? 4 : 16); const int rho_##PA = g_##PA == 0 ? 0 : (g_##PA == 1 ? (sub_##PA >> 3) : (sub_##PA >> 1)); const int u_##PA = g_##PA == 0 ? sub_##PA : (g_##PA == 1 ? (sub_##PA & 7) : (sub_##PA & 1)); \
+            const att::PolA PA{Z, LSE, tab, bgh_##PA / 12, g_##PA, bgh_##PA & 3, rate_##PA, rho_##PA, u_##PA, (SEQ / rate_##PA) / 64, (ii) >= 3}
+            LAS float* tab = (LAS float*)(shm + att::LDS_TAB);
+            LAS float* tabB = (LAS float*)(shm + att::B2_TAB);
+            const float* rpb = args.in[5] + (size_t)l * 8 * 15 * 31;
+            const float* rbt = args.in[1];
+            int tab_gh;
+            bf16x8 qnC0, qnC1, qnC2, qnC3;
+            { const int id0 = vcu * 2; const int bh0 = id0 >> 5; const int b0_ = bh0 >> 3, h0_ = bh0 & 7, qb0_ = id0 & 31;
+              attp::attn_prestage<ZSL>((const attp::bf16*)(Z + zplane(60 + h0_) + (size_t)(b0_ * SEQ + qb0_ * 256 + wave * 32) * ZSL), (const attp::bf16*)(Z + zplane(68 + (h0_ >> 2)) + (size_t)(b0_ * SEQ) * ZSL),
+                                       (const attp::bf16*)(Z + zplane(70 + (h0_ >> 2)) + (size_t)(b0_ * SEQ) * ZSL), shm, qnC0, qnC1, qnC2, qnC3); }
             { const float* gq = args.in[4] + l * 6 * 64;
-              if (tid < 64) { float v[6];
-#pragma unroll
-                  for (int t = 0; t < 6; ++t) v[t] = fabsf(gq[t * 64 + tid]);
+              float v[6] = {0.f, 0.f, 0.f, 0.f, 0.f, 0.f};
+              if (tid < 64) {
+#pragma unroll
+                  for (int t = 0; t < 6; ++t) v[t] = fabsf(gq[t * 64 + tid]); }
+              const int hB = (vcu >> 4) & 7;
+              float bmx = 0.f;
+              for (int e = tid; e < 16 * 128; e += 512) { const int dr = e >> 7, dc = (e & 127) - 48; const float tv = dr == 15 ? NEGBIG : ((dc >= 0 && dc <= 30) ? rpb[hB * 465 + dr * 31 + dc] * LOG2E : 0.f); tabB[e] = tv; if (dr != 15) bmx = fmaxf(bmx, tv); }
+              const float bv = (tid < 32 * 12) ? fabsf(rbt[tid]) * LOG2E : 0.f;
+              float tabv = NEGBIG;
+              { MK_POLA(0, Pz); tab_gh = Pz.g * 4 + Pz.h;
+                if (tid < 255) { const int d = tid - 127; tabv = (d >= -64 && d <= 64) ? rbt[att::t5_bucket(d * Pz.rate) * 12 + Pz.g * 4 + Pz.h] * LOG2E : NEGBIG; } }
+              if (tid < 64) {
 #pragma unroll
                   for (int o = 1; o < 64; o <<= 1)
 #pragma unroll
@@ -1349,34 +1413,32 @@
                   if (tid == 0) {
 #pragma unroll
                       for (int t = 0; t < 6; ++t) mxscr[8 + t] = v[t]; } }
-              __syncthreads();
-              BrefA = 64.0f * mxscr[8] * mxscr[9] * C2 * 1.02f; BrefB = 64.0f * mxscr[10] * mxscr[11] * C2 * 1.02f; BrefC = 64.0f * mxscr[12] * mxscr[13] * C2 * 1.02f; }
+              const float bmxr = block_max8(bmx, mxscr, tid);
+              const float bvr = block_max8(bv, mxscr, tid);
+              BrefC = 64.0f * mxscr[12] * mxscr[13] * C2 * 1.02f;
+              const float BrefA0 = 64.0f * mxscr[8] * mxscr[9] * C2 * 1.02f + bvr;
+              if (tid < 255) tab[tid] = tabv - BrefA0;
+              if (tid == 0) { mxscr[14] = 64.0f * mxscr[10] * mxscr[11] * C2 * 1.02f + bmxr;
+                              mxscr[15] = BrefA0; }
+              __syncthreads(); }
 #pragma unroll 1
             for (int i = 0; i < 2 * TIME_C * ATT_DO_C; ++i) { const int id = vcu * 2 + (i & 1); const int bh = id >> 5; const int b = bh >> 3, h = bh & 7, qb = id & 31;
                 const bf16_t* Qw = Z + zplane(60 + h) + (size_t)(b * SEQ + qb * 256 + wave * 32) * ZSL;
                 const bf16_t* Kh = Z + zplane(68 + (h >> 2)) + (size_t)(b * SEQ) * ZSL; const bf16_t* Vh = Z + zplane(70 + (h >> 2)) + (size_t)(b * SEQ) * ZSL;
                 bf16_t* Ow = OB + (size_t)(b * SEQ + qb * 256 + wave * 32) * OP + 768 + 64 * h;
-                attp::attn_unit<8, ZSL, OP, true>((const attp::bf16*)Qw, (const attp::bf16*)Kh, (const attp::bf16*)Vh, (attp::bf16*)Ow, SEQ / 64, BrefC, shm); }
-            LAS float* tab = (LAS float*)(shm + att::LDS_TAB);
-            const float* rpb = args.in[5] + (size_t)l * 8 * 15 * 31;
+                const bool nxt = ((i & 1) == 0) && (i + 1 < 2 * TIME_C * ATT_DO_C);
+                attp::attn_unit<8, ZSL, OP, true>((const attp::bf16*)Qw, (const attp::bf16*)Kh, (const attp::bf16*)Vh, (attp::bf16*)Ow, SEQ / 64, BrefC, shm,
+                                                  (i & 1) == 1 ? 1 : ((i == 0 && ATT_PRE0) ? 2 : 0), nxt ? (const attp::bf16*)(Qw + (size_t)256 * ZSL) : (const attp::bf16*)nullptr, qnC0, qnC1, qnC2, qnC3); }
             for (int rep = 0; rep < TIME_B * ATT_DO_B; ++rep) { const int idb = vcu;
-                const int hB = (idb >> 4) & 7;
-                LAS float* tabB = (LAS float*)(shm + att::B2_TAB);
-                float bmx = 0.f;
-                for (int e = tid; e < 16 * 128; e += 512) { const int dr = e >> 7, dc = (e & 127) - 48; const float tv = dr == 15 ? NEGBIG : ((dc >= 0 && dc <= 30) ? rpb[hB * 465 + dr * 31 + dc] * LOG2E : 0.f); tabB[e] = tv; if (dr != 15) bmx = fmaxf(bmx, tv); }
-                const float BrefBu = BrefB + block_max8(bmx, mxscr, tid);
-                att::unit_b8(Z, OB, tabB, (idb >> 7) & 1, hB, 8 * (idb & 15), BrefBu, shm); }
-            const float* rbt = args.in[1];
-            { const float bv = (tid < 32 * 12) ? fabsf(rbt[tid]) * LOG2E : 0.f; BrefA += block_max8(bv, mxscr, tid); }
-#define MK_POLA(ii, PA) const int ida_##PA = vcu * 3 + ((ii) % 3); const int bgh_##PA = ida_##PA >> 5, sub_##PA = ida_##PA & 31; const int g_##PA = (bgh_##PA % 12) >> 2; \
-            const int rate_##PA = g_##PA == 0 ? 1 : (g_##PA == 1 ? 4 : 16); const int rho_##PA = g_##PA == 0 ? 0 : (g_##PA == 1 ? (sub_##PA >> 3) : (sub_##PA >> 1)); const int u_##PA = g_##PA == 0 ? sub_##PA : (g_##PA == 1 ? (sub_##PA & 7) : (sub_##PA & 1)); \
-            const att::PolA PA{Z, LSE, tab, bgh_##PA / 12, g_##PA, bgh_##PA & 3, rate_##PA, rho_##PA, u_##PA, (SEQ / rate_##PA) / 64, (ii) >= 3}
-            int tab_gh = -1;
+                const float BrefBu = mxscr[14];
+                att::unit_b8(Z, OB, tabB, (idb >> 7) & 1, (idb >> 4) & 7, 8 * (idb & 15), BrefBu, shm); }
+            const float BrefA = mxscr[15];
+            bf16x8 qnA0 = {}, qnA1 = {}, qnA2 = {}, qnA3 = {};
 #pragma unroll 1
             for (int i = 3 * (TIME_A - 1); i >= 0 && i < 3 * TIME_A * ATT_DO_A; i = (i == 5 ? 0 : (i == 2 ? 99 : i + 1))) { MK_POLA(i, Pc); MK_POLA((i % 3) + 1 < 3 ? i + 1 : i, Pn);
                 if (Pc.g * 4 + Pc.h != tab_gh) { tab_gh = Pc.g * 4 + Pc.h;
-                    if (tid < 255) { const int d = tid - 127; tab[tid] = (d >= -64 && d <= 64) ? rbt[att::t5_bucket(d * Pc.rate) * 12 + Pc.g * 4 + Pc.h] * LOG2E : NEGBIG; } }
-                att::unit_simple<att::PolA>(Pc, (i % 3) > 0, Pn, (i % 3) + 1 < 3, BrefA, shm); }
+                    if (tid < 255) { const int d = tid - 127; tab[tid] = ((d >= -64 && d <= 64) ? rbt[att::t5_bucket(d * Pc.rate) * 12 + Pc.g * 4 + Pc.h] * LOG2E : NEGBIG) - BrefA; } }
+                att::unit_simple<att::PolA>(Pc, (i % 3) > 0, Pn, (i % 3) + 1 < 3, BrefA, shm, qnA0, qnA1, qnA2, qnA3); }
 #undef MK_POLA
         }
         SEAM(pb + 2);
```

Result: no change. 1.769 ms (-1.5%).
